# Kernel tuning notes

Measured on AMD Instinct MI355X. Metric: run time of the kernel, lower is better.

## Reference

```python
"""Two consecutive layers of a hybrid diffusion / flow-matching backbone over latent tokens,
with the context as an un-noised prefix of the same trunk.

Inputs:
  x      (BATCH, SEQ, D_MODEL)      noisy latent tokens, flattened grid: row = t // GRID_W, col = t % GRID_W
  c      (BATCH, D_MODEL)           per-sample conditioning (timestep embedding + pooled condition)
  ctx    (BATCH, CTX_LEN, D_MODEL)  context tokens (no grid, no position)
  c_ctx  (D_MODEL,)                 learned constant modulation vector for context tokens
  + learned parameters, stacked over layers (all layers / even layers / odd layers)
Output:
  (BATCH, SEQ, D_MODEL) latent residual stream after DEPTH layers.

Even layers: windowed GQA with per-head sink (8 heads) || 2-D neighbourhood attention (8 heads),
             one combined input projection, concatenated heads, one output projection.
Odd layers:  multi-head latent attention (low-rank KV, decoupled 2-D rotary key).
Every layer: adaLN-modulated pre-RMSNorm sub-layers with gated residuals, then a squared-ReLU MLP.
Context tokens use the same weights, are modulated by c_ctx and read only context tokens;
latent queries read their latent selection plus all context keys in one softmax.
"""
import jax
import jax.numpy as jnp
from jax import lax

D_MODEL = 1024
BATCH = 2
SEQ = 8192
DEPTH = 2

GRID_W = 64
CTX_LEN = 256
HEAD_DIM = 64
A_HEADS = 8
A_KV_HEADS = 2
A_WINDOW = 128
A_BLOCK = 128
B_HEADS = 8
NA_ROWS = 8
NA_COLS = 16
QA_W = A_HEADS * HEAD_DIM
KVA_W = A_KV_HEADS * HEAD_DIM
QKVB_W = B_HEADS * HEAD_DIM
EVEN_SPLITS = (QA_W, QA_W + KVA_W, QA_W + 2 * KVA_W, QA_W + 2 * KVA_W + QKVB_W, QA_W + 2 * KVA_W + 2 * QKVB_W)
EVEN_IN = QA_W + 2 * KVA_W + 3 * QKVB_W
EVEN_OUT = (A_HEADS + B_HEADS) * HEAD_DIM
C_HEADS = 16
C_Q_RANK = 384
C_KV_RANK = 256
C_NOPE = 64
C_ROPE = 32
C_V = 64
C_IN = C_Q_RANK + C_KV_RANK + C_ROPE
C_OUT = C_HEADS * C_V
Q_BLOCK = 128
D_FF = 4 * D_MODEL
N_EVEN = (DEPTH + 1) // 2
N_ODD = DEPTH // 2
ROPE_THETA = 10000.0
NORM_EPS = 1e-6
NEG_INF = -1e30


def rms_norm(x, g):
    xf = x.astype(jnp.float32)
    y = xf * lax.rsqrt(jnp.mean(xf * xf, axis=-1, keepdims=True) + NORM_EPS)
    return (y * g.astype(jnp.float32)).astype(x.dtype)


def modulate(h, shift, scale):
    return h * (1 + scale) + shift


def adaln(cond, w, b):
    m = jax.nn.silu(cond) @ w + b
    return jnp.split(m[:, None, :], 6, axis=-1)


def rope_1d(x, pos):
    half = x.shape[-1] // 2
    inv = ROPE_THETA ** (-jnp.arange(half, dtype=jnp.float32) / half)
    ang = pos.astype(jnp.float32)[:, None] * inv[None, :]
    cos, sin = jnp.cos(ang)[:, None, :], jnp.sin(ang)[:, None, :]
    x1, x2 = x[..., :half], x[..., half:]
    return jnp.concatenate([x1 * cos - x2 * sin, x1 * sin + x2 * cos], axis=-1).astype(x.dtype)


def rope_2d(x, row, col):
    half = x.shape[-1] // 2
    return jnp.concatenate([rope_1d(x[..., :half], row), rope_1d(x[..., half:], col)], axis=-1)


def squared_relu_mlp(h, w1, w2):
    return jnp.square(jax.nn.relu(h @ w1)) @ w2


def ctx_self_attention(q, k, v, scale, sink=None):
    bsz, n, hq, dq = q.shape
    g = k.shape[2]
    r = hq // g
    qg = q.reshape(bsz, n, g, r, dq)
    s = jnp.einsum('bqgrd,bkgd->bgrqk', qg, k, preferred_element_type=jnp.float32) * scale
    if sink is not None:
        sk = jnp.broadcast_to(sink.astype(jnp.float32).reshape(g, r)[None, :, :, None, None], (bsz, g, r, n, 1))
        s = jnp.concatenate([s, sk], axis=-1)
    p = jax.nn.softmax(s, axis=-1)[..., :n].astype(v.dtype)
    o = jnp.einsum('bgrqk,bkgd->bqgrd', p, v)
    return o.reshape(bsz, n, hq * v.shape[-1])


def window_attention(q, k, v, kc, vc, sink):
    bsz, seq, hq, d = q.shape
    g = k.shape[2]
    r = hq // g
    nb = seq // A_BLOCK
    qb = q.reshape(bsz, nb, A_BLOCK, g, r, d)

    def band(t):
        tb = jnp.pad(t.reshape(bsz, nb, A_BLOCK, g, d), ((0, 0), (1, 1), (0, 0), (0, 0), (0, 0)))
        return jnp.concatenate([tb[:, :-2], tb[:, 1:-1], tb[:, 2:]], axis=2)

    kb, vb = band(k), band(v)
    qpos = jnp.arange(seq).reshape(nb, A_BLOCK)
    kpos = (jnp.arange(nb)[:, None] - 1) * A_BLOCK + jnp.arange(3 * A_BLOCK)[None, :]
    valid = ((kpos[:, None, :] >= 0) & (kpos[:, None, :] < seq)
             & (jnp.abs(qpos[:, :, None] - kpos[:, None, :]) <= A_WINDOW))
    scale = d ** -0.5
    s_loc = jnp.einsum('bnqgrd,bnkgd->bngrqk', qb, kb, preferred_element_type=jnp.float32) * scale
    s_loc = jnp.where(valid[None, :, None, None], s_loc, NEG_INF)
    s_ctx = jnp.einsum('bnqgrd,bcgd->bngrqc', qb, kc, preferred_element_type=jnp.float32) * scale
    s_sink = jnp.broadcast_to(sink.astype(jnp.float32).reshape(g, r)[None, None, :, :, None, None],
                              (bsz, nb, g, r, A_BLOCK, 1))
    p = jax.nn.softmax(jnp.concatenate([s_loc, s_ctx, s_sink], axis=-1), axis=-1).astype(v.dtype)
    nloc = 3 * A_BLOCK
    nctx = kc.shape[1]
    o = (jnp.einsum('bngrqk,bnkgd->bnqgrd', p[..., :nloc], vb)
         + jnp.einsum('bngrqc,bcgd->bnqgrd', p[..., nloc:nloc + nctx], vc))
    return o.reshape(bsz, seq, hq * d)


def neighbourhood_attention(q, k, v, kc, vc, rpb, rows_n):
    bsz, _, h, d = q.shape
    kh = min(NA_ROWS, rows_n)
    r = jnp.arange(rows_n)
    row_idx = jnp.clip(r - kh // 2, 0, rows_n - kh)[:, None] + jnp.arange(kh)[None, :]
    cq = jnp.arange(GRID_W)
    c0 = jnp.clip(cq - NA_COLS // 2, 0, GRID_W - NA_COLS)
    col_ok = (cq[None, :] >= c0[:, None]) & (cq[None, :] < c0[:, None] + NA_COLS)
    dri = row_idx - r[:, None] + NA_ROWS - 1
    dci = jnp.clip(cq[None, :] - cq[:, None], 1 - NA_COLS, NA_COLS - 1) + NA_COLS - 1
    bias = rpb.astype(jnp.float32)[:, dri[:, None, :, None], dci[None, :, None, :]]
    bias = jnp.moveaxis(bias, 0, 1)
    qg = q.reshape(bsz, rows_n, GRID_W, h, d)
    kg = k.reshape(bsz, rows_n, GRID_W, h, d)[:, row_idx]
    vg = v.reshape(bsz, rows_n, GRID_W, h, d)[:, row_idx]
    scale = d ** -0.5
    s_loc = jnp.einsum('brqhd,brikhd->brhqik', qg, kg, preferred_element_type=jnp.float32) * scale + bias[None]
    s_loc = jnp.where(col_ok[:, None, :], s_loc, NEG_INF).reshape(bsz, rows_n, h, GRID_W, kh * GRID_W)
    s_ctx = jnp.einsum('brqhd,bchd->brhqc', qg, kc, preferred_element_type=jnp.float32) * scale
    p = jax.nn.softmax(jnp.concatenate([s_loc, s_ctx], axis=-1), axis=-1).astype(v.dtype)
    nloc = kh * GRID_W
    p_loc = p[..., :nloc].reshape(bsz, rows_n, h, GRID_W, kh, GRID_W)
    o = jnp.einsum('brhqik,brikhd->brqhd', p_loc, vg) + jnp.einsum('brhqc,bchd->brqhd', p[..., nloc:], vc)
    return o.reshape(bsz, rows_n * GRID_W, h * d)


def blockwise_dense_attention(q, k, v, kc, vc, scale):
    bsz, seq, h, dq = q.shape
    nb = seq // Q_BLOCK
    kall = jnp.concatenate([kc, k], axis=1)
    vall = jnp.concatenate([vc, v], axis=1)
    qb = jnp.moveaxis(q.reshape(bsz, nb, Q_BLOCK, h, dq), 1, 0)

    def one_block(qblk):
        s = jnp.einsum('bqhd,bkhd->bhqk', qblk, kall, preferred_element_type=jnp.float32) * scale
        p = jax.nn.softmax(s, axis=-1).astype(vall.dtype)
        return jnp.einsum('bhqk,bkhd->bqhd', p, vall)

    o = lax.map(one_block, qb)
    return jnp.moveaxis(o, 0, 1).reshape(bsz, seq, h * v.shape[-1])


def even_mixer(h_lat, h_ctx, row, col, rows_n, w_in, w_out, a_qn, a_kn, a_sink, b_qn, b_kn, b_rpb, need_ctx_out):
    def heads(hh):
        bsz, n, _ = hh.shape
        qa, ka, va, qb, kb, vb = jnp.split(hh @ w_in, EVEN_SPLITS, axis=-1)
        qa = rms_norm(qa.reshape(bsz, n, A_HEADS, HEAD_DIM), a_qn)
        ka = rms_norm(ka.reshape(bsz, n, A_KV_HEADS, HEAD_DIM), a_kn)
        va = va.reshape(bsz, n, A_KV_HEADS, HEAD_DIM)
        qb = rms_norm(qb.reshape(bsz, n, B_HEADS, HEAD_DIM), b_qn)
        kb = rms_norm(kb.reshape(bsz, n, B_HEADS, HEAD_DIM), b_kn)
        vb = vb.reshape(bsz, n, B_HEADS, HEAD_DIM)
        return qa, ka, va, qb, kb, vb

    qa, ka, va, qb, kb, vb = heads(h_lat)
    qa_c, ka_c, va_c, qb_c, kb_c, vb_c = heads(h_ctx)
    qa = rope_2d(qa, row, col)
    ka = rope_2d(ka, row, col)
    o_a = window_attention(qa, ka, va, ka_c, va_c, a_sink)
    o_b = neighbourhood_attention(qb, kb, vb, kb_c, vb_c, b_rpb, rows_n)
    y_lat = jnp.concatenate([o_a, o_b], axis=-1) @ w_out
    y_ctx = None
    if need_ctx_out:
        scale = HEAD_DIM ** -0.5
        oa_c = ctx_self_attention(qa_c, ka_c, va_c, scale, a_sink)
        ob_c = ctx_self_attention(qb_c, kb_c, vb_c, scale)
        y_ctx = jnp.concatenate([oa_c, ob_c], axis=-1) @ w_out
    return y_lat, y_ctx


def mla_project(hh, w_in, qa_norm, kva_norm, w_uq, w_ukv, qn_nope, qn_rope, kn_nope, kn_rope):
    bsz, n, _ = hh.shape
    cq, ckv, kr = jnp.split(hh @ w_in, (C_Q_RANK, C_Q_RANK + C_KV_RANK), axis=-1)
    q = (rms_norm(cq, qa_norm) @ w_uq).reshape(bsz, n, C_HEADS, C_NOPE + C_ROPE)
    kv = (rms_norm(ckv, kva_norm) @ w_ukv).reshape(bsz, n, C_HEADS, C_NOPE + C_V)
    q_nope = rms_norm(q[..., :C_NOPE], qn_nope)
    q_rope = rms_norm(q[..., C_NOPE:], qn_rope)
    k_nope = rms_norm(kv[..., :C_NOPE], kn_nope)
    v = kv[..., C_NOPE:]
    k_rope = rms_norm(kr[:, :, None, :], kn_rope)
    return q_nope, q_rope, k_nope, k_rope, v


def odd_mixer(h_lat, h_ctx, row, col, w_in, qa_norm, kva_norm, w_uq, w_ukv,
              qn_nope, qn_rope, kn_nope, kn_rope, w_out, need_ctx_out):
    q_nope, q_rope, k_nope, k_rope, v = mla_project(h_lat, w_in, qa_norm, kva_norm, w_uq, w_ukv,
                                                    qn_nope, qn_rope, kn_nope, kn_rope)
    q = jnp.concatenate([q_nope, rope_2d(q_rope, row, col)], axis=-1)
    k_rope = rope_2d(k_rope, row, col)
    k = jnp.concatenate([k_nope, jnp.broadcast_to(k_rope, k_nope.shape[:-1] + (C_ROPE,))], axis=-1)
    qc_nope, qc_rope, kc_nope, kc_rope, vc = mla_project(h_ctx, w_in, qa_norm, kva_norm, w_uq, w_ukv,
                                                         qn_nope, qn_rope, kn_nope, kn_rope)
    kc = jnp.concatenate([kc_nope, jnp.broadcast_to(kc_rope, kc_nope.shape[:-1] + (C_ROPE,))], axis=-1)
    scale = (C_NOPE + C_ROPE) ** -0.5
    y_lat = blockwise_dense_attention(q, k, v, kc, vc, scale) @ w_out
    y_ctx = None
    if need_ctx_out:
        qc = jnp.concatenate([qc_nope, qc_rope], axis=-1)
        y_ctx = ctx_self_attention(qc, kc, vc, scale) @ w_out
    return y_lat, y_ctx


def setup_inputs(seed: int = 0) -> dict:
    key = jax.random.key(seed)
    ks = jax.random.split(key, 32)
    f32 = jnp.float32

    def nrm(k, shape, fan_in):
        return jax.random.normal(k, shape, f32) * fan_in ** -0.5

    def gain(k, shape):
        return 1.0 + 0.05 * jax.random.normal(k, shape, f32)

    return {
        'x': jax.random.normal(ks[0], (BATCH, SEQ, D_MODEL), f32),
        'c': jax.random.normal(ks[1], (BATCH, D_MODEL), f32),
        'ctx': jax.random.normal(ks[2], (BATCH, CTX_LEN, D_MODEL), f32),
        'c_ctx': jax.random.normal(ks[3], (D_MODEL,), f32),
        'ada_w': nrm(ks[4], (DEPTH, D_MODEL, 6 * D_MODEL), D_MODEL),
        'ada_b': 0.02 * jax.random.normal(ks[5], (DEPTH, 6 * D_MODEL), f32),
        'norm_mix': gain(ks[6], (DEPTH, D_MODEL)),
        'norm_mlp': gain(ks[7], (DEPTH, D_MODEL)),
        'mlp_w1': nrm(ks[8], (DEPTH, D_MODEL, D_FF), D_MODEL),
        'mlp_w2': nrm(ks[9], (DEPTH, D_FF, D_MODEL), D_FF),
        'e_w_in': nrm(ks[10], (N_EVEN, D_MODEL, EVEN_IN), D_MODEL),
        'e_w_out': nrm(ks[11], (N_EVEN, EVEN_OUT, D_MODEL), EVEN_OUT),
        'a_q_norm': gain(ks[12], (N_EVEN, HEAD_DIM)),
        'a_k_norm': gain(ks[13], (N_EVEN, HEAD_DIM)),
        'a_sink': jax.random.normal(ks[14], (N_EVEN, A_HEADS), f32),
        'b_q_norm': gain(ks[15], (N_EVEN, HEAD_DIM)),
        'b_k_norm': gain(ks[16], (N_EVEN, HEAD_DIM)),
        'b_rpb': 0.1 * jax.random.normal(ks[17], (N_EVEN, B_HEADS, 2 * NA_ROWS - 1, 2 * NA_COLS - 1), f32),
        'o_w_in': nrm(ks[18], (N_ODD, D_MODEL, C_IN), D_MODEL),
        'o_qa_norm': gain(ks[19], (N_ODD, C_Q_RANK)),
        'o_kva_norm': gain(ks[20], (N_ODD, C_KV_RANK)),
        'o_w_uq': nrm(ks[21], (N_ODD, C_Q_RANK, C_HEADS * (C_NOPE + C_ROPE)), C_Q_RANK),
        'o_w_ukv': nrm(ks[22], (N_ODD, C_KV_RANK, C_HEADS * (C_NOPE + C_V)), C_KV_RANK),
        'o_qn_nope': gain(ks[23], (N_ODD, C_NOPE)),
        'o_qn_rope': gain(ks[24], (N_ODD, C_ROPE)),
        'o_kn_nope': gain(ks[25], (N_ODD, C_NOPE)),
        'o_kn_rope': gain(ks[26], (N_ODD, C_ROPE)),
        'o_w_out': nrm(ks[27], (N_ODD, C_OUT, D_MODEL), C_OUT),
    }


def reference(x, c, ctx, c_ctx, ada_w, ada_b, norm_mix, norm_mlp, mlp_w1, mlp_w2,
              e_w_in, e_w_out, a_q_norm, a_k_norm, a_sink, b_q_norm, b_k_norm, b_rpb,
              o_w_in, o_qa_norm, o_kva_norm, o_w_uq, o_w_ukv,
              o_qn_nope, o_qn_rope, o_kn_nope, o_kn_rope, o_w_out):
    seq = x.shape[1]
    rows_n = seq // GRID_W
    t = jnp.arange(seq, dtype=jnp.int32)
    row, col = t // GRID_W, t % GRID_W
    for i in range(DEPTH):
        last = i == DEPTH - 1
        j = i // 2
        sh1, sc1, g1, sh2, sc2, g2 = adaln(c, ada_w[i], ada_b[i])
        csh1, csc1, cg1, csh2, csc2, cg2 = adaln(c_ctx[None, :], ada_w[i], ada_b[i])
        h_lat = modulate(rms_norm(x, norm_mix[i]), sh1, sc1)
        h_ctx = modulate(rms_norm(ctx, norm_mix[i]), csh1, csc1)
        if i % 2 == 0:
            y_lat, y_ctx = even_mixer(h_lat, h_ctx, row, col, rows_n, e_w_in[j], e_w_out[j],
                                      a_q_norm[j], a_k_norm[j], a_sink[j],
                                      b_q_norm[j], b_k_norm[j], b_rpb[j], not last)
        else:
            y_lat, y_ctx = odd_mixer(h_lat, h_ctx, row, col, o_w_in[j], o_qa_norm[j], o_kva_norm[j],
                                     o_w_uq[j], o_w_ukv[j], o_qn_nope[j], o_qn_rope[j],
                                     o_kn_nope[j], o_kn_rope[j], o_w_out[j], not last)
        x = x + g1 * y_lat
        x = x + g2 * squared_relu_mlp(modulate(rms_norm(x, norm_mlp[i]), sh2, sc2), mlp_w1[i], mlp_w2[i])
        if not last:
            ctx = ctx + cg1 * y_ctx
            ctx = ctx + cg2 * squared_relu_mlp(modulate(rms_norm(ctx, norm_mlp[i]), csh2, csc2),
                                               mlp_w1[i], mlp_w2[i])
    return x
```

## Files before the change

### kernel.hip

```cpp
#include <hip/hip_runtime.h>
#include <cstdio>
#include <cstdint>
namespace pg8 {
#define PG8_LAS __attribute__((address_space(3)))
typedef unsigned short bf16_t;
typedef short bf16x8 __attribute__((ext_vector_type(8)));
typedef float f32x4 __attribute__((ext_vector_type(4)));
typedef unsigned u32x4 __attribute__((ext_vector_type(4)));
typedef unsigned u32x2 __attribute__((ext_vector_type(2)));
typedef unsigned u32x6 __attribute__((ext_vector_type(6)));
typedef unsigned u32x16 __attribute__((ext_vector_type(16)));
typedef __bf16 bf16x32 __attribute__((ext_vector_type(32)));
constexpr int BM = 256, BK = 64, HALF = 128, HTB = HALF * BK * 2  , STAGE_BYTES = 8 * HTB, NXCD = 8, WGM = 8;

__host__ __device__ __forceinline__ int lds_byte(int r, int c) { const int st = (r >> 4) * 2 + (c >> 5), rr = r & 15, cc = c & 31, ob = rr * 64 + cc * 2; return st * 1024 + (ob ^ (((ob >> 9) & 1) << 5)); }
__host__ __device__ __forceinline__ void stage_rc(int b, int& R, int& C) { const int st = b / 1024, sb = b % 1024, swz = sb ^ (((sb >> 9) & 1) << 5); R = (st >> 1) * 16 + swz / 64; C = (st & 1) * 32 + (swz % 64) / 2; }
__host__ __device__ __forceinline__ int perm32(int rho) { const int n = rho >> 4, i = rho & 15; return 8 * (i >> 2) + 4 * n + (i & 3); }

struct Unit { int pm, pn, kinfo; };
struct Gemm { const bf16_t* A; const bf16_t* Bt; int M, N, K; };

struct StaticOrder {
    int nM, nN, nwg, G, c, ntK;
    int xtiles, xsh;
    __host__ __device__ void init(int M, int N, int K, int G_, int c_, int extra_rows = 0, int S = 1) { nM = M / BM; nN = N / BM; nwg = nM * nN; G = G_; c = c_; ntK = K / BK;
        xtiles = (extra_rows / BM) * nN; xsh = S; }
    __host__ __device__ bool next(int i, Unit& u) const {
        const long L = (long)i * G + c;
        if (L >= nwg) {
            if (xtiles == 0) return false;
            const int nb = (nwg - c + G - 1) / G;
            const int nbc = c < nwg ? nb : 0;
            const long e = (long)(i - nbc) * G + ((c + G - (nwg % G)) % G);
            if (e >= ((long)xtiles << xsh)) return false;
            const int tile = (int)(e >> xsh), ks = (int)e & ((1 << xsh) - 1), xnt = ntK >> xsh;
            u.pm = nM + tile / nN; u.pn = tile % nN; u.kinfo = (ks * xnt) | (xnt << 8) | (1 << 16); return true;
        }
        int wgid = (int)L; { const int q = nwg / NXCD, r = nwg % NXCD, xcd = wgid % NXCD, off = wgid / NXCD; wgid = (xcd < r ? xcd * (q + 1) : r * (q + 1) + (xcd - r) * q) + off; }
        const int nig = WGM * nN, gid = wgid / nig, fm = gid * WGM, gsz = (nM - fm) < WGM ? (nM - fm) : WGM;
        u.pm = fm + ((wgid % nig) % gsz); u.pn = (wgid % nig) / gsz; u.kinfo = ntK << 8; return true;
    }
    __device__ __forceinline__ void a_ready(const Unit&) const {}
    __device__ __forceinline__ void done(const Unit&) const {}
};

__device__ __forceinline__ unsigned cvt_pk_bf16(float lo, float hi) { unsigned r; asm volatile("v_cvt_pk_bf16_f32 %0, %1, %2" : "=v"(r) : "v"(lo), "v"(hi)); return r; }
__device__ __forceinline__ u32x2 pk4bf(f32x4 y) { u32x2 r; r.x = cvt_pk_bf16(y[0], y[1]); r.y = cvt_pk_bf16(y[2], y[3]); return r; }
__device__ __forceinline__ f32x4 unpk4bf(u32x2 w) { f32x4 r; r[0] = __builtin_bit_cast(float, w.x << 16); r[1] = __builtin_bit_cast(float, w.x & 0xffff0000u); r[2] = __builtin_bit_cast(float, w.y << 16); r[3] = __builtin_bit_cast(float, w.y & 0xffff0000u); return r; }
struct EpiAny {
    static constexpr bool AFTER_DRAIN = false;
    int mode; const float* base; void* out; float* ctxres; const float* gate; int ldc, relu2; PG8_LAS unsigned char* scr = nullptr;
    __device__ __forceinline__ bool perm() const { return mode == 1; }
    __device__ __forceinline__ bool headmode() const { return mode == 3; }
    __device__ __forceinline__ static float xsh(float v, int mask, int lane) { return __builtin_bit_cast(float, __builtin_amdgcn_ds_bpermute((lane ^ mask) << 2, __builtin_bit_cast(int, v))); }
    __device__ __forceinline__ void head_epilogue(const f32x4 (&acc)[2][2][4][2], const Unit& u, int wr, int wc, int fr, int fq) const {
        const int H = 4 * u.pn + wc, kind = relu2, lane = fr + 16 * fq;
        const bool f6 = kind != 0 && base[448] != 0.f;
        int cls, gsel; float qs = 1.f;
        if (kind == 0) { if (H < 8) { cls = 2; gsel = 0; qs = 0.125f * 1.4426950408889634f; } else if (H < 10) { cls = 2; gsel = 1; } else if (H < 12) { cls = 0; gsel = 0; }
                         else if (H < 20) { cls = 1; gsel = 2; qs = 0.125f * 1.4426950408889634f; } else if (H < 28) { cls = 1; gsel = 3; } else { cls = 0; gsel = 0; } }
        else if (kind == 1) { qs = f6 ? 1.5349124f : 0.10206207261596575f * 1.4426950408889634f; if (H < 16) { cls = 1; gsel = 4; } else { cls = 3; gsel = 5; } }
        else { if (H < 16) { cls = 1; gsel = 6; if (f6) qs = 1.5349124f; } else { cls = 0; gsel = 0; } }
        const bool lat = u.pm < 64;
        const bool k6 = f6 && kind == 2 && H < 16;
        bf16_t* O = (bf16_t*)out;
        const int col0 = u.pn * BM + 64 * wc + 8 * fq;
        f32x4 gv[2][2];
#pragma unroll
        for (int bj = 0; bj < 2; ++bj)
#pragma unroll
            for (int n = 0; n < 2; ++n) gv[bj][n] = *(const f32x4*)(base + gsel * 64 + 32 * bj + 8 * fq + 4 * n);
#pragma unroll
        for (int ai = 0; ai < 2; ++ai)
#pragma unroll
            for (int m = 0; m < 4; ++m) {
                const int row = u.pm * BM + ai * HALF + wr * 64 + m * 16 + fr;
                f32x4 v[2][2];
#pragma unroll
                for (int bj = 0; bj < 2; ++bj)
#pragma unroll
                    for (int n = 0; n < 2; ++n) v[bj][n] = acc[ai][bj][m][n];
                if (cls != 0) {
                    float s0 = 0.f, s1 = 0.f;
#pragma unroll
                    for (int n = 0; n < 2; ++n)
#pragma unroll
                        for (int e = 0; e < 4; ++e) { s0 += v[0][n][e] * v[0][n][e]; s1 += v[1][n][e] * v[1][n][e]; }
                    if (cls != 3) { s0 += s1; s0 += xsh(s0, 16, lane); s0 += xsh(s0, 32, lane); s0 = s0 * (1.f / 64.f); s1 = s0; }
                    else { s0 += xsh(s0, 16, lane); s0 += xsh(s0, 32, lane); s1 += xsh(s1, 16, lane); s1 += xsh(s1, 32, lane); s0 *= (1.f / 32.f); s1 *= (1.f / 32.f); }
                    const float r0 = 1.f / sqrtf(s0 + 1e-6f), r1 = 1.f / sqrtf(s1 + 1e-6f);
#pragma unroll
                    for (int n = 0; n < 2; ++n) { v[0][n] = v[0][n] * r0 * gv[0][n]; v[1][n] = v[1][n] * r1 * gv[1][n]; }
                    if (lat && cls == 2) {
                        const int t = row & 8191;
#pragma unroll
                        for (int bj = 0; bj < 2; ++bj) { const int pos = bj == 0 ? (t >> 6) : (t & 63); const float sgn = fq < 2 ? -1.f : 1.f;
#pragma unroll
                            for (int n = 0; n < 2; ++n) { const float* cs = gate + pos * 16 + 8 * (fq & 1) + 4 * n; const f32x4 c = *(const f32x4*)cs, sn = *(const f32x4*)(cs + 2048);
                                f32x4 p;
#pragma unroll
                                for (int e = 0; e < 4; ++e) p[e] = xsh(v[bj][n][e], 32, lane);
                                v[bj][n] = v[bj][n] * c + (p * sgn) * sn; } }
                    }
                    if (lat && cls == 3) {
                        const int t = row & 8191; const int pos = fq < 2 ? (t >> 6) : (t & 63); const float sgn = (fq & 1) ? 1.f : -1.f;
#pragma unroll
                        for (int bj = 0; bj < 2; ++bj)
#pragma unroll
                            for (int n = 0; n < 2; ++n) { const float* cs = gate + 4096 + pos * 8 + 4 * n; const f32x4 c = *(const f32x4*)cs, sn = *(const f32x4*)(cs + 1024);
                                f32x4 p;
#pragma unroll
                                for (int e = 0; e < 4; ++e) p[e] = xsh(v[bj][n][e], 16, lane);
                                v[bj][n] = v[bj][n] * c + (p * sgn) * sn; }
                    }
                    if (qs != 1.f) {
#pragma unroll
                        for (int bj = 0; bj < 2; ++bj)
#pragma unroll
                            for (int n = 0; n < 2; ++n) v[bj][n] = v[bj][n] * qs; }
                }
                if (k6) {
                    PG8_LAS unsigned char* sw = scr + (wr * 4 + wc) * 1024 + fr * 64;
                    unsigned char* img = (unsigned char*)ctxres + ((size_t)(row >> 6) * 16 + H) * 3072;
                    const int key = row & 63;
#pragma unroll
                    for (int bj = 0; bj < 2; ++bj) {
                        u32x4 w; w.x = cvt_pk_bf16(v[bj][0][0], v[bj][0][1]); w.y = cvt_pk_bf16(v[bj][0][2], v[bj][0][3]); w.z = cvt_pk_bf16(v[bj][1][0], v[bj][1][1]); w.w = cvt_pk_bf16(v[bj][1][2], v[bj][1][3]);
                        *(PG8_LAS u32x4*)(sw + fq * 16) = w;
                        asm volatile("s_waitcnt lgkmcnt(0)" ::: "memory");
                        if (fq == 0) {
                            const u32x4 a0 = *(PG8_LAS u32x4*)(sw), a1 = *(PG8_LAS u32x4*)(sw + 16), a2 = *(PG8_LAS u32x4*)(sw + 32), a3 = *(PG8_LAS u32x4*)(sw + 48);
                            const u32x16 all = {a0.x, a0.y, a0.z, a0.w, a1.x, a1.y, a1.z, a1.w, a2.x, a2.y, a2.z, a2.w, a3.x, a3.y, a3.z, a3.w};
                            const u32x6 c = __builtin_amdgcn_cvt_scalef32_pk32_fp6_bf16(__builtin_bit_cast(bf16x32, all), 1.0f);
                            *(u32x4*)(img + bj * 1024 + key * 16) = (u32x4){c[0], c[1], c[2], c[3]};
                            *(u32x2*)(img + 2048 + bj * 512 + key * 8) = (u32x2){c[4], c[5]};
                        }
                        asm volatile("s_waitcnt lgkmcnt(0)" ::: "memory");
                    }
                    continue;
                }
                bf16_t* rowp = O + (size_t)row * ldc + col0;
#pragma unroll
                for (int bj = 0; bj < 2; ++bj) { u32x4 w; w.x = cvt_pk_bf16(v[bj][0][0], v[bj][0][1]); w.y = cvt_pk_bf16(v[bj][0][2], v[bj][0][3]); w.z = cvt_pk_bf16(v[bj][1][0], v[bj][1][1]); w.w = cvt_pk_bf16(v[bj][1][2], v[bj][1][3]);
                    *(u32x4*)(rowp + 32 * bj) = w; }
            }
    }
    __device__ __forceinline__ void operator()(const f32x4 (&acc)[2][2][4][2], const Unit& u, int wr, int wc, int fr, int fq) const {
        asm volatile("" : "+v"(fr), "+v"(fq));
        if (mode == 1) {
            bf16_t* O = (bf16_t*)out;
            const int row0 = u.pm * BM + wr * 64 + fr, col0 = u.pn * BM + wc * 32 + 8 * fq;
#pragma unroll
            for (int ai = 0; ai < 2; ++ai)
#pragma unroll
                for (int m = 0; m < 4; ++m) { bf16_t* rowp = O + (size_t)(row0 + ai * HALF + m * 16) * ldc + col0;
#pragma unroll
                    for (int bj = 0; bj < 2; ++bj) { f32x4 v0 = acc[ai][bj][m][0], v1 = acc[ai][bj][m][1];
                        if (relu2) {
#pragma unroll
                            for (int e = 0; e < 4; ++e) { float a = fmaxf(v0[e], 0.f), b = fmaxf(v1[e], 0.f); v0[e] = a * a; v1[e] = b * b; } }
                        u32x4 w; w.x = cvt_pk_bf16(v0[0], v0[1]); w.y = cvt_pk_bf16(v0[2], v0[3]); w.z = cvt_pk_bf16(v1[0], v1[1]); w.w = cvt_pk_bf16(v1[2], v1[3]);
                        *(u32x4*)(rowp + bj * HALF) = w; } }
            return;
        }
        if (mode == 3) { head_epilogue(acc, u, wr, wc, fr, fq); return; }
        const int t0 = u.pm * BM; const bool split = (u.kinfo >> 16) != 0; const int cond = t0 < 8192 ? 0 : (t0 < 16384 ? 1 : 2);
        const int col0 = u.pn * BM + wc * 32 + 4 * fq; const float* g = gate + cond * 6144 + col0;
        f32x4 gv[2][2];
#pragma unroll
        for (int bj = 0; bj < 2; ++bj)
#pragma unroll
            for (int n = 0; n < 2; ++n) gv[bj][n] = *(const f32x4*)(g + bj * HALF + n * 16);
        if (split) {
            const int ks = (u.kinfo & 255) / ((u.kinfo >> 8) & 255);
            float* op = ctxres + (size_t)ks * (512 * 1024) + (size_t)(t0 - 16384) * 1024;
#pragma unroll
            for (int ai = 0; ai < 2; ++ai)
#pragma unroll
                for (int m = 0; m < 4; ++m) { const size_t off = (size_t)(wr * 64 + fr + ai * HALF + m * 16) * 1024 + col0;
#pragma unroll
                    for (int bj = 0; bj < 2; ++bj)
#pragma unroll
                        for (int n = 0; n < 2; ++n) *(f32x4*)(op + off + bj * HALF + n * 16) = gv[bj][n] * acc[ai][bj][m][n]; }
            return;
        }
#define PG8_RES_LOOP(LOADB, STOREO) _Pragma("unroll") for (int ai = 0; ai < 2; ++ai) _Pragma("unroll") for (int m = 0; m < 4; ++m) { const size_t off = (size_t)(wr * 64 + fr + ai * HALF + m * 16) * 1024 + col0; \
            _Pragma("unroll") for (int bj = 0; bj < 2; ++bj) _Pragma("unroll") for (int n = 0; n < 2; ++n) { const size_t o2 = off + bj * HALF + n * 16; f32x4 b; LOADB; const f32x4 y = b + gv[bj][n] * acc[ai][bj][m][n]; STOREO; } }
        if (relu2 == 2) { const float* bp = base + (size_t)t0 * 1024; bf16_t* op = (bf16_t*)out + (size_t)t0 * 1024;
            PG8_RES_LOOP(b = *(const f32x4*)(bp + o2), *(u32x2*)(op + o2) = pk4bf(y)); }
        else if (relu2 == 3) { const bf16_t* bp = (const bf16_t*)base + (size_t)t0 * 1024; bf16_t* op = (bf16_t*)out + (size_t)t0 * 1024;
            PG8_RES_LOOP(const u32x2 w = *(const u32x2*)(bp + o2); b = unpk4bf(w), *(u32x2*)(op + o2) = pk4bf(y)); }
        else { const bf16_t* bp = (const bf16_t*)base + (size_t)t0 * 1024; float* op = (float*)out + (size_t)t0 * 1024;
            PG8_RES_LOOP(const u32x2 w = *(const u32x2*)(bp + o2); b = unpk4bf(w), *(f32x4*)(op + o2) = y); }
#undef PG8_RES_LOOP
    }
};

template <class Epi, class Sched, bool ALIGN_EPI = false, bool SP2 = false>
__device__ __forceinline__ void gemm_phase(PG8_LAS unsigned char* lds, const Gemm g, const Sched& S, const Epi& E, const int tid) {
    const int wid = __builtin_amdgcn_readfirstlane(tid >> 6), lane = tid & 63, wr = wid >> 2, wc = wid & 3, fr = lane & 15, fq = lane >> 4;
    const int K = g.K;
    unsigned voffA[2], voffB[2];
#pragma unroll
    for (int i = 0; i < 2; ++i) { int R, C; stage_rc(tid * 16 + i * 8192, R, C); const int Rb = E.headmode() ? (64 * (R >> 5) + perm32(R & 31)) : (E.perm() ? ((R & ~31) + perm32(R & 31)) : R);
        voffA[i] = (unsigned)(R * K + C) * 2u; voffB[i] = (unsigned)(Rb * K + C) * 2u; }
    const size_t kstep = (size_t)(BK * 2);
    const size_t hstep = (size_t)HALF * K * 2;
    const size_t tstep = 2 * hstep;
    const size_t hstepB = E.headmode() ? (size_t)32 * K * 2 : hstep;
    const unsigned ldsw = (unsigned)wid * 1024u;
    const int aoff = lds_byte(wr * 64 + fr, fq * 8), boff = lds_byte(wc * 32 + fr, fq * 8);
#define PG8_SA(b, h) (((b) * 2 + (h)) * HTB)
#define PG8_SB(b, h) ((4 + (b) * 2 + (h)) * HTB)
#define PG8_STAGE(bufoff, gbase, voff) do { _Pragma("unroll") for (int _i = 0; _i < 2; ++_i) \
        __builtin_amdgcn_global_load_lds((const unsigned*)((const char*)(gbase) + (voff)[_i]), (PG8_LAS unsigned*)(lds + (bufoff) + ldsw + _i * 8192), 16, 0, 0); } while (0)
#define PG8_LDA(dst, b, h) do { _Pragma("unroll") for (int m = 0; m < 4; ++m) _Pragma("unroll") for (int k = 0; k < 2; ++k) dst[m][k] = *(const PG8_LAS bf16x8*)(lds + PG8_SA(b, h) + aoff + m * 2048 + k * 1024); } while (0)
#define PG8_LDB(dst, b, h) do { _Pragma("unroll") for (int n = 0; n < 2; ++n) _Pragma("unroll") for (int k = 0; k < 2; ++k) dst[n][k] = *(const PG8_LAS bf16x8*)(lds + PG8_SB(b, h) + boff + n * 2048 + k * 1024); } while (0)
#define PG8_MMA(ai, bj, At, Bt) do { __builtin_amdgcn_s_setprio(1); _Pragma("unroll") for (int m = 0; m < 4; ++m) _Pragma("unroll") for (int n = 0; n < 2; ++n) _Pragma("unroll") for (int k = 0; k < 2; ++k) \
        acc[ai][bj][m][n] = __builtin_amdgcn_mfma_f32_16x16x32_bf16(Bt[n][k], At[m][k], acc[ai][bj][m][n], 0, 0, 0); __builtin_amdgcn_s_setprio(0); } while (0)
#define PG8_WAIT_V(n) asm volatile("s_waitcnt vmcnt(" #n ")" ::: "memory")
#define PG8_WAIT_L(n) asm volatile("s_waitcnt lgkmcnt(" #n ")" ::: "memory")
#define PG8_BAR __builtin_amdgcn_s_barrier()
#define PG8_SCHED __builtin_amdgcn_sched_barrier(0)
    Unit cur, nxt; int ui = 0;
    if (!S.next(0, cur)) return;
    f32x4 acc[2][2][4][2];
#pragma unroll
    for (int a = 0; a < 2; ++a)
#pragma unroll
        for (int b = 0; b < 2; ++b)
#pragma unroll
            for (int m = 0; m < 4; ++m)
#pragma unroll
                for (int n = 0; n < 2; ++n) acc[a][b][m][n] = (f32x4){0.f, 0.f, 0.f, 0.f};
    bf16x8 At[4][2], B0[2][2], B1[2][2];
    const char* cA = (const char*)g.A + (size_t)cur.pm * tstep + (size_t)(cur.kinfo & 255) * (BK * 2); const char* cB = (const char*)g.Bt + (size_t)cur.pn * tstep + (size_t)(cur.kinfo & 255) * (BK * 2);
    S.a_ready(cur);
    if constexpr (SP2) {
        PG8_STAGE(PG8_SB(0, 0), cB, voffB); PG8_STAGE(PG8_SB(0, 1), cB + hstepB, voffB); PG8_STAGE(PG8_SA(0, 0), cA, voffA); PG8_STAGE(PG8_SA(0, 1), cA + hstep, voffA);
        if (wr == 1) PG8_BAR;
        PG8_WAIT_V(2); PG8_BAR;
        PG8_STAGE(PG8_SB(1, 0), cB + kstep, voffB); PG8_STAGE(PG8_SA(1, 0), cA + kstep, voffA); PG8_STAGE(PG8_SB(1, 1), cB + hstepB + kstep, voffB);
        PG8_WAIT_V(6); PG8_BAR;
    } else {
        PG8_STAGE(PG8_SB(0, 0), cB, voffB); PG8_STAGE(PG8_SA(0, 0), cA, voffA); PG8_STAGE(PG8_SB(0, 1), cB + hstepB, voffB); PG8_STAGE(PG8_SA(0, 1), cA + hstep, voffA);
        if (wr == 1) PG8_BAR;
        PG8_WAIT_V(4); PG8_BAR;
        PG8_STAGE(PG8_SB(1, 0), cB + kstep, voffB); PG8_STAGE(PG8_SA(1, 0), cA + kstep, voffA); PG8_STAGE(PG8_SB(1, 1), cB + hstepB + kstep, voffB);
        PG8_WAIT_V(6); PG8_BAR;
    }
    for (;;) {
        const bool has_next = S.next(ui + 1, nxt);
        const char* nA = has_next ? (const char*)g.A + (size_t)nxt.pm * tstep + (size_t)(nxt.kinfo & 255) * (BK * 2) : cA; const char* nB = has_next ? (const char*)g.Bt + (size_t)nxt.pn * tstep + (size_t)(nxt.kinfo & 255) * (BK * 2) : cB;
        const int nt = (cur.kinfo >> 8) & 255;
        for (int t = 0; t < nt; t += 2) {
            const bool last = (t == nt - 2);
            const char* a1 = cA + (size_t)(t + 1) * kstep;
            const char* a2 = last ? nA : cA + (size_t)(t + 2) * kstep; const char* b2 = last ? nB : cB + (size_t)(t + 2) * kstep;
            const char* a3 = a2 + kstep; const char* b3 = b2 + kstep;
            if (last && has_next) S.a_ready(nxt);
            if constexpr (SP2) {
            PG8_LDB(B0, 0, 0); PG8_LDB(B1, 0, 1); PG8_SCHED; PG8_LDA(At, 0, 0); PG8_STAGE(PG8_SA(1, 1), a1 + hstep, voffA);
            PG8_WAIT_V(8); PG8_WAIT_L(0); PG8_BAR; PG8_MMA(0, 0, At, B0); PG8_MMA(0, 1, At, B1); PG8_BAR; PG8_SCHED;
            PG8_LDA(At, 0, 1); PG8_STAGE(PG8_SB(0, 0), b2, voffB); PG8_STAGE(PG8_SB(0, 1), b2 + hstepB, voffB); PG8_STAGE(PG8_SA(0, 0), a2, voffA);
            PG8_WAIT_V(8); PG8_WAIT_L(0); PG8_BAR; PG8_MMA(1, 0, At, B0); PG8_MMA(1, 1, At, B1); PG8_BAR; PG8_SCHED;
            PG8_LDB(B0, 1, 0); PG8_LDB(B1, 1, 1); PG8_SCHED; PG8_LDA(At, 1, 0); PG8_STAGE(PG8_SA(0, 1), a2 + hstep, voffA);
            PG8_WAIT_V(8); PG8_WAIT_L(0); PG8_BAR; PG8_MMA(0, 0, At, B0); PG8_MMA(0, 1, At, B1); PG8_BAR; PG8_SCHED;
            PG8_LDA(At, 1, 1); PG8_STAGE(PG8_SB(1, 0), b3, voffB); PG8_STAGE(PG8_SB(1, 1), b3 + hstepB, voffB); PG8_STAGE(PG8_SA(1, 0), a3, voffA);
            PG8_WAIT_V(8); PG8_WAIT_L(0); PG8_BAR; PG8_MMA(1, 0, At, B0); PG8_MMA(1, 1, At, B1); PG8_BAR; PG8_SCHED;
            } else {
            PG8_LDB(B0, 0, 0); PG8_SCHED; PG8_LDA(At, 0, 0); PG8_STAGE(PG8_SA(1, 1), a1 + hstep, voffA);
            PG8_WAIT_L(8); PG8_BAR; PG8_WAIT_L(0); PG8_MMA(0, 0, At, B0); PG8_BAR; PG8_SCHED;
            PG8_LDB(B1, 0, 1); PG8_STAGE(PG8_SB(0, 0), b2, voffB);
            PG8_BAR; PG8_WAIT_L(0); PG8_MMA(0, 1, At, B1); PG8_BAR;
            PG8_LDA(At, 0, 1); PG8_STAGE(PG8_SA(0, 0), a2, voffA);
            PG8_BAR; PG8_WAIT_L(0); PG8_MMA(1, 0, At, B0); PG8_BAR; PG8_SCHED;
            PG8_STAGE(PG8_SB(0, 1), b2 + hstepB, voffB);
            PG8_WAIT_V(6); PG8_BAR; PG8_MMA(1, 1, At, B1); PG8_BAR;
            PG8_LDB(B0, 1, 0); PG8_SCHED; PG8_LDA(At, 1, 0); PG8_STAGE(PG8_SA(0, 1), a2 + hstep, voffA);
            PG8_WAIT_L(8); PG8_BAR; PG8_WAIT_L(0); PG8_MMA(0, 0, At, B0); PG8_BAR; PG8_SCHED;
            PG8_LDB(B1, 1, 1); PG8_STAGE(PG8_SB(1, 0), b3, voffB);
            PG8_BAR; PG8_WAIT_L(0); PG8_MMA(0, 1, At, B1); PG8_BAR;
            PG8_LDA(At, 1, 1); PG8_STAGE(PG8_SA(1, 0), a3, voffA);
            PG8_BAR; PG8_WAIT_L(0); PG8_MMA(1, 0, At, B0); PG8_BAR; PG8_SCHED;
            PG8_STAGE(PG8_SB(1, 1), b3 + hstepB, voffB);
            PG8_WAIT_V(6); PG8_BAR; PG8_MMA(1, 1, At, B1); PG8_BAR;
            }
        }
        if constexpr (ALIGN_EPI) { if (wr == 0) PG8_BAR; }
        if constexpr (!Epi::AFTER_DRAIN) { E(acc, cur, wr, wc, fr, fq); S.done(cur); }
        if (!has_next) break;
#pragma unroll
        for (int a = 0; a < 2; ++a)
#pragma unroll
            for (int b = 0; b < 2; ++b)
#pragma unroll
                for (int m = 0; m < 4; ++m)
#pragma unroll
                    for (int n = 0; n < 2; ++n) acc[a][b][m][n] = (f32x4){0.f, 0.f, 0.f, 0.f};
        cur = nxt; cA = nA; cB = nB; ++ui;
        if constexpr (ALIGN_EPI) { if (wr == 1) PG8_BAR; }
    }
    PG8_WAIT_V(0);
    if constexpr (!ALIGN_EPI) { if (wr == 0) PG8_BAR; }
    PG8_BAR;
    if constexpr (Epi::AFTER_DRAIN) { E.fused(acc, cur, wr, wc, fr, fq, lds, wid, lane); S.done(cur); }
#undef PG8_SA
#undef PG8_SB
#undef PG8_STAGE
#undef PG8_LDA
#undef PG8_LDB
#undef PG8_MMA
#undef PG8_WAIT_V
#undef PG8_WAIT_L
#undef PG8_BAR
#undef PG8_SCHED
}
}
namespace att {
#define ATT_LAS __attribute__((address_space(3)))
typedef unsigned short bf16;
typedef short bf16x8 __attribute__((ext_vector_type(8)));
typedef short s16x4 __attribute__((ext_vector_type(4)));
typedef float f32x16 __attribute__((ext_vector_type(16)));
typedef unsigned u32x4 __attribute__((ext_vector_type(4)));
typedef ATT_LAS char lchar;
constexpr int KBUF = 12288, VBUF = 16384;
constexpr int L_K = 0, L_V = 2 * KBUF, L_WS = L_V + 2 * VBUF, L_RPB = L_WS + 2048, L_END = L_RPB + 2048;
constexpr float LOG2E = 1.4426950408889634f;
#define ATT_SBAR() __builtin_amdgcn_sched_barrier(0)
__device__ __forceinline__ int crow(int r, int hi) { return (r & 3) + 8 * (r >> 2) + 4 * hi; }
__device__ __forceinline__ unsigned cvtpk(float lo, float hi) { unsigned r; asm volatile("v_cvt_pk_bf16_f32 %0, %1, %2" : "=v"(r) : "v"(lo), "v"(hi)); return r; }
__device__ __forceinline__ int v_st(int k, int c) { const int kk = (k & ~0xC) | ((k & 4) << 1) | ((k & 8) >> 1); return ((kk >> 3) * 4 + (c >> 5)) * 512 + ((kk & 7) * 32 + (c & 31)) * 2; }
__device__ __forceinline__ int v_rd_base(int lane) { return ((lane & 3) << 3) | (((lane >> 2) & 3) << 6) | (((lane >> 4) & 1) << 5) | (((lane >> 5) & 1) << 8); }
constexpr int v_rd_off(int d0, int ks, int half) { return d0 * 512 + ks * 4096 + half * 2048; }
template <int OFF> __device__ __forceinline__ s16x4 tr_read(unsigned vb) {
  s16x4 r; asm volatile("ds_read_b64_tr_b16 %0, %1 offset:%2" : "=&v"(r) : "v"(vb), "i"(OFF) : "memory"); return r;
}
template <int D0> __device__ __forceinline__ void pv_one(f32x16& od, unsigned vb, bf16x8 pa0, bf16x8 pa1, bf16x8 pa2, bf16x8 pa3) {
  const s16x4 l0 = tr_read<v_rd_off(D0, 0, 0)>(vb), h0 = tr_read<v_rd_off(D0, 0, 1)>(vb), l1 = tr_read<v_rd_off(D0, 1, 0)>(vb), h1 = tr_read<v_rd_off(D0, 1, 1)>(vb);
  const s16x4 l2 = tr_read<v_rd_off(D0, 2, 0)>(vb), h2 = tr_read<v_rd_off(D0, 2, 1)>(vb), l3 = tr_read<v_rd_off(D0, 3, 0)>(vb), h3 = tr_read<v_rd_off(D0, 3, 1)>(vb);
  asm volatile("s_waitcnt lgkmcnt(0)" ::: "memory"); ATT_SBAR();
#define ATT_PK(L, H) (bf16x8){L[0], L[1], L[2], L[3], H[0], H[1], H[2], H[3]}
  od = __builtin_amdgcn_mfma_f32_32x32x16_bf16(pa0, ATT_PK(l0, h0), od, 0, 0, 0);
  od = __builtin_amdgcn_mfma_f32_32x32x16_bf16(pa1, ATT_PK(l1, h1), od, 0, 0, 0);
  od = __builtin_amdgcn_mfma_f32_32x32x16_bf16(pa2, ATT_PK(l2, h2), od, 0, 0, 0);
  od = __builtin_amdgcn_mfma_f32_32x32x16_bf16(pa3, ATT_PK(l3, h3), od, 0, 0, 0);
#undef ATT_PK
}

template <int DKC, class U>
__device__ __forceinline__ void unit(const U& u, lchar* lds, int tid) {
  asm volatile("" : "+v"(tid));
  const int lane = tid & 63, r32 = lane & 31, hi = lane >> 5;
  const int wid = __builtin_amdgcn_readfirstlane(tid >> 6);
  lchar* Kl = lds + L_K; lchar* Vl = lds + L_V;
  ATT_LAS float* ws = (ATT_LAS float*)(lds + L_WS) + wid * 64;
  bf16x8 qr[DKC / 2];
#pragma unroll
  for (int d0 = 0; d0 < DKC / 2; ++d0) qr[d0] = *(const bf16x8*)u.qptr(wid, r32, d0, hi);
  const int vrow = tid >> 3, vch = tid & 7, vst = v_st(vrow, vch * 8);
  const int krow0 = tid & 63, kch0 = tid >> 6;
  const bool k2 = (DKC > 8) && (tid < 64 * (DKC - 8));
  const unsigned vb0 = (unsigned)(uintptr_t)Vl + (unsigned)v_rd_base(lane);
  bf16x8 kst0, kst1 = {}, vstr;
  const int NT = u.nt();
#define ATT_SLOAD(t) do { const long R_ = u.krow(t); kst0 = *(const bf16x8*)u.kptr(R_ + krow0, kch0); if (k2) kst1 = *(const bf16x8*)u.kptr(R_ + krow0, 8 + kch0); \
    vstr = *(const bf16x8*)u.vptr(R_ + vrow, vch); } while (0)
#define ATT_SWRITE(b) do { *(ATT_LAS bf16x8*)(Kl + (b) * KBUF + kch0 * 1024 + krow0 * 16) = kst0; if (k2) *(ATT_LAS bf16x8*)(Kl + (b) * KBUF + (8 + kch0) * 1024 + krow0 * 16) = kst1; \
    *(ATT_LAS bf16x8*)(Vl + (b) * VBUF + vst) = vstr; } while (0)
  float m_reg = -1e30f, l_reg = 0.f; f32x16 o[2]; o[0] = f32x16{}; o[1] = f32x16{};
  ATT_SLOAD(0); ATT_SWRITE(0); __syncthreads();
  for (int t = 0; t < NT; ++t) {
    const int buf = t & 1;
    if (t + 1 < NT) ATT_SLOAD(t + 1);
    if (!u.skip(t, wid)) {
      f32x16 p0 = f32x16{}, p1 = f32x16{};
      { const lchar* kb = Kl + buf * KBUF + hi * 1024 + r32 * 16;
#pragma unroll
        for (int d0 = 0; d0 < DKC / 2; ++d0) {
          const bf16x8 b0 = *(const ATT_LAS bf16x8*)(kb + d0 * 2048);
          const bf16x8 b1 = *(const ATT_LAS bf16x8*)(kb + d0 * 2048 + 512);
          p0 = __builtin_amdgcn_mfma_f32_32x32x16_bf16(b0, qr[d0], p0, 0, 0, 0);
          p1 = __builtin_amdgcn_mfma_f32_32x32x16_bf16(b1, qr[d0], p1, 0, 0, 0); } }
      u.mask(p0, p1, t, wid, r32, hi);
      float pmax = p0[0];
#pragma unroll
      for (int r = 1; r < 16; ++r) pmax = fmaxf(pmax, p0[r]);
#pragma unroll
      for (int r = 0; r < 16; ++r) pmax = fmaxf(pmax, p1[r]);
      { auto rr = __builtin_amdgcn_permlane32_swap(__float_as_uint(pmax), __float_as_uint(pmax), false, false);
        pmax = fmaxf(__uint_as_float(rr[0]), __uint_as_float(rr[1])); }
      const float mn = fmaxf(m_reg, pmax);
      const float alpha = __builtin_amdgcn_exp2f(m_reg - mn);
      m_reg = mn;
#pragma unroll
      for (int r = 0; r < 16; ++r) { p0[r] = __builtin_amdgcn_exp2f(p0[r] - mn); p1[r] = __builtin_amdgcn_exp2f(p1[r] - mn); }
      float ps = 0.f;
#pragma unroll
      for (int r = 0; r < 16; ++r) ps += p0[r];
#pragma unroll
      for (int r = 0; r < 16; ++r) ps += p1[r];
      { auto rr = __builtin_amdgcn_permlane32_swap(__float_as_uint(ps), __float_as_uint(ps), false, false);
        ps = __uint_as_float(rr[0]) + __uint_as_float(rr[1]); }
      l_reg = l_reg * alpha + ps;
      if (__any(alpha < 1.f)) {
        if (hi == 0) ws[r32] = alpha;
        asm volatile("s_waitcnt lgkmcnt(0)" ::: "memory");
#pragma unroll
        for (int r = 0; r < 16; ++r) { const float a = ws[crow(r, hi)]; o[0][r] *= a; o[1][r] *= a; }
      }
      bf16x8 pa0, pa1, pa2, pa3;
#define ATT_PK4(P, BASE, OUT) do { unsigned a0 = cvtpk(P[BASE + 0], P[BASE + 1]), a1 = cvtpk(P[BASE + 2], P[BASE + 3]);   \
    unsigned b0 = cvtpk(P[BASE + 4], P[BASE + 5]), b1 = cvtpk(P[BASE + 6], P[BASE + 7]);                              \
    auto r0 = __builtin_amdgcn_permlane32_swap(a0, b0, false, false); auto r1 = __builtin_amdgcn_permlane32_swap(a1, b1, false, false); \
    u32x4 w = {r0[0], r1[0], r0[1], r1[1]}; OUT = __builtin_bit_cast(bf16x8, w); } while (0)
      ATT_PK4(p0, 0, pa0); ATT_PK4(p0, 8, pa1); ATT_PK4(p1, 0, pa2); ATT_PK4(p1, 8, pa3);
#undef ATT_PK4
      const unsigned vb = vb0 + (unsigned)(buf * VBUF);
      pv_one<0>(o[0], vb, pa0, pa1, pa2, pa3); pv_one<1>(o[1], vb, pa0, pa1, pa2, pa3);
    }
    if (t + 1 < NT) ATT_SWRITE(buf ^ 1);
    __syncthreads();
  }
#undef ATT_SLOAD
#undef ATT_SWRITE
  { const float sk = u.sink(wid); l_reg += __builtin_amdgcn_exp2f(sk - m_reg); }
  if (hi == 0) ws[r32] = l_reg;
  asm volatile("s_waitcnt lgkmcnt(0)" ::: "memory");
  float rli[16];
#pragma unroll
  for (int r = 0; r < 16; ++r) rli[r] = __builtin_amdgcn_rcpf(ws[crow(r, hi)]);
#pragma unroll
  for (int r = 0; r < 16; ++r) { bf16* op = u.orow(wid, crow(r, hi));
    op[r32] = (bf16)(cvtpk(o[0][r] * rli[r], 0.f) & 0xffffu); op[32 + r32] = (bf16)(cvtpk(o[1][r] * rli[r], 0.f) & 0xffffu); }
  asm volatile("s_waitcnt lgkmcnt(0)" ::: "memory");
}

constexpr int ROWS_LAT = 16384;
struct UWin {
  const bf16* QKV; bf16* O; const float* sinkp; int b, n, g, hh; int i0, cnt;
  __device__ __forceinline__ void init() { i0 = (n == 0) ? 2 : 0; cnt = (n == 0 || n == 63) ? 4 : 6; }
  __device__ __forceinline__ int nt() const { return 4 + cnt; }
  __device__ __forceinline__ int kpos0(int t) const { return 128 * (n - 1) + 64 * (i0 + t - 4); }
  __device__ __forceinline__ long krow(int t) const { return t < 4 ? (long)(ROWS_LAT + 256 * b + 64 * t) : (long)(8192 * b + kpos0(t)); }
  __device__ __forceinline__ const bf16* kptr(long row, int ch) const { return QKV + row * 2304 + 512 + 64 * g + ch * 8; }
  __device__ __forceinline__ const bf16* vptr(long row, int ch) const { return QKV + row * 2304 + 640 + 64 * g + ch * 8; }
  __device__ __forceinline__ int head(int wid) const { return 4 * g + 2 * hh + (wid >> 2); }
  __device__ __forceinline__ int qpos0(int wid) const { return 128 * n + 32 * (wid & 3); }
  __device__ __forceinline__ const bf16* qptr(int wid, int r32, int d0, int hi) const { return QKV + (long)(8192 * b + qpos0(wid) + r32) * 2304 + 64 * head(wid) + 16 * d0 + 8 * hi; }
  __device__ __forceinline__ bool skip(int t, int wid) const { if (t < 4) return false; const int k0 = kpos0(t), q0 = qpos0(wid); return (k0 + 63 < q0 - 128) || (k0 > q0 + 31 + 128); }
  __device__ __forceinline__ void mask(f32x16& p0, f32x16& p1, int t, int wid, int r32, int hi) const {
    if (t < 4) return;
    const int dq = kpos0(t) - (qpos0(wid) + r32);
#pragma unroll
    for (int r = 0; r < 16; ++r) { const int d = dq + crow(r, hi); if (d > 128 || d < -128) p0[r] = -INFINITY; if (d + 32 > 128 || d + 32 < -128) p1[r] = -INFINITY; }
  }
  __device__ __forceinline__ float sink(int wid) const { return sinkp[head(wid)] * LOG2E; }
  __device__ __forceinline__ bf16* orow(int wid, int row) const { return O + (long)(8192 * b + qpos0(wid) + row) * 1024 + 64 * head(wid); }
};
struct UNa {
  const bf16* QKV; bf16* O; const ATT_LAS float* rpbl; int b, h, R4; int krlo, nloc;
  __device__ __forceinline__ static int clampi(int v, int lo, int hi_) { return v < lo ? lo : (v > hi_ ? hi_ : v); }
  __device__ __forceinline__ void init() { krlo = clampi(4 * R4 - 4, 0, 120); const int krhi = clampi(4 * R4 - 1, 0, 120) + 7; nloc = krhi - krlo + 1; }
  __device__ __forceinline__ int nt() const { return 4 + nloc; }
  __device__ __forceinline__ long krow(int t) const { return t < 4 ? (long)(ROWS_LAT + 256 * b + 64 * t) : (long)(8192 * b + 64 * (krlo + t - 4)); }
  __device__ __forceinline__ const bf16* kptr(long row, int ch) const { return QKV + row * 2304 + 1280 + 64 * h + ch * 8; }
  __device__ __forceinline__ const bf16* vptr(long row, int ch) const { return QKV + row * 2304 + 1792 + 64 * h + ch * 8; }
  __device__ __forceinline__ int qrow(int wid) const { return 4 * R4 + (wid >> 1); }
  __device__ __forceinline__ const bf16* qptr(int wid, int r32, int d0, int hi) const { return QKV + (long)(8192 * b + 64 * qrow(wid) + 32 * (wid & 1) + r32) * 2304 + 768 + 64 * h + 16 * d0 + 8 * hi; }
  __device__ __forceinline__ bool skip(int t, int wid) const { if (t < 4) return false; const int kr = krlo + t - 4, w0 = clampi(qrow(wid) - 4, 0, 120); return kr < w0 || kr > w0 + 7; }
  __device__ __forceinline__ void mask(f32x16& p0, f32x16& p1, int t, int wid, int r32, int hi) const {
    if (t < 4) return;
    const int kr = krlo + t - 4, qc = 32 * (wid & 1) + r32, c0 = clampi(qc - 8, 0, 48);
    const ATT_LAS float* brow = rpbl + (kr - qrow(wid) + 7) * 31 + 15;
#pragma unroll
    for (int r = 0; r < 16; ++r) {
      { const int kc = crow(r, hi); const bool ok = kc >= c0 && kc < c0 + 16; const float bv = brow[clampi(kc - qc, -15, 15)]; p0[r] = ok ? p0[r] + bv : -INFINITY; }
      { const int kc = 32 + crow(r, hi); const bool ok = kc >= c0 && kc < c0 + 16; const float bv = brow[clampi(kc - qc, -15, 15)]; p1[r] = ok ? p1[r] + bv : -INFINITY; } }
  }
  __device__ __forceinline__ float sink(int) const { return -INFINITY; }
  __device__ __forceinline__ bf16* orow(int wid, int row) const { return O + (long)(8192 * b + 64 * qrow(wid) + 32 * (wid & 1) + row) * 1024 + 512 + 64 * h; }
};
struct UCtx {
  const bf16* QKV; bf16* O; const float* sinkp; int b, hx; int qcol, kcol, vcol, ocol;
  __device__ __forceinline__ void init() { if (hx < 8) { qcol = 64 * hx; kcol = 512 + 64 * (hx >> 2); vcol = 640 + 64 * (hx >> 2); ocol = 64 * hx; }
    else { const int h = hx - 8; qcol = 768 + 64 * h; kcol = 1280 + 64 * h; vcol = 1792 + 64 * h; ocol = 512 + 64 * h; } }
  __device__ __forceinline__ int nt() const { return 4; }
  __device__ __forceinline__ long krow(int t) const { return (long)(ROWS_LAT + 256 * b + 64 * t); }
  __device__ __forceinline__ const bf16* kptr(long row, int ch) const { return QKV + row * 2304 + kcol + ch * 8; }
  __device__ __forceinline__ const bf16* vptr(long row, int ch) const { return QKV + row * 2304 + vcol + ch * 8; }
  __device__ __forceinline__ const bf16* qptr(int wid, int r32, int d0, int hi) const { return QKV + (long)(ROWS_LAT + 256 * b + 32 * wid + r32) * 2304 + qcol + 16 * d0 + 8 * hi; }
  __device__ __forceinline__ bool skip(int, int) const { return false; }
  __device__ __forceinline__ void mask(f32x16&, f32x16&, int, int, int, int) const {}
  __device__ __forceinline__ float sink(int) const { return hx < 8 ? sinkp[hx] * LOG2E : -INFINITY; }
  __device__ __forceinline__ bf16* orow(int wid, int row) const { return O + (long)(ROWS_LAT + 256 * b + 32 * wid + row) * 1024 + ocol; }
};
struct UDense {
  const bf16* Q; const bf16* KV; const bf16* KR; bf16* O; int b, h, qb;
  __device__ __forceinline__ int nt() const { return 132; }
  __device__ __forceinline__ long krow(int t) const { return t < 4 ? (long)(ROWS_LAT + 256 * b + 64 * t) : (long)(8192 * b + 64 * (t - 4)); }
  __device__ __forceinline__ const bf16* kptr(long row, int ch) const { return ch < 8 ? KV + row * 2048 + 64 * h + ch * 8 : KR + row * 32 + (ch - 8) * 8; }
  __device__ __forceinline__ const bf16* vptr(long row, int ch) const { return KV + row * 2048 + 1024 + 64 * h + ch * 8; }
  __device__ __forceinline__ const bf16* qptr(int wid, int r32, int d0, int hi) const { const bf16* qp = Q + (long)(8192 * b + 256 * qb + 32 * wid + r32) * 1536;
    return d0 < 4 ? qp + 64 * h + 16 * d0 + 8 * hi : qp + 1024 + 32 * h + 16 * (d0 - 4) + 8 * hi; }
  __device__ __forceinline__ bool skip(int, int) const { return false; }
  __device__ __forceinline__ void mask(f32x16&, f32x16&, int, int, int, int) const {}
  __device__ __forceinline__ float sink(int) const { return -INFINITY; }
  __device__ __forceinline__ bf16* orow(int wid, int row) const { return O + (long)(8192 * b + 256 * qb + 32 * wid + row) * 1024 + 64 * h; }
};
#undef ATT_SBAR
}
namespace attd {
typedef unsigned short bf16;
using bf16x8 = __attribute__((ext_vector_type(8))) short;
using s16x4 = __attribute__((ext_vector_type(4))) short;
using f32x16 = __attribute__((ext_vector_type(16))) float;
using u32x4 = __attribute__((ext_vector_type(4))) unsigned;
using i32x2 = __attribute__((ext_vector_type(2))) int;
using i32x4 = __attribute__((ext_vector_type(4))) int;
using i32x8 = __attribute__((ext_vector_type(8))) int;
using u32x6 = __attribute__((ext_vector_type(6))) unsigned;
using u32x16 = __attribute__((ext_vector_type(16))) unsigned;
typedef __bf16 bf16x32 __attribute__((ext_vector_type(32)));
constexpr int NW = 8, NT = 132, KSLOT = 5120, VSLOT = 8192;
constexpr int LDS_K = 0, LDS_V = 3 * KSLOT, LDS_WS = LDS_V + 3 * VSLOT, LDS_OST = LDS_WS + NW * 64 * 4, LDS_BYTES = LDS_OST + NW * 4096;
__device__ __forceinline__ int crow(int r, int hi) { return (r & 3) + 8 * (r >> 2) + 4 * hi; }
#define AF_SBAR() __builtin_amdgcn_sched_barrier(0)
__device__ __forceinline__ void glds16(unsigned voff, const void* sbase, unsigned lds_dst) { unsigned keep;
  asm volatile("s_mov_b32 %0, m0\n\ts_mov_b32 m0, %3\n\ts_nop 0\n\tglobal_load_lds_dwordx4 %1, %2\n\ts_mov_b32 m0, %0" : "=&s"(keep) : "v"(voff), "s"(sbase), "s"(lds_dst) : "memory"); }
typedef float f32x2_t __attribute__((ext_vector_type(2))); typedef __bf16 bf16x2_t __attribute__((ext_vector_type(2)));
__device__ __forceinline__ unsigned cvtpk_s(float lo, float hi) { f32x2_t v = {lo, hi}; bf16x2_t b = __builtin_convertvector(v, bf16x2_t); return __builtin_bit_cast(unsigned, b); }
#define AF_WAIT_BAR(N) asm volatile("s_waitcnt vmcnt(" #N ") lgkmcnt(0)\n\ts_barrier" ::: "memory")
typedef __attribute__((address_space(3))) const char* lds_cptr;
typedef short v4i16_t __attribute__((ext_vector_type(4)));
__device__ __forceinline__ i32x8 ld6(lds_cptr p16, lds_cptr p8) { const i32x4 a = *(const __attribute__((address_space(3))) i32x4*)p16; const i32x2 b = *(const __attribute__((address_space(3))) i32x2*)p8;
  return (i32x8){a.x, a.y, a.z, a.w, b.x, b.y, 0, 0}; }
__device__ __forceinline__ s16x4 vtr(lds_cptr p) { return __builtin_bit_cast(s16x4, __builtin_amdgcn_ds_read_tr16_b64_v4i16((__attribute__((address_space(3))) v4i16_t*)p)); }
__device__ __forceinline__ long tile_row(int b, int t) { return t < 4 ? (long)(16384 + 256 * b + 64 * t) : (long)(8192 * b + 64 * (t - 4)); }
__device__ __forceinline__ u32x6 to_fp6(u32x4 a0, u32x4 a1, u32x4 a2, u32x4 a3) { const u32x16 all = {a0.x, a0.y, a0.z, a0.w, a1.x, a1.y, a1.z, a1.w, a2.x, a2.y, a2.z, a2.w, a3.x, a3.y, a3.z, a3.w};
  return __builtin_amdgcn_cvt_scalef32_pk32_fp6_bf16(__builtin_bit_cast(bf16x32, all), 1.0f); }

__device__ __forceinline__ void dense_unit(int b, int h, int qb, const bf16* Q, const bf16* __restrict__ KV, const char* __restrict__ K6N, const char* __restrict__ K6R, bf16* O, char* shm, const int tid) {
  const int lane = tid & 63, r32 = lane & 31, hi = lane >> 5; const int wid = __builtin_amdgcn_readfirstlane(tid >> 6);
  const unsigned lds0 = (unsigned)(uintptr_t)shm;
  float* wsf = (float*)(shm + LDS_WS) + wid * 64;
  const bool wnp = wid < 3 || wid >= 5; const int pc = wnp ? (wid < 3 ? wid : wid - 5) : wid - 3;
  const unsigned voffK = (unsigned)(lane * 16);
  const char* sK = wnp ? K6N + h * 3072 + pc * 1024 : K6R + pc * 1024; const long kts = wnp ? 16 * 3072 : 2048;
  const unsigned voffV = (unsigned)((16 * (wid & 3) + (lane >> 2)) * 2048 + (wid >> 2) * 32 + (lane & 3) * 8) * 2u;
  const char* sV = (const char*)(KV + 1024 + 64 * h);
  const unsigned kdst = lds0 + LDS_K + (wnp ? pc * 1024 : 3072 + pc * 1024), vdst = lds0 + LDS_V + wid * 1024;
#define AF_DMA_K(t, ks) do { const long G_ = tile_row(b, (t)) >> 6; glds16(voffK, sK + G_ * kts, (unsigned)__builtin_amdgcn_readfirstlane(kdst + (ks))); } while (0)
#define AF_DMA_V(t, vs) do { const long R_ = tile_row(b, (t)); glds16(voffV, sV + R_ * 4096, (unsigned)__builtin_amdgcn_readfirstlane(vdst + (vs))); } while (0)
  const lds_cptr shm3 = (lds_cptr)shm;
  const lds_cptr kp16 = shm3 + LDS_K + hi * 1024 + r32 * 16;
  const lds_cptr kp8 = shm3 + LDS_K + 2048 + hi * 512 + r32 * 8;
  const lds_cptr vp0 = shm3 + LDS_V + ((lane >> 4) & 1) * 32 + (lane & 3) * 8 + (4 * hi + ((lane & 15) >> 2)) * 64;
  AF_DMA_K(0, 0); AF_DMA_V(0, 0); AF_DMA_K(1, KSLOT); AF_DMA_K(2, 2 * KSLOT);
  i32x8 qn, qr;
  { const bf16* qp = Q + (long)(8192 * b + 256 * qb + 32 * wid + r32) * 1536; const bf16* qa = qp + 64 * h + 32 * hi; const bf16* qc = qp + 1024 + 32 * h;
    const u32x6 n6 = to_fp6(*reinterpret_cast<const u32x4*>(qa), *reinterpret_cast<const u32x4*>(qa + 8), *reinterpret_cast<const u32x4*>(qa + 16), *reinterpret_cast<const u32x4*>(qa + 24));
    u32x6 r6 = to_fp6(*reinterpret_cast<const u32x4*>(qc), *reinterpret_cast<const u32x4*>(qc + 8), *reinterpret_cast<const u32x4*>(qc + 16), *reinterpret_cast<const u32x4*>(qc + 24));
    if (hi) r6 = (u32x6){0u, 0u, 0u, 0u, 0u, 0u};
    qn = (i32x8){(int)n6[0], (int)n6[1], (int)n6[2], (int)n6[3], (int)n6[4], (int)n6[5], 0, 0}; qr = (i32x8){(int)r6[0], (int)r6[1], (int)r6[2], (int)r6[3], (int)r6[4], (int)r6[5], 0, 0}; }
  float l_reg = 0.f; f32x16 o[2]; o[0] = f32x16{}; o[1] = f32x16{};
  f32x16 pA0, pA1, pB0, pB1; i32x8 kn0, kn1, kr0, kr1;
  int s_prev = 0, s_cur = 0, s_next = 1;
#define AF_ROT() do { s_prev = s_cur; s_cur = s_next; s_next = (s_next == 2) ? 0 : s_next + 1; } while (0)
#define AF_MF(a, b, c) __builtin_amdgcn_mfma_f32_32x32x16_bf16(a, b, c, 0, 0, 0)
#define AF_MX(a, b, c) __builtin_amdgcn_mfma_scale_f32_32x32x64_f8f6f4(a, b, c, 2, 2, 0, 0x7b7b7b7b, 0, 0x7f7f7f7f)
#define AF_EX(v) __builtin_amdgcn_exp2f(v)
  const f32x16 zero16 = f32x16{};
  AF_WAIT_BAR(0);
  { pA0 = AF_MX(ld6(kp16, kp8), qn, zero16); pA1 = AF_MX(ld6(kp16 + 512, kp8 + 256), qn, zero16);
    pA0 = AF_MX(ld6(kp16 + 3072, kp8 + 2048), qr, pA0); pA1 = AF_MX(ld6(kp16 + 3072 + 512, kp8 + 2048 + 256), qr, pA1);
#pragma unroll
    for (int r = 0; r < 16; ++r) { pA0[r] = AF_EX(pA0[r]); pA1[r] = AF_EX(pA1[r]); } }
  AF_WAIT_BAR(0);
  AF_DMA_K(3, 0); AF_DMA_V(1, VSLOT);
  AF_ROT();
  { const lds_cptr k16_ = kp16 + s_cur * KSLOT, k8_ = kp8 + s_cur * KSLOT; kn0 = ld6(k16_, k8_); kn1 = ld6(k16_ + 512, k8_ + 256); kr0 = ld6(k16_ + 3072, k8_ + 2048); kr1 = ld6(k16_ + 3072 + 512, k8_ + 2048 + 256); }
  AF_WAIT_BAR(2);
  s16x4 vlo[8], vhi[8]; u32x4 pw0, pw1, pw2, pw3;
#define AF_PKW(P, B) cvtpk_s(P[B], P[B + 1])
#define AF_PAF(k) __builtin_bit_cast(bf16x8, pw##k)
#define AF_VFR(i) (bf16x8){vlo[i][0], vlo[i][1], vlo[i][2], vlo[i][3], vhi[i][0], vhi[i][1], vhi[i][2], vhi[i][3]}
#define AF_PIN(x) asm volatile("" : "+v"(x))
#define AF_VRD(i) do { vlo[i] = vtr(vp_ + (((i) >> 2) * 4096 + ((i) & 3) * 1024)); vhi[i] = vtr(vp_ + (((i) >> 2) * 4096 + ((i) & 3) * 1024 + 512)); AF_SBAR(); } while (0)
#define AF_GB(MF, X, B) do { MF; X[B] = AF_EX(X[B]); X[B + 1] = AF_EX(X[B + 1]); X[B + 2] = AF_EX(X[B + 2]); X[B + 3] = AF_EX(X[B + 3]); AF_PIN(X); AF_SBAR(); } while (0)
#define AF_KRD(G, j) do { if (G) { const lds_cptr k16_ = kp16 + s_next * KSLOT, k8_ = kp8 + s_next * KSLOT; \
      if ((j) == 0) kn0 = ld6(k16_, k8_); if ((j) == 1) kn1 = ld6(k16_ + 512, k8_ + 256); \
      if ((j) == 2) kr0 = ld6(k16_ + 3072, k8_ + 2048); if ((j) == 3) kr1 = ld6(k16_ + 3072 + 512, k8_ + 2048 + 256); AF_SBAR(); } } while (0)
#define AF_A4(P, B) do { sacc += P[B]; sacc += P[B + 1]; sacc += P[B + 2]; sacc += P[B + 3]; } while (0)
#define AF_STEP(C0, C1, P0, P1, t, GK, GV, GL) do { AF_SBAR(); \
    const lds_cptr vp_ = vp0 + s_prev * VSLOT; \
    float sacc = (P0[0] + P0[1]); \
    AF_VRD(0); AF_VRD(4); \
    { C0 = AF_MX(kn0, qn, zero16); sacc += P0[2]; sacc += P0[3]; AF_A4(P0, 4); AF_PIN(sacc); \
      pw0[0] = AF_PKW(P0, 0); pw0[1] = AF_PKW(P0, 2); pw0[2] = AF_PKW(P0, 4); pw0[3] = AF_PKW(P0, 6); AF_PIN(pw0); AF_SBAR(); } \
    AF_VRD(1); AF_VRD(5); \
    { C1 = AF_MX(kn1, qn, zero16); AF_A4(P0, 8); AF_A4(P0, 12); AF_PIN(sacc); \
      pw1[0] = AF_PKW(P0, 8); pw1[1] = AF_PKW(P0, 10); pw1[2] = AF_PKW(P0, 12); pw1[3] = AF_PKW(P0, 14); AF_PIN(pw1); AF_SBAR(); } \
    AF_VRD(2); AF_VRD(6); \
    { C0 = AF_MX(kr0, qr, C0); AF_A4(P1, 0); AF_A4(P1, 4); AF_PIN(sacc); \
      pw2[0] = AF_PKW(P1, 0); pw2[1] = AF_PKW(P1, 2); pw2[2] = AF_PKW(P1, 4); pw2[3] = AF_PKW(P1, 6); AF_PIN(pw2); AF_SBAR(); } \
    if (GK) { AF_DMA_K((t) + 3, s_cur * KSLOT); AF_SBAR(); } \
    AF_VRD(3); AF_VRD(7); \
    { C1 = AF_MX(kr1, qr, C1); AF_A4(P1, 8); AF_A4(P1, 12); AF_PIN(sacc); \
      pw3[0] = AF_PKW(P1, 8); pw3[1] = AF_PKW(P1, 10); pw3[2] = AF_PKW(P1, 12); pw3[3] = AF_PKW(P1, 14); AF_PIN(pw3); AF_SBAR(); } \
    if (GV) { AF_DMA_V((t) + 1, s_next * VSLOT); AF_SBAR(); } \
    l_reg += sacc; \
    AF_SBAR(); \
    AF_GB(o[0] = AF_MF(AF_PAF(0), AF_VFR(0), o[0]), C0, 0);  AF_KRD(GL, 0); \
    AF_GB(o[1] = AF_MF(AF_PAF(0), AF_VFR(4), o[1]), C0, 4);  AF_KRD(GL, 1); \
    AF_GB(o[0] = AF_MF(AF_PAF(1), AF_VFR(1), o[0]), C0, 8);  AF_KRD(GL, 2); \
    AF_GB(o[1] = AF_MF(AF_PAF(1), AF_VFR(5), o[1]), C0, 12); AF_KRD(GL, 3); \
    AF_GB(o[0] = AF_MF(AF_PAF(2), AF_VFR(2), o[0]), C1, 0); \
    AF_GB(o[1] = AF_MF(AF_PAF(2), AF_VFR(6), o[1]), C1, 4); \
    AF_GB(o[0] = AF_MF(AF_PAF(3), AF_VFR(3), o[0]), C1, 8); \
    AF_GB(o[1] = AF_MF(AF_PAF(3), AF_VFR(7), o[1]), C1, 12); \
  } while (0)
  int t = 1;
  for (; t + 3 < NT; t += 2) {
    AF_STEP(pB0, pB1, pA0, pA1, t, true, true, true);     AF_WAIT_BAR(2); AF_ROT();
    AF_STEP(pA0, pA1, pB0, pB1, t + 1, true, true, true); AF_WAIT_BAR(2); AF_ROT();
  }
  AF_STEP(pB0, pB1, pA0, pA1, NT - 3, false, true, true);  AF_WAIT_BAR(1); AF_ROT();
  AF_STEP(pA0, pA1, pB0, pB1, NT - 2, false, true, true);  AF_WAIT_BAR(0); AF_ROT();
  AF_STEP(pB0, pB1, pA0, pA1, NT - 1, false, false, false);
  { float sacc = pB0[0] + pB0[1];
#pragma unroll
    for (int r = 2; r < 16; ++r) sacc += pB0[r];
#pragma unroll
    for (int r = 0; r < 16; ++r) sacc += pB1[r];
    l_reg += sacc;
    pw0 = (u32x4){AF_PKW(pB0, 0), AF_PKW(pB0, 2), AF_PKW(pB0, 4), AF_PKW(pB0, 6)}; pw1 = (u32x4){AF_PKW(pB0, 8), AF_PKW(pB0, 10), AF_PKW(pB0, 12), AF_PKW(pB0, 14)};
    pw2 = (u32x4){AF_PKW(pB1, 0), AF_PKW(pB1, 2), AF_PKW(pB1, 4), AF_PKW(pB1, 6)}; pw3 = (u32x4){AF_PKW(pB1, 8), AF_PKW(pB1, 10), AF_PKW(pB1, 12), AF_PKW(pB1, 14)};
    AF_SBAR();
    const lds_cptr vp_ = vp0 + s_cur * VSLOT;
#pragma unroll
    for (int i = 0; i < 8; ++i) { vlo[i] = vtr(vp_ + ((i >> 2) * 4096 + (i & 3) * 1024)); vhi[i] = vtr(vp_ + ((i >> 2) * 4096 + (i & 3) * 1024 + 512)); }
    o[0] = AF_MF(AF_PAF(0), AF_VFR(0), o[0]); o[1] = AF_MF(AF_PAF(0), AF_VFR(4), o[1]);
    o[0] = AF_MF(AF_PAF(1), AF_VFR(1), o[0]); o[1] = AF_MF(AF_PAF(1), AF_VFR(5), o[1]);
    o[0] = AF_MF(AF_PAF(2), AF_VFR(2), o[0]); o[1] = AF_MF(AF_PAF(2), AF_VFR(6), o[1]);
    o[0] = AF_MF(AF_PAF(3), AF_VFR(3), o[0]); o[1] = AF_MF(AF_PAF(3), AF_VFR(7), o[1]); }
  { auto rr = __builtin_amdgcn_permlane32_swap(__float_as_uint(l_reg), __float_as_uint(l_reg), false, false); l_reg = __uint_as_float(rr[0]) + __uint_as_float(rr[1]); }
  if (hi == 0) wsf[32 + r32] = l_reg; asm volatile("s_waitcnt lgkmcnt(0)" ::: "memory");
  float rli[16];
#pragma unroll
  for (int r = 0; r < 16; ++r) rli[r] = __builtin_amdgcn_rcpf(wsf[32 + crow(r, hi)]);
  bf16* Ow = O + (long)(8192 * b + 256 * qb + 32 * wid) * 1024 + 64 * h;
  { bf16* stg = (bf16*)(shm + LDS_OST) + wid * 2048;
#pragma unroll
    for (int r = 0; r < 16; ++r) { const int orow = crow(r, hi);
#pragma unroll
      for (int d0 = 0; d0 < 2; ++d0) stg[orow * 64 + d0 * 32 + r32] = (bf16)(cvtpk_s(o[d0][r] * rli[r], 0.f) & 0xffffu); }
    asm volatile("s_waitcnt lgkmcnt(0)" ::: "memory");
#pragma unroll
    for (int i = 0; i < 4; ++i) { const int row = i * 8 + (lane >> 3), ch = lane & 7; const u32x4 v = *(const u32x4*)(stg + row * 64 + ch * 8); *(u32x4*)(Ow + (long)row * 1024 + ch * 8) = v; } }
  asm volatile("s_waitcnt vmcnt(0) lgkmcnt(0)\n\ts_barrier" ::: "memory");
#undef AF_DMA_K
#undef AF_DMA_V
#undef AF_ROT
#undef AF_PKW
#undef AF_PAF
#undef AF_VFR
#undef AF_PIN
#undef AF_MF
#undef AF_MX
#undef AF_EX
#undef AF_VRD
#undef AF_GB
#undef AF_KRD
#undef AF_A4
#undef AF_STEP
}
#undef AF_SBAR
#undef AF_WAIT_BAR
}
namespace attf {
typedef unsigned short bf16;
using bf16x8 = __attribute__((ext_vector_type(8))) short;
using s16x4 = __attribute__((ext_vector_type(4))) short;
using f32x16 = __attribute__((ext_vector_type(16))) float;
using u32x4 = __attribute__((ext_vector_type(4))) unsigned;
constexpr int NW = 8, KSLOT = 12288, VSLOT = 8192;
constexpr int LDS_K = 0, LDS_V = 3 * KSLOT, LDS_WS = LDS_V + 3 * VSLOT, LDS_OST = LDS_WS + NW * 64 * 4, LDS_RPB = LDS_OST + NW * 4096, LDS_BYTES = LDS_RPB + 2048;
__device__ __forceinline__ int crow(int r, int hi) { return (r & 3) + 8 * (r >> 2) + 4 * hi; }
#define AF_SBAR() __builtin_amdgcn_sched_barrier(0)
__device__ __forceinline__ void glds16(unsigned voff, const void* sbase, unsigned lds_dst) { unsigned keep;
  asm volatile("s_mov_b32 %0, m0\n\ts_mov_b32 m0, %3\n\ts_nop 0\n\tglobal_load_lds_dwordx4 %1, %2\n\ts_mov_b32 m0, %0" : "=&s"(keep) : "v"(voff), "s"(sbase), "s"(lds_dst) : "memory"); }
typedef float f32x2_t __attribute__((ext_vector_type(2))); typedef __bf16 bf16x2_t __attribute__((ext_vector_type(2)));
__device__ __forceinline__ unsigned cvtpk_s(float lo, float hi) { f32x2_t v = {lo, hi}; bf16x2_t b = __builtin_convertvector(v, bf16x2_t); return __builtin_bit_cast(unsigned, b); }
#define AF_WAIT_BAR(N) asm volatile("s_waitcnt vmcnt(" #N ") lgkmcnt(0)\n\ts_barrier" ::: "memory")
typedef __attribute__((address_space(3))) const char* lds_cptr;
typedef short v4i16_t __attribute__((ext_vector_type(4)));
__device__ __forceinline__ void kload2(bf16x8* kf, lds_cptr kp, int j) { kf[2 * j] = *(const __attribute__((address_space(3))) bf16x8*)(kp + j * 2048); kf[2 * j + 1] = *(const __attribute__((address_space(3))) bf16x8*)(kp + j * 2048 + 512); }
__device__ __forceinline__ s16x4 vtr(lds_cptr p) { return __builtin_bit_cast(s16x4, __builtin_amdgcn_ds_read_tr16_b64_v4i16((__attribute__((address_space(3))) v4i16_t*)p)); }

template <int DKC, class U>
__device__ __forceinline__ void fast_unit(const U& u, char* shm, int tid) {
  static_assert(DKC == 8 || DKC == 12, "q/k dim 64 or 96");
  asm volatile("" : "+v"(tid));
  constexpr int ND0 = DKC / 2;
  const int lane = tid & 63, r32 = lane & 31, hi = lane >> 5; const int wid = __builtin_amdgcn_readfirstlane(tid >> 6);
  const unsigned lds0 = (unsigned)(uintptr_t)shm;
  float* wsf = (float*)(shm + LDS_WS) + wid * 64;
  const int NT = u.nt();
  const unsigned voffKA = (unsigned)(lane * u.kpitch + 8 * wid) * 2u;
  const unsigned voffKB = (unsigned)(lane * 32 + 8 * (wid & 3)) * 2u;
  const unsigned voffV = (unsigned)((16 * (wid & 3) + (lane >> 2)) * u.vpitch + (wid >> 2) * 32 + (lane & 3) * 8) * 2u;
  const unsigned kdstA = lds0 + LDS_K + wid * 1024, kdstB = lds0 + LDS_K + (8 + (wid & 3)) * 1024, vdst = lds0 + LDS_V + wid * 1024;
#define AF_DMA_KA(t, ks) do { const long R_ = u.trow(t); glds16(voffKA, (const char*)u.kbase + R_ * (2 * u.kpitch), (unsigned)__builtin_amdgcn_readfirstlane(kdstA + (ks))); } while (0)
#define AF_DMA_KB(t, ks) do { if constexpr (DKC == 12) { const long R_ = u.trow(t); glds16(voffKB, (const char*)u.krbase + R_ * 64, (unsigned)__builtin_amdgcn_readfirstlane(kdstB + (ks))); } } while (0)
#define AF_DMA_K(t, ks) do { AF_DMA_KA(t, ks); AF_DMA_KB(t, ks); } while (0)
#define AF_DMA_V(t, vs) do { const long R_ = u.trow(t); glds16(voffV, (const char*)u.vbase + R_ * (2 * u.vpitch), (unsigned)__builtin_amdgcn_readfirstlane(vdst + (vs))); } while (0)
#define AF_WAITN(NSTEPS_K, NV) do { if constexpr (DKC == 12) { if ((NSTEPS_K) == 2 && (NV) == 1) AF_WAIT_BAR(5); else if ((NSTEPS_K) == 1 && (NV) == 1) AF_WAIT_BAR(3); else if ((NV) == 1) AF_WAIT_BAR(1); else AF_WAIT_BAR(0); } \
    else { if ((NSTEPS_K) == 2 && (NV) == 1) AF_WAIT_BAR(3); else if ((NSTEPS_K) == 1 && (NV) == 1) AF_WAIT_BAR(2); else if ((NV) == 1) AF_WAIT_BAR(1); else AF_WAIT_BAR(0); } } while (0)
  const lds_cptr shm3 = (lds_cptr)shm; const lds_cptr kp0 = shm3 + LDS_K + hi * 1024 + r32 * 16;
  const lds_cptr vp0 = shm3 + LDS_V + ((lane >> 4) & 1) * 32 + (lane & 3) * 8 + (4 * hi + ((lane & 15) >> 2)) * 64;
  bf16x8 qr[ND0];
#pragma unroll
  for (int d0 = 0; d0 < ND0; ++d0) qr[d0] = *reinterpret_cast<const bf16x8*>(u.qptr(wid, r32, d0, hi));
  AF_DMA_K(0, 0); AF_DMA_V(0, 0); AF_DMA_K(1, KSLOT); AF_DMA_K(2, 2 * KSLOT);
  float l_reg = 0.f; f32x16 o[2]; o[0] = f32x16{}; o[1] = f32x16{};
  f32x16 pA0, pA1, pB0, pB1; bf16x8 kf[DKC];
  int s_prev = 0, s_cur = 0, s_next = 1;
#define AF_ROT() do { s_prev = s_cur; s_cur = s_next; s_next = (s_next == 2) ? 0 : s_next + 1; } while (0)
  AF_WAITN(2, 1);
  { const char* kb = shm + LDS_K + hi * 1024 + r32 * 16; pA0 = f32x16{}; pA1 = f32x16{};
#pragma unroll
    for (int d0 = 0; d0 < ND0; ++d0) { const bf16x8 b0 = *reinterpret_cast<const bf16x8*>(kb + d0 * 2048), b1 = *reinterpret_cast<const bf16x8*>(kb + d0 * 2048 + 512);
      pA0 = __builtin_amdgcn_mfma_f32_32x32x16_bf16(b0, qr[d0], pA0, 0, 0, 0); pA1 = __builtin_amdgcn_mfma_f32_32x32x16_bf16(b1, qr[d0], pA1, 0, 0, 0); }
    if constexpr (U::HAS_MASK) u.mask(pA0, pA1, 0, wid, r32, hi);
#pragma unroll
    for (int r = 0; r < 16; ++r) { pA0[r] = __builtin_amdgcn_exp2f(pA0[r]); pA1[r] = __builtin_amdgcn_exp2f(pA1[r]); } }
  AF_WAIT_BAR(0);
  AF_DMA_K(3, 0); AF_DMA_V(1, VSLOT);
  AF_ROT();
#pragma unroll
  for (int j = 0; j < ND0; ++j) kload2(kf, kp0 + s_cur * KSLOT, j);
  AF_WAITN(1, 1);
  s16x4 vlo[8], vhi[8]; u32x4 pw0, pw1, pw2, pw3;
#define AF_PKW(P, B) cvtpk_s(P[B], P[B + 1])
#define AF_PAF(k) __builtin_bit_cast(bf16x8, pw##k)
#define AF_VFR(i) (bf16x8){vlo[i][0], vlo[i][1], vlo[i][2], vlo[i][3], vhi[i][0], vhi[i][1], vhi[i][2], vhi[i][3]}
#define AF_PIN(x) asm volatile("" : "+v"(x))
#define AF_MF(a, b, c) __builtin_amdgcn_mfma_f32_32x32x16_bf16(a, b, c, 0, 0, 0)
#define AF_EX(v) __builtin_amdgcn_exp2f(v)
#define AF_VRD(i) do { vlo[i] = vtr(vp_ + (((i) >> 2) * 4096 + ((i) & 3) * 1024)); vhi[i] = vtr(vp_ + (((i) >> 2) * 4096 + ((i) & 3) * 1024 + 512)); AF_SBAR(); } while (0)
#define AF_GA4(MF, A0, A1, A2, A3, W0, W1, PW) do { MF; sacc += A0; sacc += A1; sacc += A2; sacc += A3; AF_PIN(sacc); W0; W1; AF_PIN(PW); AF_SBAR(); } while (0)
#define AF_GA3(MF, A0, A1, A2, W0, W1, PW) do { MF; sacc += A0; sacc += A1; sacc += A2; AF_PIN(sacc); W0; W1; AF_PIN(PW); AF_SBAR(); } while (0)
#define AF_GA2(MF, A0, A1, W0, PW) do { MF; sacc += A0; sacc += A1; AF_PIN(sacc); W0; AF_PIN(PW); AF_SBAR(); } while (0)
#define AF_GB(MF, X, B) do { MF; X[B] = AF_EX(X[B]); X[B + 1] = AF_EX(X[B + 1]); X[B + 2] = AF_EX(X[B + 2]); X[B + 3] = AF_EX(X[B + 3]); AF_PIN(X); AF_SBAR(); } while (0)
#define AF_KRD(G, j) do { if ((j) < ND0) { if (G) { kload2(kf, kp0 + s_next * KSLOT, (j) < ND0 ? (j) : 0); AF_SBAR(); } } } while (0)
  const f32x16 zero16 = f32x16{};
#define AF_PHASE_A12(C0, C1, P0, P1, t, GK, GV) do { \
    AF_VRD(0); float sacc = (P0[0] + P0[1]); \
    AF_GA3(C0 = AF_MF(kf[0], qr[0], zero16), P0[2], P0[3], P0[4],     pw0[0] = AF_PKW(P0, 0), pw0[1] = AF_PKW(P0, 2), pw0); \
    AF_VRD(4); AF_GA3(C1 = AF_MF(kf[1], qr[0], zero16), P0[5], P0[6], P0[7],     pw0[2] = AF_PKW(P0, 4), pw0[3] = AF_PKW(P0, 6), pw0); \
    AF_VRD(1); AF_GA3(C0 = AF_MF(kf[2], qr[1], C0),     P0[8], P0[9], P0[10],    pw1[0] = AF_PKW(P0, 8), pw1[1] = AF_PKW(P0, 10), pw1); \
    AF_VRD(5); AF_GA3(C1 = AF_MF(kf[3], qr[1], C1),     P0[11], P0[12], P0[13],  pw1[2] = AF_PKW(P0, 12), pw1[3] = AF_PKW(P0, 14), pw1); \
    AF_VRD(2); AF_GA3(C0 = AF_MF(kf[4], qr[2], C0),     P0[14], P0[15], P1[0],   pw2[0] = AF_PKW(P1, 0), pw2[1] = AF_PKW(P1, 2), pw2); \
    AF_VRD(6); AF_GA3(C1 = AF_MF(kf[5], qr[2], C1),     P1[1], P1[2], P1[3],     pw2[2] = AF_PKW(P1, 4), pw2[3] = AF_PKW(P1, 6), pw2); \
    AF_VRD(3); AF_GA2(C0 = AF_MF(kf[6], qr[3], C0),     P1[4], P1[5],            pw3[0] = AF_PKW(P1, 8), pw3); \
    AF_VRD(7); AF_GA2(C1 = AF_MF(kf[7], qr[3], C1),     P1[6], P1[7],            pw3[1] = AF_PKW(P1, 10), pw3); \
    AF_GA2(C0 = AF_MF(kf[8 % DKC], qr[4 % ND0], C0),    P1[8], P1[9],            pw3[2] = AF_PKW(P1, 12), pw3); \
    if (GK) { AF_DMA_KA((t) + 3, s_cur * KSLOT); AF_SBAR(); } \
    AF_GA2(C1 = AF_MF(kf[9 % DKC], qr[4 % ND0], C1),    P1[10], P1[11],          pw3[3] = AF_PKW(P1, 14), pw3); \
    if (GK) { AF_DMA_KB((t) + 3, s_cur * KSLOT); AF_SBAR(); } \
    { C0 = AF_MF(kf[10 % DKC], qr[5 % ND0], C0); sacc += P1[12]; sacc += P1[13]; AF_PIN(sacc); AF_SBAR(); } \
    if (GV) { AF_DMA_V((t) + 1, s_next * VSLOT); AF_SBAR(); } \
    { C1 = AF_MF(kf[11 % DKC], qr[5 % ND0], C1); sacc += P1[14]; sacc += P1[15]; AF_PIN(sacc); AF_SBAR(); } \
    l_reg += sacc; } while (0)
#define AF_PHASE_A8(C0, C1, P0, P1, t, GK, GV) do { \
    AF_VRD(0); float sacc = (P0[0] + P0[1]); \
    AF_GA4(C0 = AF_MF(kf[0], qr[0], zero16), P0[2], P0[3], P0[4], P0[5],       pw0[0] = AF_PKW(P0, 0), pw0[1] = AF_PKW(P0, 2), pw0); \
    AF_VRD(4); AF_GA4(C1 = AF_MF(kf[1], qr[0], zero16), P0[6], P0[7], P0[8], P0[9],       pw0[2] = AF_PKW(P0, 4), pw0[3] = AF_PKW(P0, 6), pw0); \
    AF_VRD(1); AF_GA4(C0 = AF_MF(kf[2], qr[1], C0),     P0[10], P0[11], P0[12], P0[13],   pw1[0] = AF_PKW(P0, 8), pw1[1] = AF_PKW(P0, 10), pw1); \
    AF_VRD(5); AF_GA4(C1 = AF_MF(kf[3], qr[1], C1),     P0[14], P0[15], P1[0], P1[1],     pw1[2] = AF_PKW(P0, 12), pw1[3] = AF_PKW(P0, 14), pw1); \
    AF_VRD(2); AF_GA4(C0 = AF_MF(kf[4], qr[2], C0),     P1[2], P1[3], P1[4], P1[5],       pw2[0] = AF_PKW(P1, 0), pw2[1] = AF_PKW(P1, 2), pw2); \
    AF_VRD(6); AF_GA4(C1 = AF_MF(kf[5], qr[2], C1),     P1[6], P1[7], P1[8], P1[9],       pw2[2] = AF_PKW(P1, 4), pw2[3] = AF_PKW(P1, 6), pw2); \
    AF_VRD(3); AF_GA4(C0 = AF_MF(kf[6], qr[3], C0),     P1[10], P1[11], P1[12], P1[13],   pw3[0] = AF_PKW(P1, 8), pw3[1] = AF_PKW(P1, 10), pw3); \
    AF_VRD(7); AF_GA4(C1 = AF_MF(kf[7], qr[3], C1),     P1[14], P1[15], 0.f, 0.f,         pw3[2] = AF_PKW(P1, 12), pw3[3] = AF_PKW(P1, 14), pw3); \
    l_reg += sacc; \
    if (GK) { AF_DMA_KA((t) + 3, s_cur * KSLOT); } if (GV) { AF_DMA_V((t) + 1, s_next * VSLOT); } } while (0)
#define AF_STEP(C0, C1, P0, P1, t, GK, GV, GL) do { AF_SBAR(); \
    const lds_cptr vp_ = vp0 + s_prev * VSLOT; \
    if constexpr (DKC == 12) AF_PHASE_A12(C0, C1, P0, P1, t, GK, GV); else AF_PHASE_A8(C0, C1, P0, P1, t, GK, GV); \
    if constexpr (U::HAS_MASK) u.mask(C0, C1, (t), wid, r32, hi); \
    AF_SBAR(); \
    AF_GB(o[0] = AF_MF(AF_PAF(0), AF_VFR(0), o[0]), C0, 0);  AF_KRD(GL, 0); \
    AF_GB(o[1] = AF_MF(AF_PAF(0), AF_VFR(4), o[1]), C0, 4);  AF_KRD(GL, 1); \
    AF_GB(o[0] = AF_MF(AF_PAF(1), AF_VFR(1), o[0]), C0, 8);  AF_KRD(GL, 2); \
    AF_GB(o[1] = AF_MF(AF_PAF(1), AF_VFR(5), o[1]), C0, 12); AF_KRD(GL, 3); \
    AF_GB(o[0] = AF_MF(AF_PAF(2), AF_VFR(2), o[0]), C1, 0);  AF_KRD(GL, 4); \
    AF_GB(o[1] = AF_MF(AF_PAF(2), AF_VFR(6), o[1]), C1, 4);  AF_KRD(GL, 5); \
    AF_GB(o[0] = AF_MF(AF_PAF(3), AF_VFR(3), o[0]), C1, 8); \
    AF_GB(o[1] = AF_MF(AF_PAF(3), AF_VFR(7), o[1]), C1, 12); \
  } while (0)
  int t = 1;
  for (; t + 3 < NT; t += 2) {
    AF_STEP(pB0, pB1, pA0, pA1, t, true, true, true);     AF_WAITN(1, 1); AF_ROT();
    AF_STEP(pA0, pA1, pB0, pB1, t + 1, true, true, true); AF_WAITN(1, 1); AF_ROT();
  }
  AF_STEP(pB0, pB1, pA0, pA1, NT - 3, false, true, true);  AF_WAITN(0, 1); AF_ROT();
  AF_STEP(pA0, pA1, pB0, pB1, NT - 2, false, true, true);  AF_WAIT_BAR(0); AF_ROT();
  AF_STEP(pB0, pB1, pA0, pA1, NT - 1, false, false, false);
  { float sacc = pB0[0] + pB0[1];
#pragma unroll
    for (int r = 2; r < 16; ++r) sacc += pB0[r];
#pragma unroll
    for (int r = 0; r < 16; ++r) sacc += pB1[r];
    l_reg += sacc;
    pw0 = (u32x4){AF_PKW(pB0, 0), AF_PKW(pB0, 2), AF_PKW(pB0, 4), AF_PKW(pB0, 6)}; pw1 = (u32x4){AF_PKW(pB0, 8), AF_PKW(pB0, 10), AF_PKW(pB0, 12), AF_PKW(pB0, 14)};
    pw2 = (u32x4){AF_PKW(pB1, 0), AF_PKW(pB1, 2), AF_PKW(pB1, 4), AF_PKW(pB1, 6)}; pw3 = (u32x4){AF_PKW(pB1, 8), AF_PKW(pB1, 10), AF_PKW(pB1, 12), AF_PKW(pB1, 14)};
    AF_SBAR();
    const lds_cptr vp_ = vp0 + s_cur * VSLOT;
#pragma unroll
    for (int i = 0; i < 8; ++i) { vlo[i] = vtr(vp_ + ((i >> 2) * 4096 + (i & 3) * 1024)); vhi[i] = vtr(vp_ + ((i >> 2) * 4096 + (i & 3) * 1024 + 512)); }
    o[0] = AF_MF(AF_PAF(0), AF_VFR(0), o[0]); o[1] = AF_MF(AF_PAF(0), AF_VFR(4), o[1]);
    o[0] = AF_MF(AF_PAF(1), AF_VFR(1), o[0]); o[1] = AF_MF(AF_PAF(1), AF_VFR(5), o[1]);
    o[0] = AF_MF(AF_PAF(2), AF_VFR(2), o[0]); o[1] = AF_MF(AF_PAF(2), AF_VFR(6), o[1]);
    o[0] = AF_MF(AF_PAF(3), AF_VFR(3), o[0]); o[1] = AF_MF(AF_PAF(3), AF_VFR(7), o[1]); }
  { auto rr = __builtin_amdgcn_permlane32_swap(__float_as_uint(l_reg), __float_as_uint(l_reg), false, false); l_reg = __uint_as_float(rr[0]) + __uint_as_float(rr[1]); }
  l_reg += __builtin_amdgcn_exp2f(u.sink(wid));
  if (hi == 0) wsf[32 + r32] = l_reg; asm volatile("s_waitcnt lgkmcnt(0)" ::: "memory");
  float rli[16];
#pragma unroll
  for (int r = 0; r < 16; ++r) rli[r] = __builtin_amdgcn_rcpf(wsf[32 + crow(r, hi)]);
  bf16* Ow = u.orow0(wid);
  { bf16* stg = (bf16*)(shm + LDS_OST) + wid * 2048;
#pragma unroll
    for (int r = 0; r < 16; ++r) { const int orow = crow(r, hi);
#pragma unroll
      for (int d0 = 0; d0 < 2; ++d0) stg[orow * 64 + d0 * 32 + r32] = (bf16)(cvtpk_s(o[d0][r] * rli[r], 0.f) & 0xffffu); }
    asm volatile("s_waitcnt lgkmcnt(0)" ::: "memory");
#pragma unroll
    for (int i = 0; i < 4; ++i) { const int row = i * 8 + (lane >> 3), ch = lane & 7; const u32x4 v = *(const u32x4*)(stg + row * 64 + ch * 8); *(u32x4*)(Ow + (long)row * 1024 + ch * 8) = v; } }
  asm volatile("s_waitcnt vmcnt(0) lgkmcnt(0)\n\ts_barrier" ::: "memory");
#undef AF_DMA_KA
#undef AF_DMA_KB
#undef AF_DMA_K
#undef AF_DMA_V
#undef AF_WAITN
#undef AF_ROT
#undef AF_PKW
#undef AF_PAF
#undef AF_VFR
#undef AF_PIN
#undef AF_MF
#undef AF_EX
#undef AF_VRD
#undef AF_GA4
#undef AF_GA3
#undef AF_GA2
#undef AF_GB
#undef AF_KRD
#undef AF_PHASE_A12
#undef AF_PHASE_A8
#undef AF_STEP
}

constexpr int ROWS_LAT = 16384;
constexpr float LOG2E_ = 1.4426950408889634f;
__device__ __forceinline__ int clampi(int v, int lo, int hi_) { return v < lo ? lo : (v > hi_ ? hi_ : v); }
struct FDense {
  static constexpr bool HAS_MASK = false;
  const bf16* Q; const bf16* kbase; const bf16* vbase; const bf16* krbase; bf16* O; int b, h, qb; static constexpr int kpitch = 2048, vpitch = 2048;
  __device__ __forceinline__ void init(const bf16* Q_, const bf16* KV, const bf16* KR, bf16* O_, int b_, int h_, int qb_) { Q = Q_; kbase = KV + 64 * h_; vbase = KV + 1024 + 64 * h_; krbase = KR; O = O_; b = b_; h = h_; qb = qb_; }
  __device__ __forceinline__ int nt() const { return 132; }
  __device__ __forceinline__ long trow(int t) const { return t < 4 ? (long)(ROWS_LAT + 256 * b + 64 * t) : (long)(8192 * b + 64 * (t - 4)); }
  __device__ __forceinline__ const bf16* qptr(int wid, int r32, int d0, int hi) const { const bf16* qp = Q + (long)(8192 * b + 256 * qb + 32 * wid + r32) * 1536;
    return d0 < 4 ? qp + 64 * h + 16 * d0 + 8 * hi : qp + 1024 + 32 * h + 16 * (d0 - 4) + 8 * hi; }
  __device__ __forceinline__ void mask(f32x16&, f32x16&, int, int, int, int) const {}
  __device__ __forceinline__ float sink(int) const { return -INFINITY; }
  __device__ __forceinline__ bf16* orow0(int wid) const { return O + (long)(8192 * b + 256 * qb + 32 * wid) * 1024 + 64 * h; }
};
struct FWin {
  static constexpr bool HAS_MASK = true; static constexpr int kpitch = 2304, vpitch = 2304;
  const bf16* QKV; const bf16* kbase; const bf16* vbase; const bf16* krbase; bf16* O; const float* sinkp; int b, n, g, hh, i0, cnt;
  __device__ __forceinline__ void init(const bf16* QKV_, bf16* O_, const float* sk, int b_, int n_, int g_, int hh_) { QKV = QKV_; O = O_; sinkp = sk; b = b_; n = n_; g = g_; hh = hh_; krbase = nullptr;
    kbase = QKV_ + 512 + 64 * g_; vbase = QKV_ + 640 + 64 * g_; i0 = (n_ == 0) ? 2 : 0; cnt = (n_ == 0 || n_ == 63) ? 4 : 6; }
  __device__ __forceinline__ int nt() const { return 4 + cnt; }
  __device__ __forceinline__ int kpos0(int t) const { return 128 * (n - 1) + 64 * (i0 + t - 4); }
  __device__ __forceinline__ long trow(int t) const { return t < 4 ? (long)(ROWS_LAT + 256 * b + 64 * t) : (long)(8192 * b + kpos0(t)); }
  __device__ __forceinline__ int head(int wid) const { return 4 * g + 2 * hh + (wid >> 2); }
  __device__ __forceinline__ int qpos0(int wid) const { return 128 * n + 32 * (wid & 3); }
  __device__ __forceinline__ const bf16* qptr(int wid, int r32, int d0, int hi) const { return QKV + (long)(8192 * b + qpos0(wid) + r32) * 2304 + 64 * head(wid) + 16 * d0 + 8 * hi; }
  __device__ __forceinline__ void mask(f32x16& p0, f32x16& p1, int t, int wid, int r32, int hi) const {
    if (t < 4) return;
    const int k0 = kpos0(t), q0 = qpos0(wid);
    if (k0 - (q0 + 31) >= -128 && k0 + 63 - q0 <= 128) return;
    asm volatile("" : "+v"(r32), "+v"(hi));
    const int dq = k0 - (q0 + r32);
#pragma unroll
    for (int r = 0; r < 16; ++r) { const int d = dq + crow(r, hi); if (d > 128 || d < -128) p0[r] = -INFINITY; if (d + 32 > 128 || d + 32 < -128) p1[r] = -INFINITY; }
  }
  __device__ __forceinline__ float sink(int wid) const { return sinkp[head(wid)] * LOG2E_; }
  __device__ __forceinline__ bf16* orow0(int wid) const { return O + (long)(8192 * b + qpos0(wid)) * 1024 + 64 * head(wid); }
};
struct FNa {
  static constexpr bool HAS_MASK = true; static constexpr int kpitch = 2304, vpitch = 2304;
  const bf16* QKV; const bf16* kbase; const bf16* vbase; const bf16* krbase; bf16* O; const float* rpbl; int b, h, R4, krlo, nloc;
  __device__ __forceinline__ void init(const bf16* QKV_, bf16* O_, const float* rpbl_, int b_, int h_, int R4_) { QKV = QKV_; O = O_; rpbl = rpbl_; b = b_; h = h_; R4 = R4_; krbase = nullptr;
    kbase = QKV_ + 1280 + 64 * h_; vbase = QKV_ + 1792 + 64 * h_; krlo = clampi(4 * R4_ - 4, 0, 120); nloc = clampi(4 * R4_ - 1, 0, 120) + 7 - krlo + 1; }
  __device__ __forceinline__ int nt() const { return (4 + nloc + 1) & ~1; }
  __device__ __forceinline__ long trow(int t) const { return (t < 4 || t >= 4 + nloc) ? (long)(ROWS_LAT + 256 * b + 64 * (t & 3)) : (long)(8192 * b + 64 * (krlo + t - 4)); }
  __device__ __forceinline__ int qrow(int wid) const { return 4 * R4 + (wid >> 1); }
  __device__ __forceinline__ const bf16* qptr(int wid, int r32, int d0, int hi) const { return QKV + (long)(8192 * b + 64 * qrow(wid) + 32 * (wid & 1) + r32) * 2304 + 768 + 64 * h + 16 * d0 + 8 * hi; }
  __device__ __forceinline__ void mask(f32x16& p0, f32x16& p1, int t, int wid, int r32, int hi) const {
    if (t < 4) return;
    const int kr = krlo + t - 4, w0 = clampi(qrow(wid) - 4, 0, 120);
    if (t >= 4 + nloc || kr < w0 || kr > w0 + 7) {
#pragma unroll
      for (int r = 0; r < 16; ++r) { p0[r] = -INFINITY; p1[r] = -INFINITY; }
      return; }
    asm volatile("" : "+v"(r32), "+v"(hi));
    const int qc = 32 * (wid & 1) + r32, c0 = clampi(qc - 8, 0, 48);
    const float* pb = rpbl + (kr - qrow(wid) + 7) * 31 + 15 - qc + 4 * hi;
    const unsigned t0 = (unsigned)(4 * hi - c0);
#define AF_PIN16(a) asm volatile("" : "+v"(a[0]), "+v"(a[1]), "+v"(a[2]), "+v"(a[3]), "+v"(a[4]), "+v"(a[5]), "+v"(a[6]), "+v"(a[7]), "+v"(a[8]), "+v"(a[9]), "+v"(a[10]), "+v"(a[11]), "+v"(a[12]), "+v"(a[13]), "+v"(a[14]), "+v"(a[15]))
    float bv[16];
#pragma unroll
    for (int r = 0; r < 16; ++r) bv[r] = pb[(r & 3) + 8 * (r >> 2)];
    AF_PIN16(bv);
#pragma unroll
    for (int r = 0; r < 16; ++r) { const bool ok = (t0 + (unsigned)((r & 3) + 8 * (r >> 2))) < 16u; p0[r] = ok ? p0[r] + bv[r] : -INFINITY; }
#pragma unroll
    for (int r = 0; r < 16; ++r) bv[r] = pb[32 + (r & 3) + 8 * (r >> 2)];
    AF_PIN16(bv);
#pragma unroll
    for (int r = 0; r < 16; ++r) { const bool ok = (t0 + (unsigned)(32 + (r & 3) + 8 * (r >> 2))) < 16u; p1[r] = ok ? p1[r] + bv[r] : -INFINITY; }
#undef AF_PIN16
  }
  __device__ __forceinline__ float sink(int) const { return -INFINITY; }
  __device__ __forceinline__ bf16* orow0(int wid) const { return O + (long)(8192 * b + 64 * qrow(wid) + 32 * (wid & 1)) * 1024 + 512 + 64 * h; }
};
struct FCtx {
  static constexpr bool HAS_MASK = false; static constexpr int kpitch = 2304, vpitch = 2304;
  const bf16* QKV; const bf16* kbase; const bf16* vbase; const bf16* krbase; bf16* O; const float* sinkp; int b, hx, qcol, ocol;
  __device__ __forceinline__ void init(const bf16* QKV_, bf16* O_, const float* sk, int b_, int hx_) { QKV = QKV_; O = O_; sinkp = sk; b = b_; hx = hx_; krbase = nullptr;
    if (hx_ < 8) { qcol = 64 * hx_; kbase = QKV_ + 512 + 64 * (hx_ >> 2); vbase = QKV_ + 640 + 64 * (hx_ >> 2); ocol = 64 * hx_; }
    else { const int h = hx_ - 8; qcol = 768 + 64 * h; kbase = QKV_ + 1280 + 64 * h; vbase = QKV_ + 1792 + 64 * h; ocol = 512 + 64 * h; } }
  __device__ __forceinline__ int nt() const { return 4; }
  __device__ __forceinline__ long trow(int t) const { return (long)(ROWS_LAT + 256 * b + 64 * (t & 3)); }
  __device__ __forceinline__ const bf16* qptr(int wid, int r32, int d0, int hi) const { return QKV + (long)(ROWS_LAT + 256 * b + 32 * wid + r32) * 2304 + qcol + 16 * d0 + 8 * hi; }
  __device__ __forceinline__ void mask(f32x16&, f32x16&, int, int, int, int) const {}
  __device__ __forceinline__ float sink(int) const { return hx < 8 ? sinkp[hx] * LOG2E_ : -INFINITY; }
  __device__ __forceinline__ bf16* orow0(int wid) const { return O + (long)(ROWS_LAT + 256 * b + 32 * wid) * 1024 + ocol; }
};
#undef AF_SBAR
#undef AF_WAIT_BAR
}
constexpr int NWAVES = 8;
#ifndef MK_PER_PHASE
#define MK_PER_PHASE 0
#endif
constexpr int BATCH = 2, SEQ = 8192, DM = 1024, CTXL = 256, FF = 4096;
constexpr int ML = BATCH * SEQ, MC = BATCH * CTXL, MR = ML + MC;
constexpr int NQKV = 2304, NCIN = 768, NUQ = 1536, NUKV = 2048;
constexpr float NORM_EPS = 1e-6f;
constexpr int ADA_KS = 16;
constexpr size_t MiB = 1u << 20;
constexpr size_t WS_CTL = 0, CTL_ZERO_BYTES = 64 * 1024;
constexpr size_t WS_MODP = 1 * MiB;
constexpr size_t WS_MOD = 3 * MiB + 512 * 1024;
constexpr size_t WS_ROPE = 3 * MiB + 768 * 1024;
constexpr size_t WS_HPAR = WS_ROPE + 32 * 1024;
constexpr size_t WS_CTXRES = 4 * MiB;
constexpr size_t WS_WQKV = 6 * MiB, WS_WO0 = WS_WQKV + 4608 * 1024, WS_W1_0 = WS_WO0 + 2 * MiB, WS_W2_0 = WS_W1_0 + 8 * MiB, WS_W1_1 = WS_W2_0 + 8 * MiB, WS_W2_1 = WS_W1_1 + 8 * MiB;
constexpr size_t WS_WIN = WS_W2_1 + 8 * MiB, WS_WUQ = WS_WIN + 1536 * 1024, WS_WUKV = WS_WUQ + 1152 * 1024, WS_WO1 = WS_WUKV + 1 * MiB, WS_WEND = WS_WO1 + 2 * MiB;
constexpr size_t WS_AR = 51 * MiB;
static_assert(WS_WEND <= WS_AR, "weights overlap the arena");
constexpr size_t WS_XN = WS_AR, WS_H = WS_AR + 33 * MiB;
constexpr size_t WS_QKV = WS_AR + 33 * MiB, WS_O0 = WS_AR + 108 * MiB;
constexpr size_t WS_CQKV = WS_AR + 33 * MiB, WS_CQN = WS_AR + 58 * MiB, WS_CKVN = WS_AR + 71 * MiB, WS_KR = WS_AR + 80 * MiB, WS_Q1 = WS_AR + 82 * MiB, WS_KV1 = WS_AR + 130 * MiB, WS_O1 = WS_AR;
constexpr size_t WS_K6N = WS_AR + 34 * MiB, WS_K6R = WS_AR + 48 * MiB;
constexpr size_t WS_PART5 = WS_AR + 33 * MiB;
constexpr size_t WS_XR = WS_AR + 166 * MiB;
constexpr size_t WS_PART8 = WS_AR + 166 * MiB;
constexpr size_t WS_END = 256 * MiB;
static_assert(WS_PART8 + (size_t)16 * 512 * 1024 * 4 <= WS_END && WS_KV1 + (size_t)MR * NUKV * 2 <= WS_END && WS_H + (size_t)MR * FF * 2 <= WS_END, "d_ws map");
constexpr int CW_BAR = 4096;
constexpr int RING_OFF = 0, RING_BYTES = 131072;
constexpr int LDSCTL_OFF = RING_BYTES, MISC_OFF = LDSCTL_OFF + 320;
constexpr int LDS_BYTES = 147456;
static_assert(att::L_END <= RING_BYTES && attf::LDS_BYTES <= RING_BYTES, "attention LDS");

#define GAS __attribute__((address_space(1)))
#define LAS __attribute__((address_space(3)))
typedef unsigned short bf16;
typedef unsigned v4u __attribute__((ext_vector_type(4)));
typedef unsigned v2u __attribute__((ext_vector_type(2)));
typedef float f32x4 __attribute__((ext_vector_type(4)));
typedef GAS unsigned gu32;
#define RLX_AGENT __ATOMIC_RELAXED, __HIP_MEMORY_SCOPE_AGENT
#define LDS_WAIT() asm volatile("s_waitcnt lgkmcnt(0)" ::: "memory")
#define VM_WAIT() asm volatile("s_waitcnt vmcnt(0)" ::: "memory")
__device__ __forceinline__ unsigned f2bf(float f) { unsigned u = __builtin_bit_cast(unsigned, f); return (u + 0x7fffu + ((u >> 16) & 1u)) >> 16; }
__device__ __forceinline__ unsigned pk2(float lo, float hi) { return f2bf(lo) | (f2bf(hi) << 16); }
__device__ __forceinline__ float bf2f(unsigned short h) { return __builtin_bit_cast(float, (unsigned)h << 16); }
__device__ __forceinline__ float bflo(unsigned w) { return __builtin_bit_cast(float, w << 16); }
__device__ __forceinline__ float bfhi(unsigned w) { return __builtin_bit_cast(float, w & 0xffff0000u); }

#define XB_TMO      128
#define XB_XCNT(j)  (256  + 64 * (j))
#define XB_XSUB(j)  (1280 + 64 * (j))
#define XB_XGEN(j)  (2304 + 64 * (j))
#define XB_TOP      3328
#define XB_TOPGEN   3392
#define XCD_BAR_WORDS 3456
#define XB_SPIN_CAP (1u << 18)

__device__ __forceinline__ unsigned xb_ld(unsigned* p)              { return __hip_atomic_load(p, __ATOMIC_RELAXED, __HIP_MEMORY_SCOPE_AGENT); }
__device__ __forceinline__ unsigned xb_add(unsigned* p, unsigned v) { return __hip_atomic_fetch_add(p, v, __ATOMIC_RELAXED, __HIP_MEMORY_SCOPE_AGENT); }
__device__ __forceinline__ unsigned xb_xcc_id() { return (unsigned)__builtin_amdgcn_s_getreg((3 << 11) | 20) & 0xFu; }
#define XB_SPIN(cond, bar) do { unsigned _sp = 0; while (cond) { __builtin_amdgcn_s_sleep(1); \
    if ((++_sp & 255u) == 0u) { if (xb_ld(&(bar)[XB_TMO])) break; if (_sp > XB_SPIN_CAP) { atomicAdd(&(bar)[XB_TMO], 1u); break; } } } } while (0)

struct XcdBarrier {
    unsigned* bar; unsigned x;
    volatile LAS unsigned* st;
};

__device__ __forceinline__ XcdBarrier xcd_barrier_post(unsigned* bar, volatile LAS unsigned* st) {
    XcdBarrier b; b.bar = bar; b.x = xb_xcc_id(); b.st = st;
    if (threadIdx.x == 0) (void)xb_add(&bar[XB_XCNT(b.x)], 1u);
    return b;
}
__device__ __forceinline__ void xcd_barrier_complete(unsigned* bar, unsigned x, unsigned& nloc, unsigned& nx) {
    const unsigned G = gridDim.x * gridDim.y * gridDim.z;
    unsigned sum, cnt, mine, sp = 0u;
    for (;;) {
        sum = 0u; cnt = 0u; mine = 0u;
#pragma unroll
        for (unsigned j = 0; j < 16; ++j) { const unsigned c = xb_ld(&bar[XB_XCNT(j)]); sum += c; cnt += (c > 0u) ? 1u : 0u; mine = (j == x) ? c : mine; }
        if (sum == G) break;
        __builtin_amdgcn_s_sleep(1);
        if ((++sp & 255u) == 0u) { if (xb_ld(&bar[XB_TMO])) break; if (sp > XB_SPIN_CAP) { atomicAdd(&bar[XB_TMO], 1u); break; } }
    }
    nloc = mine > 0u ? mine : 1u; nx = cnt > 0u ? cnt : 1u;
}

__device__ __forceinline__ void xcd_barrier(const XcdBarrier& b) {
    asm volatile("s_waitcnt vmcnt(0)" ::: "memory");
    __syncthreads();
    if (threadIdx.x == 0) {
        unsigned* bar = b.bar;
        __builtin_amdgcn_s_waitcnt(0);
        unsigned nloc = b.st[0], nx = b.st[1];
        if (nloc == 0u) { xcd_barrier_complete(bar, b.x, nloc, nx); b.st[0] = nloc; b.st[1] = nx; }
        const unsigned old = xb_add(&bar[XB_XSUB(b.x)], 1u);
        const unsigned gen = old / nloc;
        if (old + 1u == (gen + 1u) * nloc) {
            __builtin_amdgcn_fence(__ATOMIC_RELEASE, "agent");
            asm volatile("s_waitcnt vmcnt(0)" ::: "memory");
            const unsigned og = xb_add(&bar[XB_TOP], 1u);
            const unsigned tg = og / nx;
            if (og + 1u == (tg + 1u) * nx) xb_add(&bar[XB_TOPGEN], 1u);
            else XB_SPIN(xb_ld(&bar[XB_TOPGEN]) == tg, bar);
            __builtin_amdgcn_fence(__ATOMIC_ACQUIRE, "agent");
            xb_add(&bar[XB_XGEN(b.x)], 1u);
            asm volatile("s_waitcnt vmcnt(0)" ::: "memory");
        } else {
            XB_SPIN(xb_ld(&bar[XB_XGEN(b.x)]) == gen, bar);
            __builtin_amdgcn_fence(__ATOMIC_ACQUIRE, "agent");
            asm volatile("s_waitcnt vmcnt(0)" ::: "memory");
        }
    }
    __syncthreads();
}


template <int K> __device__ __forceinline__ const float* ldarg() {
    auto ka = __builtin_amdgcn_kernarg_segment_ptr();
    const __attribute__((address_space(1))) float* p; asm volatile("s_load_dwordx2 %0, %1, %2\n\ts_waitcnt lgkmcnt(0)" : "=s"(p) : "s"(ka), "i"(K * 8) : "memory"); return (const float*)p;
}
#define ARG(k) (ldarg<k>())
#define ARG_OUT ((float*)ldarg<28>())
#define ARG_WS ((unsigned char*)ldarg<29>())
struct Frame {
    LAS unsigned char* lds;
    volatile LAS unsigned* MISC;
    gu32* ctl;
    int tid, lane, wave;
    int vcu, G, bx;
    float* out; unsigned char* ws;
};
__device__ __forceinline__ float shx(float v, int mask, int lane) { return __builtin_bit_cast(float, __builtin_amdgcn_ds_bpermute((lane ^ mask) << 2, __builtin_bit_cast(int, v))); }
__device__ __forceinline__ float wave_sum(float v, int lane) {
#pragma unroll
    for (int o = 1; o < 64; o <<= 1) v += shx(v, o, lane);
    return v;
}
__device__ __forceinline__ void p0_transpose_item(const float* W, int K, int N, bf16* WT, int pmode, LAS float* scr, int item, int lane) {
    const int nblk = N / 32, kb = item / nblk, nb = item % nblk, k0 = 64 * kb, n0 = 32 * nb;
    int r0 = n0;
    if (pmode == 1) { const int h = n0 / 96, d = n0 % 96; r0 = d < 64 ? h * 64 + d : 1024 + h * 32 + (d - 64); }
    else if (pmode == 2) { const int h = n0 / 128, d = n0 % 128; r0 = d < 64 ? h * 64 + d : 1024 + h * 64 + (d - 64); }
#pragma unroll 8
    for (int i = 0; i < 32; ++i) { const int kk = 2 * i + (lane >> 5); scr[kk * 33 + (lane & 31)] = W[(size_t)(k0 + kk) * N + n0 + (lane & 31)]; }
    LDS_WAIT(); asm volatile("" ::: "memory");
    const int c = lane & 7;
#pragma unroll
    for (int j = 0; j < 4; ++j) { const int n = (lane >> 3) + 8 * j; const LAS float* s = scr + (8 * c) * 33 + n;
        v4u o; o.x = pk2(s[0 * 33], s[1 * 33]); o.y = pk2(s[2 * 33], s[3 * 33]); o.z = pk2(s[4 * 33], s[5 * 33]); o.w = pk2(s[6 * 33], s[7 * 33]);
        *(GAS v4u*)(WT + (size_t)(r0 + n) * K + k0 + 8 * c) = o; }
    LDS_WAIT(); asm volatile("" ::: "memory");
}
__device__ __forceinline__ float silu_f(float v) { return v / (1.f + __expf(-v)); }

__device__ __forceinline__ void p0_prologue(Frame& F) {
    LAS float* scr = (LAS float*)(F.lds + RING_OFF + F.wave * 16384);
    const float* c = ARG(1); const float* cctx = ARG(3);
    if (F.wave >= 5) {
        for (int it = F.vcu * 3 + (F.wave - 5); it < 2 * 24 * ADA_KS; it += F.G * 3) {
            const int l = it / (24 * ADA_KS), rem = it % (24 * ADA_KS), cg = rem / ADA_KS, ks = rem % ADA_KS;
            const float* W = ARG(4) + (size_t)l * DM * 6144 + cg * 256 + 4 * F.lane;
            f32x4 a0 = {0.f, 0.f, 0.f, 0.f}, a1 = a0, a2 = a0;
            const int kbeg = ks * (DM / ADA_KS);
#pragma unroll 8
            for (int k = kbeg; k < kbeg + DM / ADA_KS; ++k) {
                const f32x4 w = *(const GAS f32x4*)(W + (size_t)k * 6144);
                const float s0 = silu_f(c[k]), s1 = silu_f(c[DM + k]), s2 = silu_f(cctx[k]);
                a0 += w * s0; a1 += w * s1; a2 += w * s2;
            }
            float* P = (float*)(F.ws + WS_MODP) + ((size_t)(ks * 2 + l) * 3) * 6144 + cg * 256 + 4 * F.lane;
            *(GAS f32x4*)(P) = a0; *(GAS f32x4*)(P + 6144) = a1; *(GAS f32x4*)(P + 2 * 6144) = a2;
        }
    } else {
        const int gw = F.vcu * 5 + F.wave, NGW = F.G * 5;
        constexpr int I_QKV = 16 * 72, I_O = 16 * 32, I_1 = 16 * 128, I_2 = 64 * 32, I_IN = 16 * 21, I_UQ = 6 * 48, I_UKV = 4 * 64;
        constexpr int NITEMS = I_QKV + I_O + 2 * I_1 + 2 * I_2 + I_IN + I_UQ + I_UKV + I_O;
        for (int it = gw; it < NITEMS; it += NGW) {
            int r = it;
            if (r < I_QKV) { p0_transpose_item(ARG(10), DM, NQKV, (bf16*)(F.ws + WS_WQKV), 0, scr, r, F.lane); continue; } r -= I_QKV;
            if (r < I_O) { p0_transpose_item(ARG(11), DM, DM, (bf16*)(F.ws + WS_WO0), 0, scr, r, F.lane); continue; } r -= I_O;
            if (r < I_1) { p0_transpose_item(ARG(8), DM, FF, (bf16*)(F.ws + WS_W1_0), 0, scr, r, F.lane); continue; } r -= I_1;
            if (r < I_1) { p0_transpose_item(ARG(8) + (size_t)DM * FF, DM, FF, (bf16*)(F.ws + WS_W1_1), 0, scr, r, F.lane); continue; } r -= I_1;
            if (r < I_2) { p0_transpose_item(ARG(9), FF, DM, (bf16*)(F.ws + WS_W2_0), 0, scr, r, F.lane); continue; } r -= I_2;
            if (r < I_2) { p0_transpose_item(ARG(9) + (size_t)DM * FF, FF, DM, (bf16*)(F.ws + WS_W2_1), 0, scr, r, F.lane); continue; } r -= I_2;
            if (r < I_IN) { p0_transpose_item(ARG(18), DM, 672, (bf16*)(F.ws + WS_WIN), 0, scr, r, F.lane); continue; } r -= I_IN;
            if (r < I_UQ) { p0_transpose_item(ARG(21), 384, NUQ, (bf16*)(F.ws + WS_WUQ), 1, scr, r, F.lane); continue; } r -= I_UQ;
            if (r < I_UKV) { p0_transpose_item(ARG(22), 256, NUKV, (bf16*)(F.ws + WS_WUKV), 2, scr, r, F.lane); continue; } r -= I_UKV;
            p0_transpose_item(ARG(27), DM, DM, (bf16*)(F.ws + WS_WO1), 0, scr, r, F.lane);
        }
    }
    if (F.bx == 1 % F.G) {
        float* rt = (float*)(F.ws + WS_ROPE);
        for (int e = F.tid; e < 128 * 16; e += NWAVES * 64) { const int pos = e >> 4, i = e & 15; const float inv = exp2f(-(float)i * (13.287712379549449f / 16.f));
            float x = (float)pos * inv * 0.15915494309189535f; x -= rintf(x); rt[e] = __builtin_amdgcn_cosf(x); rt[2048 + e] = __builtin_amdgcn_sinf(x); }
        for (int e = F.tid; e < 128 * 8; e += NWAVES * 64) { const int pos = e >> 3, i = e & 7; const float inv = exp2f(-(float)i * (13.287712379549449f / 8.f));
            float x = (float)pos * inv * 0.15915494309189535f; x -= rintf(x); rt[4096 + e] = __builtin_amdgcn_cosf(x); rt[5120 + e] = __builtin_amdgcn_sinf(x); }
    }
    if (F.bx == 3 % F.G && F.tid < 64) {
        float* hp = (float*)(F.ws + WS_HPAR); const int i = F.tid;
        hp[i] = ARG(12)[i]; hp[64 + i] = ARG(13)[i]; hp[128 + i] = ARG(15)[i]; hp[192 + i] = ARG(16)[i]; hp[256 + i] = ARG(23)[i]; hp[320 + i] = ARG(24)[i & 31]; hp[384 + i] = ARG(25)[i];
        float a = fabsf(ARG(23)[i]), b_ = fabsf(ARG(25)[i]), c_ = fabsf(ARG(24)[i & 31]), d_ = fabsf(ARG(26)[i & 31]);
#pragma unroll
        for (int o_ = 1; o_ < 64; o_ <<= 1) { a = fmaxf(a, shx(a, o_, i)); b_ = fmaxf(b_, shx(b_, o_, i)); c_ = fmaxf(c_, shx(c_, o_, i)); d_ = fmaxf(d_, shx(d_, o_, i)); }
        const float bound = (64.f * a * b_ + 32.f * c_ * d_) * (0.10206207261596575f * 1.4426950408889634f);
        if (i == 0) hp[448] = (bound < 64.f && fmaxf(fmaxf(a, b_), fmaxf(c_, d_)) < 3.f) ? 1.f : 0.f;
    }
    if (F.bx == 2 % F.G) {
        GAS v4u* z = (GAS v4u*)((bf16*)(F.ws + WS_WIN) + (size_t)672 * DM);
        unsigned zz = 0u; asm volatile("" : "+v"(zz));
        for (int e = F.tid; e < 96 * DM / 8; e += NWAVES * 64) z[e] = (v4u){zz, zz, zz, zz};
    }
}

__device__ __forceinline__ void norm_phase(Frame& F, const float* src_lat, const float* src_ctx, int nrows, const float* gw_, int layer, int which  , bool from_partials, const float* parts = nullptr, int nparts = 0, bool lat_bf16 = false) {
    LAS float* gl = (LAS float*)(F.lds + RING_OFF); LAS float* scl = gl + 1024; LAS float* shl = scl + 3 * 1024;
    const float* modp = (const float*)(F.ws + WS_MODP); const float* mod = (const float*)(F.ws + WS_MOD); const float* ada_b = ARG(5);
    const int offsh = which * 3072, offsc = which * 3072 + 1024;
    for (int i = F.tid; i < 1024; i += NWAVES * 64) {
        gl[i] = gw_[i];
#pragma unroll
        for (int cnd = 0; cnd < 3; ++cnd) {
            float sh, sc;
            if (from_partials) { sh = ada_b[layer * 6144 + offsh + i]; sc = ada_b[layer * 6144 + offsc + i];
                float ph[ADA_KS], pc[ADA_KS];
#pragma unroll
                for (int ks = 0; ks < ADA_KS; ++ks) { const float* p = modp + ((size_t)(ks * 2 + layer) * 3 + cnd) * 6144; ph[ks] = p[offsh + i]; pc[ks] = p[offsc + i]; }
#pragma unroll
                for (int ks = 0; ks < ADA_KS; ++ks) { sh += ph[ks]; sc += pc[ks]; } }
            else { sh = mod[(layer * 3 + cnd) * 6144 + offsh + i]; sc = mod[(layer * 3 + cnd) * 6144 + offsc + i]; }
            scl[cnd * 1024 + i] = 1.f + sc; shl[cnd * 1024 + i] = sh;
        }
    }
    if (from_partials) {
        float* modw = (float*)(F.ws + WS_MOD);
        for (int e = F.vcu * (NWAVES * 64) + F.tid; e < 2 * 3 * 6144; e += F.G * NWAVES * 64) {
            const int l = e / (3 * 6144), rem = e % (3 * 6144), cnd = rem / 6144, col = rem % 6144;
            float v = ada_b[l * 6144 + col];
            float pv[ADA_KS];
#pragma unroll
            for (int ks = 0; ks < ADA_KS; ++ks) pv[ks] = modp[((size_t)(ks * 2 + l) * 3 + cnd) * 6144 + col];
#pragma unroll
            for (int ks = 0; ks < ADA_KS; ++ks) v += pv[ks];
            modw[e] = v;
        }
    }
    __syncthreads();
    bf16* XN = (bf16*)(F.ws + WS_XN);
    const int gw = F.vcu * NWAVES + F.wave, NGW = F.G * NWAVES;
    for (int m = gw; m < nrows; m += NGW) {
        const float* xrow = m < ML ? src_lat + (size_t)m * DM : src_ctx + (size_t)(m - ML) * DM;
        const int cnd = m < SEQ ? 0 : (m < ML ? 1 : 2);
        const GAS f32x4* xr = (const GAS f32x4*)xrow + F.lane;
        f32x4 v[4]; float s = 0.f;
        if (lat_bf16 && m < ML) {
            const GAS v2u* xb = (const GAS v2u*)((const bf16*)src_lat + (size_t)m * DM) + F.lane;
            v2u w[4];
#pragma unroll
            for (int j = 0; j < 4; ++j) w[j] = xb[64 * j];
#pragma unroll
            for (int j = 0; j < 4; ++j) v[j] = f32x4{bflo(w[j].x), bfhi(w[j].x), bflo(w[j].y), bfhi(w[j].y)};
        } else {
#pragma unroll
            for (int j = 0; j < 4; ++j) v[j] = xr[64 * j];
        }
        if (nparts > 0 && m >= ML) {
            for (int p = 0; p < nparts; p += 4) {
                const GAS f32x4* pr = (const GAS f32x4*)(parts + (size_t)p * (512 * 1024) + (size_t)(m - ML) * DM) + F.lane;
                f32x4 w[4][4];
#pragma unroll
                for (int q = 0; q < 4; ++q)
#pragma unroll
                    for (int j = 0; j < 4; ++j) w[q][j] = pr[(size_t)q * (512 * 1024 / 4) + 64 * j];
#pragma unroll
                for (int j = 0; j < 4; ++j) v[j] += (w[0][j] + w[1][j]) + (w[2][j] + w[3][j]); }
            GAS f32x4* cr = (GAS f32x4*)((float*)(F.ws + WS_CTXRES) + (size_t)(m - ML) * DM) + F.lane;
#pragma unroll
            for (int j = 0; j < 4; ++j) cr[64 * j] = v[j];
        }
#pragma unroll
        for (int j = 0; j < 4; ++j) s += (v[j].x * v[j].x + v[j].y * v[j].y) + (v[j].z * v[j].z + v[j].w * v[j].w);
        const float rstd = 1.f / sqrtf(wave_sum(s, F.lane) * (1.f / DM) + NORM_EPS);
        if (from_partials && m >= ML) { GAS f32x4* cr = (GAS f32x4*)((float*)(F.ws + WS_CTXRES) + (size_t)(m - ML) * DM) + F.lane;
#pragma unroll
            for (int j = 0; j < 4; ++j) cr[64 * j] = v[j]; }
        GAS v2u* o8 = (GAS v2u*)(XN + (size_t)m * DM) + F.lane;
#pragma unroll
        for (int j = 0; j < 4; ++j) { const int col = 4 * F.lane + 256 * j;
            const f32x4 g = *(const LAS f32x4*)(gl + col), sc = *(const LAS f32x4*)(scl + cnd * 1024 + col), sh = *(const LAS f32x4*)(shl + cnd * 1024 + col);
            const f32x4 y = (v[j] * rstd) * g * sc + sh;
            v2u w; w.x = pk2(y.x, y.y); w.y = pk2(y.z, y.w); o8[64 * j] = w; }
    }
    __syncthreads();
}

__device__ __forceinline__ void unpack8(const v4u w, float (&x)[8]) { x[0] = bflo(w.x); x[1] = bfhi(w.x); x[2] = bflo(w.y); x[3] = bfhi(w.y); x[4] = bflo(w.z); x[5] = bfhi(w.z); x[6] = bflo(w.w); x[7] = bfhi(w.w); }
__device__ __forceinline__ v4u pack8(const float (&x)[8]) { v4u w; w.x = pk2(x[0], x[1]); w.y = pk2(x[2], x[3]); w.z = pk2(x[4], x[5]); w.w = pk2(x[6], x[7]); return w; }

__device__ __forceinline__ void qknorm_phase(Frame& F) {
    bf16* QKV = (bf16*)(F.ws + WS_QKV);
    const float* rt = (const float*)(F.ws + WS_ROPE);
    const float* nw[4] = {ARG(12), ARG(13), ARG(15), ARG(16)};
    const float qscale = 0.125f * att::LOG2E;
    const int gw = F.vcu * NWAVES + F.wave, NGW = F.G * NWAVES;
    const int lane = F.lane, grp = lane >> 3, l8 = lane & 7;
    for (int m = gw; m < MR; m += NGW) {
        const bool lat = m < ML; const int t = m & (SEQ - 1); const int prow = t >> 6, pcol = t & 63;
        GAS v4u* rowp = (GAS v4u*)(QKV + (size_t)m * NQKV);
#pragma unroll
        for (int pass = 0; pass < 4; ++pass) {
            int type;
            if (pass == 0) type = 1; else if (pass == 1) type = grp < 2 ? 2 : (grp < 4 ? 0 : 3); else if (pass == 2) type = grp < 4 ? 3 : 4; else type = grp < 4 ? 4 : 0;
            const v4u w = rowp[pass * 64 + lane];
            float x[8]; unpack8(w, x);
            float ss = 0.f;
#pragma unroll
            for (int j = 0; j < 8; ++j) ss += x[j] * x[j];
            ss += shx(ss, 1, F.lane); ss += shx(ss, 2, F.lane); ss += shx(ss, 4, F.lane);
            const float rstd = 1.f / sqrtf(ss * (1.f / 64.f) + NORM_EPS);
            const float* g = type == 1 ? nw[0] : (type == 2 ? nw[1] : (type == 3 ? nw[2] : nw[3]));
            const f32x4 g0 = *(const GAS f32x4*)(g + l8 * 8), g1 = *(const GAS f32x4*)(g + l8 * 8 + 4);
            x[0] *= rstd * g0.x; x[1] *= rstd * g0.y; x[2] *= rstd * g0.z; x[3] *= rstd * g0.w; x[4] *= rstd * g1.x; x[5] *= rstd * g1.y; x[6] *= rstd * g1.z; x[7] *= rstd * g1.w;
            float px[8];
#pragma unroll
            for (int j = 0; j < 8; ++j) px[j] = shx(x[j], 2, F.lane);
            if (lat && (type == 1 || type == 2)) {
                const int pos = (l8 & 4) ? pcol : prow; const float* cs = rt + pos * 16 + (l8 & 1) * 8;
                const f32x4 c0 = *(const GAS f32x4*)(cs), c1 = *(const GAS f32x4*)(cs + 4), s0 = *(const GAS f32x4*)(cs + 2048), s1 = *(const GAS f32x4*)(cs + 2052);
                const float cc[8] = {c0.x, c0.y, c0.z, c0.w, c1.x, c1.y, c1.z, c1.w}, sn[8] = {s0.x, s0.y, s0.z, s0.w, s1.x, s1.y, s1.z, s1.w};
                const float sgn = (l8 & 2) ? 1.f : -1.f;
#pragma unroll
                for (int j = 0; j < 8; ++j) x[j] = x[j] * cc[j] + sgn * px[j] * sn[j];
            }
            if (type == 1 || type == 3) {
#pragma unroll
                for (int j = 0; j < 8; ++j) x[j] *= qscale;
            }
            if (type != 0) rowp[pass * 64 + lane] = pack8(x);
        }
    }
}

__device__ __forceinline__ void cnorm_phase(Frame& F) {
    const bf16* CQKV = (const bf16*)(F.ws + WS_CQKV); bf16* CQN = (bf16*)(F.ws + WS_CQN); bf16* CKVN = (bf16*)(F.ws + WS_CKVN); bf16* KR = (bf16*)(F.ws + WS_KR);
    const float* rt = (const float*)(F.ws + WS_ROPE) + 4096;
    const float* gq = ARG(19); const float* gkv = ARG(20); const float* gkr = ARG(26);
    const int gw = F.vcu * NWAVES + F.wave, NGW = F.G * NWAVES; const int lane = F.lane;
    for (int m = gw; m < MR; m += NGW) {
        const bool lat = m < ML; const int t = m & (SEQ - 1); const int prow = t >> 6, pcol = t & 63;
        const GAS v4u* rowp = (const GAS v4u*)(CQKV + (size_t)m * NCIN);
        const v4u w0 = rowp[lane]; v4u w1 = {0u, 0u, 0u, 0u}; if (lane < 32) w1 = rowp[64 + lane];
        float x0[8], x1[8]; unpack8(w0, x0); unpack8(w1, x1);
        float s0 = 0.f, s1 = 0.f;
#pragma unroll
        for (int j = 0; j < 8; ++j) { s0 += x0[j] * x0[j]; s1 += x1[j] * x1[j]; }
        const float ssq = wave_sum(lane < 48 ? s0 : 0.f, F.lane);
        const float sskv = wave_sum((lane >= 48 ? s0 : 0.f) + (lane < 16 ? s1 : 0.f), F.lane);
        const float sskr = wave_sum((lane >= 16 && lane < 20) ? s1 : 0.f, F.lane);
        const float rq = 1.f / sqrtf(ssq * (1.f / 384.f) + NORM_EPS), rkv = 1.f / sqrtf(sskv * (1.f / 256.f) + NORM_EPS), rkr = 1.f / sqrtf(sskr * (1.f / 32.f) + NORM_EPS);
        { const float* g = lane < 48 ? gq + lane * 8 : gkv + (lane - 48) * 8; const float r = lane < 48 ? rq : rkv;
          const f32x4 g0 = *(const GAS f32x4*)(g), g1 = *(const GAS f32x4*)(g + 4);
          float y[8] = {x0[0] * r * g0.x, x0[1] * r * g0.y, x0[2] * r * g0.z, x0[3] * r * g0.w, x0[4] * r * g1.x, x0[5] * r * g1.y, x0[6] * r * g1.z, x0[7] * r * g1.w};
          if (lane < 48) *(GAS v4u*)(CQN + (size_t)m * 384 + lane * 8) = pack8(y); else *(GAS v4u*)(CKVN + (size_t)m * 256 + (lane - 48) * 8) = pack8(y); }
        { const int li = lane < 16 ? lane : (lane < 20 ? lane - 16 : 0);
          const float* g = lane < 16 ? gkv + 128 + li * 8 : gkr + li * 8; const float r = lane < 16 ? rkv : rkr;
          const f32x4 g0 = *(const GAS f32x4*)(g), g1 = *(const GAS f32x4*)(g + 4);
          float y[8] = {x1[0] * r * g0.x, x1[1] * r * g0.y, x1[2] * r * g0.z, x1[3] * r * g0.w, x1[4] * r * g1.x, x1[5] * r * g1.y, x1[6] * r * g1.z, x1[7] * r * g1.w};
          float py[8];
#pragma unroll
          for (int j = 0; j < 8; ++j) py[j] = shx(y[j], 1, F.lane);
          if (lat && lane >= 16 && lane < 20) {
              const int pos = (lane & 2) ? pcol : prow; const float* cs = rt + pos * 8;
              const f32x4 c0 = *(const GAS f32x4*)(cs), c1 = *(const GAS f32x4*)(cs + 4), sa = *(const GAS f32x4*)(cs + 1024), sb = *(const GAS f32x4*)(cs + 1028);
              const float cc[8] = {c0.x, c0.y, c0.z, c0.w, c1.x, c1.y, c1.z, c1.w}, sn[8] = {sa.x, sa.y, sa.z, sa.w, sb.x, sb.y, sb.z, sb.w};
              const float sgn = (lane & 1) ? 1.f : -1.f;
#pragma unroll
              for (int j = 0; j < 8; ++j) y[j] = y[j] * cc[j] + sgn * py[j] * sn[j];
          }
          if (lane < 16) *(GAS v4u*)(CKVN + (size_t)m * 256 + 128 + lane * 8) = pack8(y);
          else if (lane < 20) *(GAS v4u*)(KR + (size_t)m * 32 + (lane - 16) * 8) = pack8(y); }
    }
}

__device__ __forceinline__ void hnorm_phase(Frame& F) {
    bf16* Q = (bf16*)(F.ws + WS_Q1); bf16* KV = (bf16*)(F.ws + WS_KV1);
    const float* rt = (const float*)(F.ws + WS_ROPE) + 4096;
    const float* gqn = ARG(23); const float* gqr = ARG(24); const float* gkn = ARG(25);
    const float qscale = 0.10206207261596575f * att::LOG2E;
    const int gw = F.vcu * NWAVES + F.wave, NGW = F.G * NWAVES; const int lane = F.lane, l8 = lane & 7, l4 = lane & 3;
    for (int m = gw; m < MR; m += NGW) {
        const bool lat = m < ML; const int t = m & (SEQ - 1); const int prow = t >> 6, pcol = t & 63;
        { GAS v4u* rowp = (GAS v4u*)(KV + (size_t)m * NUKV);
          const f32x4 g0 = *(const GAS f32x4*)(gkn + l8 * 8), g1 = *(const GAS f32x4*)(gkn + l8 * 8 + 4);
#pragma unroll
          for (int pass = 0; pass < 2; ++pass) {
              float x[8]; unpack8(rowp[pass * 64 + lane], x); float ss = 0.f;
#pragma unroll
              for (int j = 0; j < 8; ++j) ss += x[j] * x[j];
              ss += shx(ss, 1, F.lane); ss += shx(ss, 2, F.lane); ss += shx(ss, 4, F.lane);
              const float r = 1.f / sqrtf(ss * (1.f / 64.f) + NORM_EPS);
              x[0] *= r * g0.x; x[1] *= r * g0.y; x[2] *= r * g0.z; x[3] *= r * g0.w; x[4] *= r * g1.x; x[5] *= r * g1.y; x[6] *= r * g1.z; x[7] *= r * g1.w;
              rowp[pass * 64 + lane] = pack8(x); } }
        if (lat) {
            GAS v4u* rowp = (GAS v4u*)(Q + (size_t)m * NUQ);
            { const f32x4 g0 = *(const GAS f32x4*)(gqn + l8 * 8), g1 = *(const GAS f32x4*)(gqn + l8 * 8 + 4);
#pragma unroll
              for (int pass = 0; pass < 2; ++pass) {
                  float x[8]; unpack8(rowp[pass * 64 + lane], x); float ss = 0.f;
#pragma unroll
                  for (int j = 0; j < 8; ++j) ss += x[j] * x[j];
                  ss += shx(ss, 1, F.lane); ss += shx(ss, 2, F.lane); ss += shx(ss, 4, F.lane);
                  const float r = qscale / sqrtf(ss * (1.f / 64.f) + NORM_EPS);
                  x[0] *= r * g0.x; x[1] *= r * g0.y; x[2] *= r * g0.z; x[3] *= r * g0.w; x[4] *= r * g1.x; x[5] *= r * g1.y; x[6] *= r * g1.z; x[7] *= r * g1.w;
                  rowp[pass * 64 + lane] = pack8(x); } }
            {
              const f32x4 g0 = *(const GAS f32x4*)(gqr + l4 * 8), g1 = *(const GAS f32x4*)(gqr + l4 * 8 + 4);
              float x[8]; unpack8(rowp[128 + lane], x); float ss = 0.f;
#pragma unroll
              for (int j = 0; j < 8; ++j) ss += x[j] * x[j];
              ss += shx(ss, 1, F.lane); ss += shx(ss, 2, F.lane);
              const float r = 1.f / sqrtf(ss * (1.f / 32.f) + NORM_EPS);
              x[0] *= r * g0.x; x[1] *= r * g0.y; x[2] *= r * g0.z; x[3] *= r * g0.w; x[4] *= r * g1.x; x[5] *= r * g1.y; x[6] *= r * g1.z; x[7] *= r * g1.w;
              float px[8];
#pragma unroll
              for (int j = 0; j < 8; ++j) px[j] = shx(x[j], 1, F.lane);
              const int pos = (l4 & 2) ? pcol : prow; const float* cs = rt + pos * 8;
              const f32x4 c0 = *(const GAS f32x4*)(cs), c1 = *(const GAS f32x4*)(cs + 4), sa = *(const GAS f32x4*)(cs + 1024), sb = *(const GAS f32x4*)(cs + 1028);
              const float cc[8] = {c0.x, c0.y, c0.z, c0.w, c1.x, c1.y, c1.z, c1.w}, sn[8] = {sa.x, sa.y, sa.z, sa.w, sb.x, sb.y, sb.z, sb.w};
              const float sgn = (l4 & 1) ? 1.f : -1.f;
#pragma unroll
              for (int j = 0; j < 8; ++j) x[j] = (x[j] * cc[j] + sgn * px[j] * sn[j]) * qscale;
              rowp[128 + lane] = pack8(x); }
        }
    }
}

__device__ __forceinline__ void kr6_pass(Frame& F) {
    if (((const float*)(F.ws + WS_HPAR))[448] == 0.f) return;
    const bf16* KR = (const bf16*)(F.ws + WS_KR); unsigned char* K6R = (unsigned char*)(F.ws + WS_K6R);
    for (int r = F.vcu * (NWAVES * 64) + F.tid; r < MR; r += F.G * (NWAVES * 64)) {
        const GAS v4u* rp = (const GAS v4u*)(KR + (size_t)r * 32);
        v4u w[4] = {rp[0], rp[1], rp[2], rp[3]};
#pragma unroll
        for (int q = 0; q < 4; ++q) { float x[8]; unpack8(w[q], x);
#pragma unroll
            for (int j = 0; j < 8; ++j) x[j] *= 1.5349124f;
            w[q] = pack8(x); }
        const attd::u32x6 c = attd::to_fp6(w[0], w[1], w[2], w[3]);
        unsigned char* img = K6R + (size_t)(r >> 6) * 2048; const int key = r & 63;
        *(GAS v4u*)(img + key * 16) = (v4u){c[0], c[1], c[2], c[3]}; *(GAS v2u*)(img + 1024 + key * 8) = (v2u){c[4], c[5]};
    }
}
__device__ __forceinline__ void attn0_phase(Frame& F) {
    att::lchar* lds = (att::lchar*)(F.lds + RING_OFF);
    const att::bf16* QKV = (const att::bf16*)(F.ws + WS_QKV); att::bf16* O = (att::bf16*)(F.ws + WS_O0);
    bool fast;
    { float a = fabsf(ARG(12)[F.lane]), b_ = fabsf(ARG(13)[F.lane]), c_ = fabsf(ARG(15)[F.lane]), d_ = fabsf(ARG(16)[F.lane]), e_ = 0.f, f_ = fabsf(ARG(14)[F.lane & 7]);
      for (int i = F.lane; i < 8 * 465; i += 64) e_ = fmaxf(e_, fabsf(ARG(17)[i]));
#pragma unroll
      for (int o_ = 1; o_ < 64; o_ <<= 1) { a = fmaxf(a, shx(a, o_, F.lane)); b_ = fmaxf(b_, shx(b_, o_, F.lane)); c_ = fmaxf(c_, shx(c_, o_, F.lane)); d_ = fmaxf(d_, shx(d_, o_, F.lane)); e_ = fmaxf(e_, shx(e_, o_, F.lane)); f_ = fmaxf(f_, shx(f_, o_, F.lane)); }
      const float bound = fmaxf(fmaxf(8.f * a * b_, 8.f * c_ * d_ + e_), f_) * att::LOG2E;
      fast = __builtin_amdgcn_readfirstlane(bound < 64.f ? 1 : 0) != 0; }
    char* shm = (char*)(F.lds + RING_OFF);
    for (int ui = F.vcu; ui < 1056; ui += F.G) {
        if (ui < 512) {
            const int b = ui >> 8, h = (ui >> 5) & 7, R4 = ui & 31;
            const float* rpb = ARG(17) + h * 465;
            if (fast) {
                float* rl = (float*)(shm + attf::LDS_RPB);
                for (int i = F.tid; i < 465; i += NWAVES * 64) rl[i] = rpb[i] * att::LOG2E;
                __syncthreads();
                attf::FNa fu; fu.init((const attf::bf16*)QKV, (attf::bf16*)O, rl, b, h, R4);
                attf::fast_unit<8, attf::FNa>(fu, shm, F.tid);
            } else {
                att::UNa u; u.QKV = QKV; u.O = O; u.rpbl = (const LAS float*)(lds + att::L_RPB); u.b = b; u.h = h; u.R4 = R4; u.init();
                for (int i = F.tid; i < 465; i += NWAVES * 64) ((LAS float*)(lds + att::L_RPB))[i] = rpb[i] * att::LOG2E;
                att::unit<8, att::UNa>(u, lds, F.tid);
            }
        } else if (ui < 1024) {
            const int v = ui - 512;
            if (fast) { attf::FWin fu; fu.init((const attf::bf16*)QKV, (attf::bf16*)O, ARG(14), v >> 8, (v >> 2) & 63, (v >> 1) & 1, v & 1); attf::fast_unit<8, attf::FWin>(fu, shm, F.tid); }
            else { att::UWin u; u.QKV = QKV; u.O = O; u.sinkp = ARG(14); u.b = v >> 8; u.n = (v >> 2) & 63; u.g = (v >> 1) & 1; u.hh = v & 1; u.init(); att::unit<8, att::UWin>(u, lds, F.tid); }
        } else {
            const int v = ui - 1024;
            if (fast) { attf::FCtx fu; fu.init((const attf::bf16*)QKV, (attf::bf16*)O, ARG(14), v >> 4, v & 15); attf::fast_unit<8, attf::FCtx>(fu, shm, F.tid); }
            else { att::UCtx u; u.QKV = QKV; u.O = O; u.sinkp = ARG(14); u.b = v >> 4; u.hx = v & 15; u.init(); att::unit<8, att::UCtx>(u, lds, F.tid); }
        }
    }
}
__device__ __forceinline__ void attn1_phase(Frame& F) {
    att::lchar* lds = (att::lchar*)(F.lds + RING_OFF);
    const bool fast = __builtin_amdgcn_readfirstlane(__builtin_bit_cast(int, ((const float*)(F.ws + WS_HPAR))[448])) != 0;
    const bool g256 = F.G == 256; const int x = F.vcu >> 5, j = F.vcu & 31;
    const int nit = g256 ? 4 : (F.vcu < 1024 ? (1024 - F.vcu + F.G - 1) / F.G : 0);
    for (int i = 0; i < nit; ++i) {
        const int ui = g256 ? ((x * 4 + i) * 32 + j) : F.vcu + i * F.G;
        if (fast) attd::dense_unit(ui >> 9, (ui >> 5) & 15, ui & 31, (const attd::bf16*)(F.ws + WS_Q1), (const attd::bf16*)(F.ws + WS_KV1), (const char*)(F.ws + WS_K6N), (const char*)(F.ws + WS_K6R), (attd::bf16*)(F.ws + WS_O1), (char*)(F.lds + RING_OFF), F.tid);
        else {
        att::UDense u; u.Q = (const att::bf16*)(F.ws + WS_Q1); u.KV = (const att::bf16*)(F.ws + WS_KV1); u.KR = (const att::bf16*)(F.ws + WS_KR); u.O = (att::bf16*)(F.ws + WS_O1);
        u.b = ui >> 9; u.h = (ui >> 5) & 15; u.qb = ui & 31;
        att::unit<12, att::UDense>(u, lds, F.tid); }
    }
}

#ifndef PHASE_MASK
#define PHASE_MASK 0xFFFFFu
#endif
#ifndef PHASE_REP
#define PHASE_REP 0u
#endif
struct Args { const float* in[28]; float* out; unsigned char* ws; int ph_lo, ph_hi; };
constexpr int N_PHASES = 19;
__global__ void __launch_bounds__(NWAVES * 64, 2) fwd_kernel(Args args) {
    extern __shared__ __attribute__((aligned(16))) unsigned char lds[];
    for (int u = threadIdx.x; u < (LDS_BYTES - LDSCTL_OFF) / 4; u += NWAVES * 64) ((LAS unsigned*)((LAS unsigned char*)lds + LDSCTL_OFF))[u] = 0u;
    __syncthreads();
    if (!MK_PER_PHASE) (void)xcd_barrier_post((unsigned*)((gu32*)(ARG_WS + WS_CTL) + CW_BAR), (volatile LAS unsigned*)((LAS unsigned char*)lds + MISC_OFF) + 8);
    for (int ph2 = 2 * args.ph_lo; ph2 < 2 * args.ph_hi; ++ph2) {
        const int ph = ph2 >> 1; if ((ph2 & 1) && !((PHASE_REP >> ph) & 1)) continue;
        if (ph == 3 || ph == 14) continue;
        Frame F;
        { int t_ = threadIdx.x; asm volatile("" : "+v"(t_)); int b_ = blockIdx.x; asm volatile("" : "+s"(b_)); int g_ = gridDim.x; asm volatile("" : "+s"(g_)); F.tid = t_; F.bx = b_; F.G = g_; }
        F.lds = (LAS unsigned char*)lds; F.MISC = (volatile LAS unsigned*)(F.lds + MISC_OFF);
        F.lane = F.tid & 63; F.wave = __builtin_amdgcn_readfirstlane(F.tid >> 6);
        F.vcu = (F.G % 8 == 0) ? (F.bx % 8) * (F.G / 8) + F.bx / 8 : F.bx;
        F.ws = ARG_WS; F.out = ARG_OUT; F.ctl = (gu32*)(F.ws + WS_CTL);
        XcdBarrier bar; bar.bar = (unsigned*)(F.ctl + CW_BAR); bar.x = xb_xcc_id(); bar.st = F.MISC + 8;
        float* ctxres = (float*)(F.ws + WS_CTXRES);
        const float* mod = (const float*)(F.ws + WS_MOD);
        int gk = 0, xrows = 0, xS = 0;
        pg8::Gemm g{nullptr, nullptr, 0, 0, 0}; pg8::EpiAny ea{0, nullptr, nullptr, nullptr, nullptr, 0, 0};
        switch (ph) {
        case 0: if (!((PHASE_MASK >> 0) & 1)) break; p0_prologue(F); break;
        case 1: if (!((PHASE_MASK >> 1) & 1)) break; norm_phase(F, ARG(0), ARG(2), MR, ARG(6), 0, 0, true); break;
        case 2: if (!((PHASE_MASK >> 2) & 1)) break; gk = 1; g = pg8::Gemm{(const bf16*)(F.ws + WS_XN), (const bf16*)(F.ws + WS_WQKV), MR, NQKV, DM}; ea = pg8::EpiAny{3, (const float*)(F.ws + WS_HPAR), (void*)(F.ws + WS_QKV), nullptr, (const float*)(F.ws + WS_ROPE), NQKV, 0}; break;
        case 4: if (!((PHASE_MASK >> 4) & 1)) break; attn0_phase(F); break;
        case 5: if (!((PHASE_MASK >> 5) & 1)) break; gk = 2; g = pg8::Gemm{(const bf16*)(F.ws + WS_O0), (const bf16*)(F.ws + WS_WO0), ML, DM, DM}; xrows = MC; xS = 2; ea = pg8::EpiAny{2, ARG(0), (void*)F.out, (float*)(F.ws + WS_PART5), mod + 2048, 0, 2}; break;
        case 6: if (!((PHASE_MASK >> 6) & 1)) break; norm_phase(F, F.out, ctxres, MR, ARG(7), 0, 1, false, (const float*)(F.ws + WS_PART5), 4, true); break;
        case 7: if (!((PHASE_MASK >> 7) & 1)) break; gk = 1; g = pg8::Gemm{(const bf16*)(F.ws + WS_XN), (const bf16*)(F.ws + WS_W1_0), MR, FF, DM}; ea = pg8::EpiAny{1, nullptr, (void*)(F.ws + WS_H), nullptr, nullptr, FF, 1}; break;
        case 8: if (!((PHASE_MASK >> 8) & 1)) break; gk = 2; g = pg8::Gemm{(const bf16*)(F.ws + WS_H), (const bf16*)(F.ws + WS_W2_0), ML, DM, FF}; xrows = MC; xS = 4; ea = pg8::EpiAny{2, F.out, (void*)F.out, (float*)(F.ws + WS_PART8), mod + 5120, 0, 3}; break;
        case 9: if (!((PHASE_MASK >> 9) & 1)) break; norm_phase(F, F.out, ctxres, MR, ARG(6) + DM, 1, 0, false, (const float*)(F.ws + WS_PART8), 16, true); break;
        case 10: if (!((PHASE_MASK >> 10) & 1)) break; gk = 1; g = pg8::Gemm{(const bf16*)(F.ws + WS_XN), (const bf16*)(F.ws + WS_WIN), MR, NCIN, DM}; ea = pg8::EpiAny{1, nullptr, (void*)(F.ws + WS_CQKV), nullptr, nullptr, NCIN, 0}; break;
        case 11: if (!((PHASE_MASK >> 11) & 1)) break; cnorm_phase(F); break;
        case 12: if (!((PHASE_MASK >> 12) & 1)) break; kr6_pass(F); gk = 1; g = pg8::Gemm{(const bf16*)(F.ws + WS_CQN), (const bf16*)(F.ws + WS_WUQ), ML, NUQ, 384}; ea = pg8::EpiAny{3, (const float*)(F.ws + WS_HPAR), (void*)(F.ws + WS_Q1), nullptr, (const float*)(F.ws + WS_ROPE), NUQ, 1}; break;
        case 13: if (!((PHASE_MASK >> 13) & 1)) break; gk = 1; g = pg8::Gemm{(const bf16*)(F.ws + WS_CKVN), (const bf16*)(F.ws + WS_WUKV), MR, NUKV, 256}; ea = pg8::EpiAny{3, (const float*)(F.ws + WS_HPAR), (void*)(F.ws + WS_KV1), (float*)(F.ws + WS_K6N), (const float*)(F.ws + WS_ROPE), NUKV, 2}; break;
        case 15: if (!((PHASE_MASK >> 15) & 1)) break; attn1_phase(F); break;
        case 16: if (!((PHASE_MASK >> 16) & 1)) break; gk = 2; g = pg8::Gemm{(const bf16*)(F.ws + WS_O1), (const bf16*)(F.ws + WS_WO1), ML, DM, DM}; ea = pg8::EpiAny{2, F.out, (void*)(F.ws + WS_XR), ctxres, mod + 3 * 6144 + 2048, 0, 3}; break;
        case 17: if (!((PHASE_MASK >> 17) & 1)) break; norm_phase(F, (const float*)(F.ws + WS_XR), ctxres, ML, ARG(7) + DM, 1, 1, false, nullptr, 0, true); break;
        case 18: if (!((PHASE_MASK >> 18) & 1)) break; gk = 1; g = pg8::Gemm{(const bf16*)(F.ws + WS_XN), (const bf16*)(F.ws + WS_W1_1), ML, FF, DM}; ea = pg8::EpiAny{1, nullptr, (void*)(F.ws + WS_H), nullptr, nullptr, FF, 1}; break;
        case 19: if (!((PHASE_MASK >> 19) & 1)) break; gk = 2; g = pg8::Gemm{(const bf16*)(F.ws + WS_H), (const bf16*)(F.ws + WS_W2_1), ML, DM, FF}; ea = pg8::EpiAny{2, (const float*)(F.ws + WS_XR), (void*)F.out, ctxres, mod + 3 * 6144 + 5120, 0, 1}; break;
        default: break;
        }
        ea.scr = F.lds + LDSCTL_OFF + 4096;
        if (gk != 0) { pg8::StaticOrder S; S.init(g.M, g.N, g.K, F.G, F.bx, xrows, xS); pg8::gemm_phase<pg8::EpiAny, pg8::StaticOrder, true, true>(F.lds + RING_OFF, g, S, ea, F.tid); }
        const bool last_ = (ph == args.ph_hi - 1) && ((ph2 & 1) || !((PHASE_REP >> ph) & 1));
        if (!MK_PER_PHASE && !last_ && ph != 12) xcd_barrier(bar);
        else __syncthreads();
    }
}

extern "C" void kernel_launch(void* const* d_in, const int* in_sizes, int n_in, void* d_out, int out_size, void* d_ws, size_t ws_size, hipStream_t stream) {
    static int grid = 0;
    if (grid == 0) {
        if (n_in != 28 || in_sizes[0] != ML * DM || out_size != ML * DM || ws_size < WS_END) { fprintf(stderr, "kernel_launch: unexpected shapes: n_in %d in0 %d out %d ws %zu\n", n_in, n_in > 0 ? in_sizes[0] : -1, out_size, ws_size); grid = -1; return; }
        int dev = 0, cus = 0, per_cu = 0;
        if (hipGetDevice(&dev) != hipSuccess || hipDeviceGetAttribute(&cus, hipDeviceAttributeMultiprocessorCount, dev) != hipSuccess) { fprintf(stderr, "kernel_launch: device query failed\n"); grid = -1; return; }
        if (hipFuncSetAttribute((const void*)fwd_kernel, hipFuncAttributeMaxDynamicSharedMemorySize, LDS_BYTES) != hipSuccess) { fprintf(stderr, "kernel_launch: hipFuncSetAttribute failed\n"); grid = -1; return; }
        if (hipOccupancyMaxActiveBlocksPerMultiprocessor(&per_cu, (const void*)fwd_kernel, NWAVES * 64, LDS_BYTES) != hipSuccess || per_cu < 1)
            fprintf(stderr, "kernel_launch: note: occupancy query reports %d workgroups per CU\n", per_cu);
        (void)hipGetLastError();
        grid = cus;
    }
    if (grid < 0) return;
    if (hipMemsetAsync((char*)d_ws + WS_CTL, 0, CTL_ZERO_BYTES, stream) != hipSuccess) { fprintf(stderr, "kernel_launch: hipMemsetAsync failed\n"); return; }
    Args a{};
    for (int i = 0; i < 28; ++i) a.in[i] = (const float*)d_in[i];
    a.out = (float*)d_out; a.ws = (unsigned char*)d_ws;
#if MK_PER_PHASE
    for (int ph = 0; ph <= N_PHASES; ++ph) { a.ph_lo = ph; a.ph_hi = ph + 1; hipLaunchKernelGGL(fwd_kernel, dim3(grid), dim3(NWAVES * 64), LDS_BYTES, stream, a); }
#else
    a.ph_lo = 0; a.ph_hi = N_PHASES + 1;
    hipLaunchKernelGGL(fwd_kernel, dim3(grid), dim3(NWAVES * 64), LDS_BYTES, stream, a);
#endif
    const hipError_t le = hipPeekAtLastError();
    if (le != hipSuccess) fprintf(stderr, "kernel_launch: launch failed: %s\n", hipGetErrorName(le));
}
```

Before: 1.631 ms.

## Use FP6 QK logits for even-layer attention with K pre-packed in QKV epilogue

Extends the FP6 key path, already used in the odd layer, to the even-layer windowed, neighbourhood and context attention. The QKV GEMM epilogue converts K heads to an FP6 image in a new workspace region. The fast attention unit then loads these packed keys and computes QK^T with scaled f8f6f4 MFMA instead of bf16 MFMA, roughly halving K bandwidth and MFMA count for logits. A bound check computed in the prologue (hp[449]) gates the FP6 path and replaces the per-phase bound calculation; the cost is reduced logit precision and extra epilogue work.

```diff
diff --git a/kernel.hip b/kernel.hip
--- a/kernel.hip
+++ b/kernel.hip
@@ -56,13 +56,16 @@
     __device__ __forceinline__ void head_epilogue(const f32x4 (&acc)[2][2][4][2], const Unit& u, int wr, int wc, int fr, int fq) const {
         const int H = 4 * u.pn + wc, kind = relu2, lane = fr + 16 * fq;
         const bool f6 = kind != 0 && base[448] != 0.f;
+        const bool f6e = kind == 0 && base[449] != 0.f;
         int cls, gsel; float qs = 1.f;
-        if (kind == 0) { if (H < 8) { cls = 2; gsel = 0; qs = 0.125f * 1.4426950408889634f; } else if (H < 10) { cls = 2; gsel = 1; } else if (H < 12) { cls = 0; gsel = 0; }
-                         else if (H < 20) { cls = 1; gsel = 2; qs = 0.125f * 1.4426950408889634f; } else if (H < 28) { cls = 1; gsel = 3; } else { cls = 0; gsel = 0; } }
+        if (kind == 0) { const float qq = f6e ? 1.6986436f : 0.125f * 1.4426950408889634f, kq = f6e ? 1.6986436f : 1.f;
+                         if (H < 8) { cls = 2; gsel = 0; qs = qq; } else if (H < 10) { cls = 2; gsel = 1; qs = kq; } else if (H < 12) { cls = 0; gsel = 0; }
+                         else if (H < 20) { cls = 1; gsel = 2; qs = qq; } else if (H < 28) { cls = 1; gsel = 3; qs = kq; } else { cls = 0; gsel = 0; } }
         else if (kind == 1) { qs = f6 ? 1.5349124f : 0.10206207261596575f * 1.4426950408889634f; if (H < 16) { cls = 1; gsel = 4; } else { cls = 3; gsel = 5; } }
         else { if (H < 16) { cls = 1; gsel = 6; if (f6) qs = 1.5349124f; } else { cls = 0; gsel = 0; } }
         const bool lat = u.pm < 64;
-        const bool k6 = f6 && kind == 2 && H < 16;
+        const bool k6e = f6e && (H == 8 || H == 9 || (H >= 20 && H < 28));
+        const bool k6 = (f6 && kind == 2 && H < 16) || k6e;
         bf16_t* O = (bf16_t*)out;
         const int col0 = u.pn * BM + 64 * wc + 8 * fq;
         f32x4 gv[2][2];
@@ -121,7 +124,7 @@
                 }
                 if (k6) {
                     PG8_LAS unsigned char* sw = scr + (wr * 4 + wc) * 1024 + fr * 64;
-                    unsigned char* img = (unsigned char*)ctxres + ((size_t)(row >> 6) * 16 + H) * 3072;
+                    unsigned char* img = (unsigned char*)ctxres + (k6e ? ((size_t)(row >> 6) * 10 + (H < 10 ? H - 8 : H - 18)) : ((size_t)(row >> 6) * 16 + H)) * 3072;
                     const int key = row & 63;
 #pragma unroll
                     for (int bj = 0; bj < 2; ++bj) {
@@ -685,6 +688,12 @@
 using s16x4 = __attribute__((ext_vector_type(4))) short;
 using f32x16 = __attribute__((ext_vector_type(16))) float;
 using u32x4 = __attribute__((ext_vector_type(4))) unsigned;
+using i32x2 = __attribute__((ext_vector_type(2))) int;
+using i32x4 = __attribute__((ext_vector_type(4))) int;
+using i32x8 = __attribute__((ext_vector_type(8))) int;
+using u32x6 = __attribute__((ext_vector_type(6))) unsigned;
+using u32x16 = __attribute__((ext_vector_type(16))) unsigned;
+typedef __bf16 bf16x32 __attribute__((ext_vector_type(32)));
 constexpr int NW = 8, KSLOT = 12288, VSLOT = 8192;
 constexpr int LDS_K = 0, LDS_V = 3 * KSLOT, LDS_WS = LDS_V + 3 * VSLOT, LDS_OST = LDS_WS + NW * 64 * 4, LDS_RPB = LDS_OST + NW * 4096, LDS_BYTES = LDS_RPB + 2048;
 __device__ __forceinline__ int crow(int r, int hi) { return (r & 3) + 8 * (r >> 2) + 4 * hi; }
@@ -697,11 +706,15 @@
 typedef __attribute__((address_space(3))) const char* lds_cptr;
 typedef short v4i16_t __attribute__((ext_vector_type(4)));
 __device__ __forceinline__ void kload2(bf16x8* kf, lds_cptr kp, int j) { kf[2 * j] = *(const __attribute__((address_space(3))) bf16x8*)(kp + j * 2048); kf[2 * j + 1] = *(const __attribute__((address_space(3))) bf16x8*)(kp + j * 2048 + 512); }
+__device__ __forceinline__ i32x8 ld6(lds_cptr p16, lds_cptr p8) { const i32x4 a = *(const __attribute__((address_space(3))) i32x4*)p16; const i32x2 b = *(const __attribute__((address_space(3))) i32x2*)p8;
+  const i32x4 b4 = __builtin_shufflevector(b, b, 0, 1, -1, -1); return __builtin_shufflevector(a, b4, 0, 1, 2, 3, 4, 5, -1, -1); }
+__device__ __forceinline__ i32x8 to_fp6(u32x4 a0, u32x4 a1, u32x4 a2, u32x4 a3) { const u32x16 all = {a0.x, a0.y, a0.z, a0.w, a1.x, a1.y, a1.z, a1.w, a2.x, a2.y, a2.z, a2.w, a3.x, a3.y, a3.z, a3.w};
+  const u32x6 c = __builtin_amdgcn_cvt_scalef32_pk32_fp6_bf16(__builtin_bit_cast(bf16x32, all), 1.0f); return __builtin_bit_cast(i32x8, __builtin_shufflevector(c, c, 0, 1, 2, 3, 4, 5, -1, -1)); }
 __device__ __forceinline__ s16x4 vtr(lds_cptr p) { return __builtin_bit_cast(s16x4, __builtin_amdgcn_ds_read_tr16_b64_v4i16((__attribute__((address_space(3))) v4i16_t*)p)); }
 
-template <int DKC, class U>
+template <int DKC, class U, bool F6 = false>
 __device__ __forceinline__ void fast_unit(const U& u, char* shm, int tid) {
-  static_assert(DKC == 8 || DKC == 12, "q/k dim 64 or 96");
+  static_assert(DKC == 8 || DKC == 12, "q/k dim 64 or 96"); static_assert(!F6 || DKC == 8, "fp6 logits: q/k dim 64");
   asm volatile("" : "+v"(tid));
   constexpr int ND0 = DKC / 2;
   const int lane = tid & 63, r32 = lane & 31, hi = lane >> 5; const int wid = __builtin_amdgcn_readfirstlane(tid >> 6);
@@ -712,24 +725,33 @@
   const unsigned voffKB = (unsigned)(lane * 32 + 8 * (wid & 3)) * 2u;
   const unsigned voffV = (unsigned)((16 * (wid & 3) + (lane >> 2)) * u.vpitch + (wid >> 2) * 32 + (lane & 3) * 8) * 2u;
   const unsigned kdstA = lds0 + LDS_K + wid * 1024, kdstB = lds0 + LDS_K + (8 + (wid & 3)) * 1024, vdst = lds0 + LDS_V + wid * 1024;
-#define AF_DMA_KA(t, ks) do { const long R_ = u.trow(t); glds16(voffKA, (const char*)u.kbase + R_ * (2 * u.kpitch), (unsigned)__builtin_amdgcn_readfirstlane(kdstA + (ks))); } while (0)
+  const int pc6 = wid % 3; const unsigned voffK6 = (unsigned)(lane * 16), kdst6 = lds0 + LDS_K + pc6 * 1024;
+#define AF_DMA_KA(t, ks) do { const long R_ = u.trow(t); if constexpr (F6) glds16(voffK6, u.k6base + (R_ >> 6) * 30720 + pc6 * 1024, (unsigned)__builtin_amdgcn_readfirstlane(kdst6 + (ks))); \
+    else glds16(voffKA, (const char*)u.kbase + R_ * (2 * u.kpitch), (unsigned)__builtin_amdgcn_readfirstlane(kdstA + (ks))); } while (0)
 #define AF_DMA_KB(t, ks) do { if constexpr (DKC == 12) { const long R_ = u.trow(t); glds16(voffKB, (const char*)u.krbase + R_ * 64, (unsigned)__builtin_amdgcn_readfirstlane(kdstB + (ks))); } } while (0)
 #define AF_DMA_K(t, ks) do { AF_DMA_KA(t, ks); AF_DMA_KB(t, ks); } while (0)
 #define AF_DMA_V(t, vs) do { const long R_ = u.trow(t); glds16(voffV, (const char*)u.vbase + R_ * (2 * u.vpitch), (unsigned)__builtin_amdgcn_readfirstlane(vdst + (vs))); } while (0)
 #define AF_WAITN(NSTEPS_K, NV) do { if constexpr (DKC == 12) { if ((NSTEPS_K) == 2 && (NV) == 1) AF_WAIT_BAR(5); else if ((NSTEPS_K) == 1 && (NV) == 1) AF_WAIT_BAR(3); else if ((NV) == 1) AF_WAIT_BAR(1); else AF_WAIT_BAR(0); } \
     else { if ((NSTEPS_K) == 2 && (NV) == 1) AF_WAIT_BAR(3); else if ((NSTEPS_K) == 1 && (NV) == 1) AF_WAIT_BAR(2); else if ((NV) == 1) AF_WAIT_BAR(1); else AF_WAIT_BAR(0); } } while (0)
   const lds_cptr shm3 = (lds_cptr)shm; const lds_cptr kp0 = shm3 + LDS_K + hi * 1024 + r32 * 16;
+  const lds_cptr kp8 = shm3 + LDS_K + 2048 + hi * 512 + r32 * 8;
   const lds_cptr vp0 = shm3 + LDS_V + ((lane >> 4) & 1) * 32 + (lane & 3) * 8 + (4 * hi + ((lane & 15) >> 2)) * 64;
-  bf16x8 qr[ND0];
-#pragma unroll
-  for (int d0 = 0; d0 < ND0; ++d0) qr[d0] = *reinterpret_cast<const bf16x8*>(u.qptr(wid, r32, d0, hi));
+  bf16x8 qr[ND0]; i32x8 qn;
+  if constexpr (F6) { const bf16* qa = u.qptr(wid, r32, 0, 0) + 32 * hi;
+    qn = to_fp6(*reinterpret_cast<const u32x4*>(qa), *reinterpret_cast<const u32x4*>(qa + 8), *reinterpret_cast<const u32x4*>(qa + 16), *reinterpret_cast<const u32x4*>(qa + 24)); }
+  else {
+#pragma unroll
+    for (int d0 = 0; d0 < ND0; ++d0) qr[d0] = *reinterpret_cast<const bf16x8*>(u.qptr(wid, r32, d0, hi)); }
   AF_DMA_K(0, 0); AF_DMA_V(0, 0); AF_DMA_K(1, KSLOT); AF_DMA_K(2, 2 * KSLOT);
   float l_reg = 0.f; f32x16 o[2]; o[0] = f32x16{}; o[1] = f32x16{};
-  f32x16 pA0, pA1, pB0, pB1; bf16x8 kf[DKC];
+  f32x16 pA0, pA1, pB0, pB1; bf16x8 kf[DKC]; i32x8 kn0, kn1;
+#define AF_MX6(a, b, c) __builtin_amdgcn_mfma_scale_f32_32x32x64_f8f6f4(a, b, c, 2, 2, 0, 0x7b7b7b7b, 0, 0x7f7f7f7f)
   int s_prev = 0, s_cur = 0, s_next = 1;
 #define AF_ROT() do { s_prev = s_cur; s_cur = s_next; s_next = (s_next == 2) ? 0 : s_next + 1; } while (0)
   AF_WAITN(2, 1);
   { const char* kb = shm + LDS_K + hi * 1024 + r32 * 16; pA0 = f32x16{}; pA1 = f32x16{};
+    if constexpr (F6) { pA0 = AF_MX6(ld6(kp0, kp8), qn, pA0); pA1 = AF_MX6(ld6(kp0 + 512, kp8 + 256), qn, pA1); }
+    else
 #pragma unroll
     for (int d0 = 0; d0 < ND0; ++d0) { const bf16x8 b0 = *reinterpret_cast<const bf16x8*>(kb + d0 * 2048), b1 = *reinterpret_cast<const bf16x8*>(kb + d0 * 2048 + 512);
       pA0 = __builtin_amdgcn_mfma_f32_32x32x16_bf16(b0, qr[d0], pA0, 0, 0, 0); pA1 = __builtin_amdgcn_mfma_f32_32x32x16_bf16(b1, qr[d0], pA1, 0, 0, 0); }
@@ -739,8 +761,10 @@
   AF_WAIT_BAR(0);
   AF_DMA_K(3, 0); AF_DMA_V(1, VSLOT);
   AF_ROT();
-#pragma unroll
-  for (int j = 0; j < ND0; ++j) kload2(kf, kp0 + s_cur * KSLOT, j);
+  if constexpr (F6) { kn0 = ld6(kp0 + s_cur * KSLOT, kp8 + s_cur * KSLOT); kn1 = ld6(kp0 + s_cur * KSLOT + 512, kp8 + s_cur * KSLOT + 256); }
+  else {
+#pragma unroll
+    for (int j = 0; j < ND0; ++j) kload2(kf, kp0 + s_cur * KSLOT, j); }
   AF_WAITN(1, 1);
   s16x4 vlo[8], vhi[8]; u32x4 pw0, pw1, pw2, pw3;
 #define AF_PKW(P, B) cvtpk_s(P[B], P[B + 1])
@@ -754,7 +778,8 @@
 #define AF_GA3(MF, A0, A1, A2, W0, W1, PW) do { MF; sacc += A0; sacc += A1; sacc += A2; AF_PIN(sacc); W0; W1; AF_PIN(PW); AF_SBAR(); } while (0)
 #define AF_GA2(MF, A0, A1, W0, PW) do { MF; sacc += A0; sacc += A1; AF_PIN(sacc); W0; AF_PIN(PW); AF_SBAR(); } while (0)
 #define AF_GB(MF, X, B) do { MF; X[B] = AF_EX(X[B]); X[B + 1] = AF_EX(X[B + 1]); X[B + 2] = AF_EX(X[B + 2]); X[B + 3] = AF_EX(X[B + 3]); AF_PIN(X); AF_SBAR(); } while (0)
-#define AF_KRD(G, j) do { if ((j) < ND0) { if (G) { kload2(kf, kp0 + s_next * KSLOT, (j) < ND0 ? (j) : 0); AF_SBAR(); } } } while (0)
+#define AF_KRD(G, j) do { if constexpr (F6) { if ((j) < 2) { if (G) { if ((j) == 0) kn0 = ld6(kp0 + s_next * KSLOT, kp8 + s_next * KSLOT); else kn1 = ld6(kp0 + s_next * KSLOT + 512, kp8 + s_next * KSLOT + 256); AF_SBAR(); } } } \
+    else if ((j) < ND0) { if (G) { kload2(kf, kp0 + s_next * KSLOT, (j) < ND0 ? (j) : 0); AF_SBAR(); } } } while (0)
   const f32x16 zero16 = f32x16{};
 #define AF_PHASE_A12(C0, C1, P0, P1, t, GK, GV) do { \
     AF_VRD(0); float sacc = (P0[0] + P0[1]); \
@@ -786,9 +811,20 @@
     AF_VRD(7); AF_GA4(C1 = AF_MF(kf[7], qr[3], C1),     P1[14], P1[15], 0.f, 0.f,         pw3[2] = AF_PKW(P1, 12), pw3[3] = AF_PKW(P1, 14), pw3); \
     l_reg += sacc; \
     if (GK) { AF_DMA_KA((t) + 3, s_cur * KSLOT); } if (GV) { AF_DMA_V((t) + 1, s_next * VSLOT); } } while (0)
+#define AF_A4(P, B) do { sacc += P[B]; sacc += P[B + 1]; sacc += P[B + 2]; sacc += P[B + 3]; } while (0)
+#define AF_PHASE_A6(C0, C1, P0, P1, t, GK, GV) do { \
+    AF_VRD(0); AF_VRD(4); float sacc = (P0[0] + P0[1]); \
+    { C0 = AF_MX6(kn0, qn, zero16); sacc += P0[2]; sacc += P0[3]; AF_A4(P0, 4); AF_A4(P0, 8); AF_A4(P0, 12); AF_PIN(sacc); \
+      pw0[0] = AF_PKW(P0, 0); pw0[1] = AF_PKW(P0, 2); pw0[2] = AF_PKW(P0, 4); pw0[3] = AF_PKW(P0, 6); AF_PIN(pw0); pw1[0] = AF_PKW(P0, 8); pw1[1] = AF_PKW(P0, 10); pw1[2] = AF_PKW(P0, 12); pw1[3] = AF_PKW(P0, 14); AF_PIN(pw1); AF_SBAR(); } \
+    AF_VRD(1); AF_VRD(5); AF_VRD(2); AF_VRD(6); \
+    { C1 = AF_MX6(kn1, qn, zero16); AF_A4(P1, 0); AF_A4(P1, 4); AF_A4(P1, 8); AF_A4(P1, 12); AF_PIN(sacc); \
+      pw2[0] = AF_PKW(P1, 0); pw2[1] = AF_PKW(P1, 2); pw2[2] = AF_PKW(P1, 4); pw2[3] = AF_PKW(P1, 6); AF_PIN(pw2); pw3[0] = AF_PKW(P1, 8); pw3[1] = AF_PKW(P1, 10); pw3[2] = AF_PKW(P1, 12); pw3[3] = AF_PKW(P1, 14); AF_PIN(pw3); AF_SBAR(); } \
+    AF_VRD(3); AF_VRD(7); \
+    l_reg += sacc; \
+    if (GK) { AF_DMA_KA((t) + 3, s_cur * KSLOT); } if (GV) { AF_DMA_V((t) + 1, s_next * VSLOT); } } while (0)
 #define AF_STEP(C0, C1, P0, P1, t, GK, GV, GL) do { AF_SBAR(); \
     const lds_cptr vp_ = vp0 + s_prev * VSLOT; \
-    if constexpr (DKC == 12) AF_PHASE_A12(C0, C1, P0, P1, t, GK, GV); else AF_PHASE_A8(C0, C1, P0, P1, t, GK, GV); \
+    if constexpr (F6) AF_PHASE_A6(C0, C1, P0, P1, t, GK, GV); else if constexpr (DKC == 12) AF_PHASE_A12(C0, C1, P0, P1, t, GK, GV); else AF_PHASE_A8(C0, C1, P0, P1, t, GK, GV); \
     if constexpr (U::HAS_MASK) u.mask(C0, C1, (t), wid, r32, hi); \
     AF_SBAR(); \
     AF_GB(o[0] = AF_MF(AF_PAF(0), AF_VFR(0), o[0]), C0, 0);  AF_KRD(GL, 0); \
@@ -860,6 +896,9 @@
 #undef AF_KRD
 #undef AF_PHASE_A12
 #undef AF_PHASE_A8
+#undef AF_PHASE_A6
+#undef AF_A4
+#undef AF_MX6
 #undef AF_STEP
 }
 
@@ -868,7 +907,7 @@
 __device__ __forceinline__ int clampi(int v, int lo, int hi_) { return v < lo ? lo : (v > hi_ ? hi_ : v); }
 struct FDense {
   static constexpr bool HAS_MASK = false;
-  const bf16* Q; const bf16* kbase; const bf16* vbase; const bf16* krbase; bf16* O; int b, h, qb; static constexpr int kpitch = 2048, vpitch = 2048;
+  const bf16* Q; const bf16* kbase; const bf16* vbase; const bf16* krbase; bf16* O; int b, h, qb; static constexpr int kpitch = 2048, vpitch = 2048; const char* k6base = nullptr;
   __device__ __forceinline__ void init(const bf16* Q_, const bf16* KV, const bf16* KR, bf16* O_, int b_, int h_, int qb_) { Q = Q_; kbase = KV + 64 * h_; vbase = KV + 1024 + 64 * h_; krbase = KR; O = O_; b = b_; h = h_; qb = qb_; }
   __device__ __forceinline__ int nt() const { return 132; }
   __device__ __forceinline__ long trow(int t) const { return t < 4 ? (long)(ROWS_LAT + 256 * b + 64 * t) : (long)(8192 * b + 64 * (t - 4)); }
@@ -880,8 +919,8 @@
 };
 struct FWin {
   static constexpr bool HAS_MASK = true; static constexpr int kpitch = 2304, vpitch = 2304;
-  const bf16* QKV; const bf16* kbase; const bf16* vbase; const bf16* krbase; bf16* O; const float* sinkp; int b, n, g, hh, i0, cnt;
-  __device__ __forceinline__ void init(const bf16* QKV_, bf16* O_, const float* sk, int b_, int n_, int g_, int hh_) { QKV = QKV_; O = O_; sinkp = sk; b = b_; n = n_; g = g_; hh = hh_; krbase = nullptr;
+  const bf16* QKV; const bf16* kbase; const bf16* vbase; const bf16* krbase; bf16* O; const float* sinkp; int b, n, g, hh, i0, cnt; const char* k6base;
+  __device__ __forceinline__ void init(const bf16* QKV_, bf16* O_, const float* sk, int b_, int n_, int g_, int hh_, const char* K6E = nullptr) { QKV = QKV_; O = O_; sinkp = sk; b = b_; n = n_; g = g_; hh = hh_; krbase = nullptr; k6base = K6E + g_ * 3072;
     kbase = QKV_ + 512 + 64 * g_; vbase = QKV_ + 640 + 64 * g_; i0 = (n_ == 0) ? 2 : 0; cnt = (n_ == 0 || n_ == 63) ? 4 : 6; }
   __device__ __forceinline__ int nt() const { return 4 + cnt; }
   __device__ __forceinline__ int kpos0(int t) const { return 128 * (n - 1) + 64 * (i0 + t - 4); }
@@ -903,8 +942,8 @@
 };
 struct FNa {
   static constexpr bool HAS_MASK = true; static constexpr int kpitch = 2304, vpitch = 2304;
-  const bf16* QKV; const bf16* kbase; const bf16* vbase; const bf16* krbase; bf16* O; const float* rpbl; int b, h, R4, krlo, nloc;
-  __device__ __forceinline__ void init(const bf16* QKV_, bf16* O_, const float* rpbl_, int b_, int h_, int R4_) { QKV = QKV_; O = O_; rpbl = rpbl_; b = b_; h = h_; R4 = R4_; krbase = nullptr;
+  const bf16* QKV; const bf16* kbase; const bf16* vbase; const bf16* krbase; bf16* O; const float* rpbl; int b, h, R4, krlo, nloc; const char* k6base;
+  __device__ __forceinline__ void init(const bf16* QKV_, bf16* O_, const float* rpbl_, int b_, int h_, int R4_, const char* K6E = nullptr) { QKV = QKV_; O = O_; rpbl = rpbl_; b = b_; h = h_; R4 = R4_; krbase = nullptr; k6base = K6E + (2 + h_) * 3072;
     kbase = QKV_ + 1280 + 64 * h_; vbase = QKV_ + 1792 + 64 * h_; krlo = clampi(4 * R4_ - 4, 0, 120); nloc = clampi(4 * R4_ - 1, 0, 120) + 7 - krlo + 1; }
   __device__ __forceinline__ int nt() const { return (4 + nloc + 1) & ~1; }
   __device__ __forceinline__ long trow(int t) const { return (t < 4 || t >= 4 + nloc) ? (long)(ROWS_LAT + 256 * b + 64 * (t & 3)) : (long)(8192 * b + 64 * (krlo + t - 4)); }
@@ -940,8 +979,8 @@
 };
 struct FCtx {
   static constexpr bool HAS_MASK = false; static constexpr int kpitch = 2304, vpitch = 2304;
-  const bf16* QKV; const bf16* kbase; const bf16* vbase; const bf16* krbase; bf16* O; const float* sinkp; int b, hx, qcol, ocol;
-  __device__ __forceinline__ void init(const bf16* QKV_, bf16* O_, const float* sk, int b_, int hx_) { QKV = QKV_; O = O_; sinkp = sk; b = b_; hx = hx_; krbase = nullptr;
+  const bf16* QKV; const bf16* kbase; const bf16* vbase; const bf16* krbase; bf16* O; const float* sinkp; int b, hx, qcol, ocol; const char* k6base;
+  __device__ __forceinline__ void init(const bf16* QKV_, bf16* O_, const float* sk, int b_, int hx_, const char* K6E = nullptr) { QKV = QKV_; O = O_; sinkp = sk; b = b_; hx = hx_; krbase = nullptr; k6base = K6E + (hx_ < 8 ? (hx_ >> 2) : 2 + (hx_ - 8)) * 3072;
     if (hx_ < 8) { qcol = 64 * hx_; kbase = QKV_ + 512 + 64 * (hx_ >> 2); vbase = QKV_ + 640 + 64 * (hx_ >> 2); ocol = 64 * hx_; }
     else { const int h = hx_ - 8; qcol = 768 + 64 * h; kbase = QKV_ + 1280 + 64 * h; vbase = QKV_ + 1792 + 64 * h; ocol = 512 + 64 * h; } }
   __device__ __forceinline__ int nt() const { return 4; }
@@ -977,6 +1016,7 @@
 constexpr size_t WS_XN = WS_AR, WS_H = WS_AR + 33 * MiB;
 constexpr size_t WS_QKV = WS_AR + 33 * MiB, WS_O0 = WS_AR + 108 * MiB;
 constexpr size_t WS_CQKV = WS_AR + 33 * MiB, WS_CQN = WS_AR + 58 * MiB, WS_CKVN = WS_AR + 71 * MiB, WS_KR = WS_AR + 80 * MiB, WS_Q1 = WS_AR + 82 * MiB, WS_KV1 = WS_AR + 130 * MiB, WS_O1 = WS_AR;
+constexpr size_t WS_K6E = WS_AR + 150 * MiB;
 constexpr size_t WS_K6N = WS_AR + 34 * MiB, WS_K6R = WS_AR + 48 * MiB;
 constexpr size_t WS_PART5 = WS_AR + 33 * MiB;
 constexpr size_t WS_XR = WS_AR + 166 * MiB;
@@ -1163,6 +1203,12 @@
         for (int o_ = 1; o_ < 64; o_ <<= 1) { a = fmaxf(a, shx(a, o_, i)); b_ = fmaxf(b_, shx(b_, o_, i)); c_ = fmaxf(c_, shx(c_, o_, i)); d_ = fmaxf(d_, shx(d_, o_, i)); }
         const float bound = (64.f * a * b_ + 32.f * c_ * d_) * (0.10206207261596575f * 1.4426950408889634f);
         if (i == 0) hp[448] = (bound < 64.f && fmaxf(fmaxf(a, b_), fmaxf(c_, d_)) < 3.f) ? 1.f : 0.f;
+        { float a2 = fabsf(ARG(12)[i]), b2 = fabsf(ARG(13)[i]), c2 = fabsf(ARG(15)[i]), d2 = fabsf(ARG(16)[i]), e2 = 0.f, f2 = fabsf(ARG(14)[i & 7]);
+          for (int j = i; j < 8 * 465; j += 64) e2 = fmaxf(e2, fabsf(ARG(17)[j]));
+#pragma unroll
+          for (int o_ = 1; o_ < 64; o_ <<= 1) { a2 = fmaxf(a2, shx(a2, o_, i)); b2 = fmaxf(b2, shx(b2, o_, i)); c2 = fmaxf(c2, shx(c2, o_, i)); d2 = fmaxf(d2, shx(d2, o_, i)); e2 = fmaxf(e2, shx(e2, o_, i)); f2 = fmaxf(f2, shx(f2, o_, i)); }
+          const float bound0 = fmaxf(fmaxf(8.f * a2 * b2, 8.f * c2 * d2 + e2), f2) * 1.4426950408889634f;
+          if (i == 0) hp[449] = (bound0 < 64.f && fmaxf(fmaxf(a2, b2), fmaxf(c2, d2)) < 3.f) ? 1.f : 0.f; }
     }
     if (F.bx == 2 % F.G) {
         GAS v4u* z = (GAS v4u*)((bf16*)(F.ws + WS_WIN) + (size_t)672 * DM);
@@ -1412,13 +1458,8 @@
 __device__ __forceinline__ void attn0_phase(Frame& F) {
     att::lchar* lds = (att::lchar*)(F.lds + RING_OFF);
     const att::bf16* QKV = (const att::bf16*)(F.ws + WS_QKV); att::bf16* O = (att::bf16*)(F.ws + WS_O0);
-    bool fast;
-    { float a = fabsf(ARG(12)[F.lane]), b_ = fabsf(ARG(13)[F.lane]), c_ = fabsf(ARG(15)[F.lane]), d_ = fabsf(ARG(16)[F.lane]), e_ = 0.f, f_ = fabsf(ARG(14)[F.lane & 7]);
-      for (int i = F.lane; i < 8 * 465; i += 64) e_ = fmaxf(e_, fabsf(ARG(17)[i]));
-#pragma unroll
-      for (int o_ = 1; o_ < 64; o_ <<= 1) { a = fmaxf(a, shx(a, o_, F.lane)); b_ = fmaxf(b_, shx(b_, o_, F.lane)); c_ = fmaxf(c_, shx(c_, o_, F.lane)); d_ = fmaxf(d_, shx(d_, o_, F.lane)); e_ = fmaxf(e_, shx(e_, o_, F.lane)); f_ = fmaxf(f_, shx(f_, o_, F.lane)); }
-      const float bound = fmaxf(fmaxf(8.f * a * b_, 8.f * c_ * d_ + e_), f_) * att::LOG2E;
-      fast = __builtin_amdgcn_readfirstlane(bound < 64.f ? 1 : 0) != 0; }
+    const bool fast = __builtin_amdgcn_readfirstlane(__builtin_bit_cast(int, ((const float*)(F.ws + WS_HPAR))[449])) != 0;
+    const char* K6E = (const char*)(F.ws + WS_K6E);
     char* shm = (char*)(F.lds + RING_OFF);
     for (int ui = F.vcu; ui < 1056; ui += F.G) {
         if (ui < 512) {
@@ -1428,8 +1469,8 @@
                 float* rl = (float*)(shm + attf::LDS_RPB);
                 for (int i = F.tid; i < 465; i += NWAVES * 64) rl[i] = rpb[i] * att::LOG2E;
                 __syncthreads();
-                attf::FNa fu; fu.init((const attf::bf16*)QKV, (attf::bf16*)O, rl, b, h, R4);
-                attf::fast_unit<8, attf::FNa>(fu, shm, F.tid);
+                attf::FNa fu; fu.init((const attf::bf16*)QKV, (attf::bf16*)O, rl, b, h, R4, K6E);
+                attf::fast_unit<8, attf::FNa, true>(fu, shm, F.tid);
             } else {
                 att::UNa u; u.QKV = QKV; u.O = O; u.rpbl = (const LAS float*)(lds + att::L_RPB); u.b = b; u.h = h; u.R4 = R4; u.init();
                 for (int i = F.tid; i < 465; i += NWAVES * 64) ((LAS float*)(lds + att::L_RPB))[i] = rpb[i] * att::LOG2E;
@@ -1437,11 +1478,11 @@
             }
         } else if (ui < 1024) {
             const int v = ui - 512;
-            if (fast) { attf::FWin fu; fu.init((const attf::bf16*)QKV, (attf::bf16*)O, ARG(14), v >> 8, (v >> 2) & 63, (v >> 1) & 1, v & 1); attf::fast_unit<8, attf::FWin>(fu, shm, F.tid); }
+            if (fast) { attf::FWin fu; fu.init((const attf::bf16*)QKV, (attf::bf16*)O, ARG(14), v >> 8, (v >> 2) & 63, (v >> 1) & 1, v & 1, K6E); attf::fast_unit<8, attf::FWin, true>(fu, shm, F.tid); }
             else { att::UWin u; u.QKV = QKV; u.O = O; u.sinkp = ARG(14); u.b = v >> 8; u.n = (v >> 2) & 63; u.g = (v >> 1) & 1; u.hh = v & 1; u.init(); att::unit<8, att::UWin>(u, lds, F.tid); }
         } else {
             const int v = ui - 1024;
-            if (fast) { attf::FCtx fu; fu.init((const attf::bf16*)QKV, (attf::bf16*)O, ARG(14), v >> 4, v & 15); attf::fast_unit<8, attf::FCtx>(fu, shm, F.tid); }
+            if (fast) { attf::FCtx fu; fu.init((const attf::bf16*)QKV, (attf::bf16*)O, ARG(14), v >> 4, v & 15, K6E); attf::fast_unit<8, attf::FCtx, true>(fu, shm, F.tid); }
             else { att::UCtx u; u.QKV = QKV; u.O = O; u.sinkp = ARG(14); u.b = v >> 4; u.hx = v & 15; u.init(); att::unit<8, att::UCtx>(u, lds, F.tid); }
         }
     }
@@ -1491,7 +1532,7 @@
         switch (ph) {
         case 0: if (!((PHASE_MASK >> 0) & 1)) break; p0_prologue(F); break;
         case 1: if (!((PHASE_MASK >> 1) & 1)) break; norm_phase(F, ARG(0), ARG(2), MR, ARG(6), 0, 0, true); break;
-        case 2: if (!((PHASE_MASK >> 2) & 1)) break; gk = 1; g = pg8::Gemm{(const bf16*)(F.ws + WS_XN), (const bf16*)(F.ws + WS_WQKV), MR, NQKV, DM}; ea = pg8::EpiAny{3, (const float*)(F.ws + WS_HPAR), (void*)(F.ws + WS_QKV), nullptr, (const float*)(F.ws + WS_ROPE), NQKV, 0}; break;
+        case 2: if (!((PHASE_MASK >> 2) & 1)) break; gk = 1; g = pg8::Gemm{(const bf16*)(F.ws + WS_XN), (const bf16*)(F.ws + WS_WQKV), MR, NQKV, DM}; ea = pg8::EpiAny{3, (const float*)(F.ws + WS_HPAR), (void*)(F.ws + WS_QKV), (float*)(F.ws + WS_K6E), (const float*)(F.ws + WS_ROPE), NQKV, 0}; break;
         case 4: if (!((PHASE_MASK >> 4) & 1)) break; attn0_phase(F); break;
         case 5: if (!((PHASE_MASK >> 5) & 1)) break; gk = 2; g = pg8::Gemm{(const bf16*)(F.ws + WS_O0), (const bf16*)(F.ws + WS_WO0), ML, DM, DM}; xrows = MC; xS = 2; ea = pg8::EpiAny{2, ARG(0), (void*)F.out, (float*)(F.ws + WS_PART5), mod + 2048, 0, 2}; break;
         case 6: if (!((PHASE_MASK >> 6) & 1)) break; norm_phase(F, F.out, ctxres, MR, ARG(7), 0, 1, false, (const float*)(F.ws + WS_PART5), 4, true); break;
```

Measured after the change: 1.616 ms. About the same (-1.0%).
